# Optimization experiments

Measured on AMD Instinct MI355X. Metric: run time of the kernel, lower is better.

Reference implementation:

```python
"""Two-layer hybrid decoder trunk (causal).

Layer 0 (even): RMSNorm -> one combined input projection whose columns are partitioned
between a GLA (gated linear attention, chunked) head group and a chunked gMLP spatial
gating head group -> concat -> one output projection -> residual; then RMSNorm ->
squared-ReLU MLP -> residual.
Layer 1 (odd): RMSNorm -> one combined input projection partitioned between an RWKV-7
time-mixing head group and a Conformer convolution-module channel group -> concat -> one
output projection -> residual; then RMSNorm -> squared-ReLU MLP -> residual.
Final RMSNorm.

Input  x: (BATCH, SEQ, D_MODEL) float32.  Output: (BATCH, SEQ, D_MODEL).
"""
import jax, jax.numpy as jnp
from jax import lax
import numpy as np

D_MODEL = 1024
BATCH = 4
SEQ = 8192
DEPTH = 2

RMS_EPS = 1e-6
LN_EPS = 1e-5
N_EVEN = (DEPTH + 1) // 2
N_ODD = DEPTH // 2

GLA_WIDTH = D_MODEL // 2
GLA_HEADS = 4
GLA_DK = GLA_WIDTH // 2 // GLA_HEADS
GLA_DV = GLA_WIDTH // GLA_HEADS
GLA_KEY = GLA_HEADS * GLA_DK
GLA_GATE_RANK = 16
GLA_TAU = 16.0
GLA_CHUNK = 64
SGU_WIDTH = D_MODEL - GLA_WIDTH
SGU_GROUPS = 4
SGU_GROUP_DIM = SGU_WIDTH // SGU_GROUPS
SGU_CHUNK = 128
EVEN_SPLITS = (GLA_KEY, GLA_KEY, GLA_WIDTH, GLA_WIDTH, GLA_GATE_RANK, SGU_WIDTH, SGU_WIDTH)
EVEN_IN = sum(EVEN_SPLITS)

RWKV_WIDTH = D_MODEL // 2
RWKV_HEAD = 64
RWKV_HEADS = RWKV_WIDTH // RWKV_HEAD
RWKV_DECAY_RANK = 32
RWKV_AAA_RANK = 32
RWKV_GATE_RANK = 96
RWKV_GN_EPS = 64e-5
RWKV_SPLITS = (RWKV_WIDTH, RWKV_WIDTH, RWKV_WIDTH, RWKV_DECAY_RANK, RWKV_AAA_RANK, RWKV_GATE_RANK)
RWKV_IN = sum(RWKV_SPLITS)
CONV_WIDTH = D_MODEL - RWKV_WIDTH
CONV_KERNEL = 31
ODD_IN = RWKV_IN + 2 * CONV_WIDTH

D_FF = 4 * D_MODEL


def _split(h, sizes):
    idx = [int(i) for i in np.cumsum(sizes)[:-1]]
    return jnp.split(h, idx, axis=-1)


def _rmsnorm(x, g):
    xf = x.astype(jnp.float32)
    y = xf * lax.rsqrt(jnp.mean(xf * xf, axis=-1, keepdims=True) + RMS_EPS)
    return (y * g.astype(jnp.float32)).astype(x.dtype)


def _layernorm(x, g, b, eps):
    mu = jnp.mean(x, axis=-1, keepdims=True)
    var = jnp.mean(jnp.square(x - mu), axis=-1, keepdims=True)
    return (x - mu) * lax.rsqrt(var + eps) * g.astype(jnp.float32) + b.astype(jnp.float32)


def _token_shift(x):
    return jnp.pad(x[:, :-1], ((0, 0), (1, 0), (0, 0)))


def _gla(q, k, v, g, alpha_lr, w_alpha2, b_alpha, gn_gain):
    """Chunked gated linear attention. S_t = diag(a_t) S_{t-1} + k_t^T v_t, o_t = q_t S_t."""
    B, T, _ = q.shape
    N = T // GLA_CHUNK
    log_a = jax.nn.log_sigmoid(alpha_lr @ w_alpha2.astype(jnp.float32) + b_alpha.astype(jnp.float32)) / GLA_TAU

    def heads(t, d):
        return t.reshape(B, N, GLA_CHUNK, GLA_HEADS, d).transpose(0, 3, 1, 2, 4)

    qh = heads(q, GLA_DK) * (GLA_DK ** -0.5)
    kh = heads(k, GLA_DK)
    vh = heads(v, GLA_DV)
    b = jnp.cumsum(heads(log_a, GLA_DK), axis=3)
    b_last = b[:, :, :, -1:, :]
    q_dec = qh * jnp.exp(b)
    k_dec = kh * jnp.exp(-b)
    k_state = kh * jnp.exp(b_last - b)
    mask = jnp.tril(jnp.ones((GLA_CHUNK, GLA_CHUNK), dtype=bool))
    att = jnp.where(mask, jnp.einsum('bhncd,bhnsd->bhncs', q_dec, k_dec), 0.0)
    o_intra = jnp.einsum('bhncs,bhnsv->bhncv', att, vh)

    def step(S, inp):
        qd, ks, vv, dl = inp
        o = jnp.einsum('bhcd,bhdv->bhcv', qd, S)
        S = S * dl[..., None] + jnp.einsum('bhcd,bhcv->bhdv', ks, vv)
        return S, o

    xs = (jnp.moveaxis(q_dec, 2, 0), jnp.moveaxis(k_state, 2, 0), jnp.moveaxis(vh, 2, 0),
          jnp.moveaxis(jnp.exp(b_last[:, :, :, 0, :]), 2, 0))
    S0 = jnp.zeros((B, GLA_HEADS, GLA_DK, GLA_DV), jnp.float32)
    _, o_inter = lax.scan(step, S0, xs)
    o = o_intra + jnp.moveaxis(o_inter, 0, 2)
    o = o * lax.rsqrt(jnp.mean(o * o, axis=-1, keepdims=True) + RMS_EPS)
    o = o.transpose(0, 2, 3, 1, 4).reshape(B, T, GLA_WIDTH) * gn_gain.astype(jnp.float32)
    return o * jax.nn.silu(g)


def _sgu(u, sv, ln_g, ln_b, w_s, b_s):
    """Chunked causal spatial gating unit: u * (W_s norm(v) + b) within 128-position chunks."""
    B, T, _ = u.shape
    N = T // SGU_CHUNK
    u = jax.nn.gelu(u)
    sv = _layernorm(jax.nn.gelu(sv), ln_g, ln_b, LN_EPS)
    vh = sv.reshape(B, N, SGU_CHUNK, SGU_GROUPS, SGU_GROUP_DIM)
    mask = jnp.tril(jnp.ones((SGU_CHUNK, SGU_CHUNK), dtype=bool))
    w = jnp.where(mask[None], w_s.astype(jnp.float32), 0.0)
    s = jnp.einsum('gts,bnsgc->bntgc', w, vh) + b_s.astype(jnp.float32).T[:, :, None]
    return u * s.reshape(B, T, SGU_WIDTH)


def _rwkv7_scan(r, w, k, v, kk, a):
    """S_t = S_{t-1}(diag(w_t) - kk_t^T (kk_t*a_t)) + v_t^T k_t ; y_t = S_t r_t. Inputs (B,T,H,N)."""
    B, T, H, N = r.shape

    def step(S, inp):
        r_t, w_t, k_t, v_t, kk_t, a_t = inp
        sa = -jnp.einsum('bhvk,bhk->bhv', S, kk_t)
        S = (S * w_t[:, :, None, :] + sa[..., None] * (kk_t * a_t)[:, :, None, :]
             + v_t[..., None] * k_t[:, :, None, :])
        return S, jnp.einsum('bhvk,bhk->bhv', S, r_t)

    xs = tuple(jnp.moveaxis(t, 1, 0) for t in (r, w, k, v, kk, a))
    _, y = lax.scan(step, jnp.zeros((B, H, N, N), jnp.float32), xs)
    return jnp.moveaxis(y, 0, 1)


def _rwkv7(h, mu, w0, w2, a0, a2, g2, k_k, k_a, r_k, gn_g, gn_b):
    B, T, _ = h.shape
    f32 = jnp.float32
    h = h + (_token_shift(h) - h) * mu.astype(f32)
    r, k, v, xw, xa, xg = _split(h, RWKV_SPLITS)
    wlog = -jax.nn.softplus(-(w0.astype(f32) + jnp.tanh(xw) @ w2.astype(f32))) - 0.5
    decay = jnp.exp(-jnp.exp(wlog))
    a = jax.nn.sigmoid(a0.astype(f32) + xa @ a2.astype(f32))
    g = jax.nn.sigmoid(xg) @ g2.astype(f32)
    hd = lambda t: t.reshape(B, T, RWKV_HEADS, RWKV_HEAD)
    kk = hd(k * k_k.astype(f32))
    kk = kk / jnp.maximum(jnp.sqrt(jnp.sum(kk * kk, axis=-1, keepdims=True)), 1e-12)
    k = k * (1.0 + (a - 1.0) * k_a.astype(f32))
    rh, kh, vh = hd(r), hd(k), hd(v)
    y = _rwkv7_scan(rh, hd(decay), kh, vh, kk, hd(a))
    mu_y = jnp.mean(y, axis=-1, keepdims=True)
    var_y = jnp.mean(jnp.square(y - mu_y), axis=-1, keepdims=True)
    y = ((y - mu_y) * lax.rsqrt(var_y + RWKV_GN_EPS)).reshape(B, T, RWKV_WIDTH)
    y = y * gn_g.astype(f32) + gn_b.astype(f32)
    bonus = jnp.sum(rh * kh * r_k.astype(f32), axis=-1, keepdims=True) * vh
    y = y + bonus.reshape(B, T, RWKV_WIDTH)
    return y * g


def _conformer_conv(h, conv_w, conv_b, ln_g, ln_b):
    """GLU -> causal depthwise conv (width 31) -> LayerNorm over channels -> swish."""
    a, gate = _split(h, (CONV_WIDTH, CONV_WIDTH))
    z = a * jax.nn.sigmoid(gate)
    z = jnp.pad(z, ((0, 0), (CONV_KERNEL - 1, 0), (0, 0)))
    y = lax.conv_general_dilated(z, conv_w.astype(jnp.float32)[:, None, :], window_strides=(1,),
                                 padding='VALID', dimension_numbers=('NWC', 'WIO', 'NWC'),
                                 feature_group_count=CONV_WIDTH)
    y = y + conv_b.astype(jnp.float32)
    return jax.nn.silu(_layernorm(y, ln_g, ln_b, LN_EPS))


def setup_inputs(seed: int = 0) -> dict:
    key = jax.random.key(seed)
    keys = jax.random.split(key, 40)
    f32 = jnp.float32
    D = D_MODEL

    def nrm(i, shape, scale):
        return scale * jax.random.normal(keys[i], shape, f32)

    def gain(i, shape):
        return 1.0 + nrm(i, shape, 0.05)

    w0_ramp = jnp.linspace(-6.5, -1.5, RWKV_WIDTH, dtype=f32)
    return {
        "x": nrm(0, (BATCH, SEQ, D), 1.0),
        "norm_mix": gain(1, (DEPTH, D)),
        "norm_ffn": gain(2, (DEPTH, D)),
        "w_up": nrm(3, (DEPTH, D, D_FF), D ** -0.5),
        "w_down": nrm(4, (DEPTH, D_FF, D), D_FF ** -0.5),
        "norm_final": gain(5, (D,)),
        "even_w_in": nrm(6, (N_EVEN, D, EVEN_IN), D ** -0.5),
        "even_w_out": nrm(7, (N_EVEN, D, D), D ** -0.5),
        "gla_w_alpha2": nrm(8, (N_EVEN, GLA_GATE_RANK, GLA_KEY), GLA_GATE_RANK ** -0.5),
        "gla_b_alpha": nrm(9, (N_EVEN, GLA_KEY), 0.5),
        "gla_norm": gain(10, (N_EVEN, GLA_WIDTH)),
        "sgu_ln_g": gain(11, (N_EVEN, SGU_WIDTH)),
        "sgu_ln_b": nrm(12, (N_EVEN, SGU_WIDTH), 0.02),
        "sgu_w": nrm(13, (N_EVEN, SGU_GROUPS, SGU_CHUNK, SGU_CHUNK), SGU_CHUNK ** -0.5),
        "sgu_b": gain(14, (N_EVEN, SGU_GROUPS, SGU_CHUNK)),
        "odd_w_in": nrm(15, (N_ODD, D, ODD_IN), D ** -0.5),
        "odd_w_out": nrm(16, (N_ODD, D, D), D ** -0.5),
        "rwkv_mu": jax.random.uniform(keys[17], (N_ODD, RWKV_IN), f32),
        "rwkv_w0": w0_ramp[None, :] + nrm(18, (N_ODD, RWKV_WIDTH), 0.1),
        "rwkv_w2": nrm(19, (N_ODD, RWKV_DECAY_RANK, RWKV_WIDTH), 0.5 * RWKV_DECAY_RANK ** -0.5),
        "rwkv_a0": nrm(20, (N_ODD, RWKV_WIDTH), 0.1),
        "rwkv_a2": nrm(21, (N_ODD, RWKV_AAA_RANK, RWKV_WIDTH), RWKV_AAA_RANK ** -0.5),
        "rwkv_g2": nrm(22, (N_ODD, RWKV_GATE_RANK, RWKV_WIDTH), RWKV_GATE_RANK ** -0.5),
        "rwkv_k_k": 0.85 + nrm(23, (N_ODD, RWKV_WIDTH), 0.05),
        "rwkv_k_a": gain(24, (N_ODD, RWKV_WIDTH)),
        "rwkv_r_k": nrm(25, (N_ODD, RWKV_HEADS, RWKV_HEAD), 0.1),
        "rwkv_gn_g": gain(26, (N_ODD, RWKV_WIDTH)),
        "rwkv_gn_b": nrm(27, (N_ODD, RWKV_WIDTH), 0.02),
        "conv_w": nrm(28, (N_ODD, CONV_KERNEL, CONV_WIDTH), CONV_KERNEL ** -0.5),
        "conv_b": nrm(29, (N_ODD, CONV_WIDTH), 0.02),
        "conv_ln_g": gain(30, (N_ODD, CONV_WIDTH)),
        "conv_ln_b": nrm(31, (N_ODD, CONV_WIDTH), 0.02),
    }


def reference(x, norm_mix, norm_ffn, w_up, w_down, norm_final, even_w_in, even_w_out,
              gla_w_alpha2, gla_b_alpha, gla_norm, sgu_ln_g, sgu_ln_b, sgu_w, sgu_b,
              odd_w_in, odd_w_out, rwkv_mu, rwkv_w0, rwkv_w2, rwkv_a0, rwkv_a2, rwkv_g2,
              rwkv_k_k, rwkv_k_a, rwkv_r_k, rwkv_gn_g, rwkv_gn_b, conv_w, conv_b,
              conv_ln_g, conv_ln_b):
    for layer in range(DEPTH):
        j = layer // 2
        h = _rmsnorm(x, norm_mix[layer])
        if layer % 2 == 0:
            p = (h @ even_w_in[j]).astype(jnp.float32)
            q, k, v, g, alr, u, sv = _split(p, EVEN_SPLITS)
            o_a = _gla(q, k, v, g, alr, gla_w_alpha2[j], gla_b_alpha[j], gla_norm[j])
            o_b = _sgu(u, sv, sgu_ln_g[j], sgu_ln_b[j], sgu_w[j], sgu_b[j])
            m = jnp.concatenate([o_a, o_b], axis=-1).astype(x.dtype)
            x = x + m @ even_w_out[j]
        else:
            p = (h @ odd_w_in[j]).astype(jnp.float32)
            o_c = _rwkv7(p[..., :RWKV_IN], rwkv_mu[j], rwkv_w0[j], rwkv_w2[j], rwkv_a0[j],
                         rwkv_a2[j], rwkv_g2[j], rwkv_k_k[j], rwkv_k_a[j], rwkv_r_k[j],
                         rwkv_gn_g[j], rwkv_gn_b[j])
            o_d = _conformer_conv(p[..., RWKV_IN:], conv_w[j], conv_b[j], conv_ln_g[j], conv_ln_b[j])
            m = jnp.concatenate([o_c, o_d], axis=-1).astype(x.dtype)
            x = x + m @ odd_w_out[j]
        f = jnp.square(jax.nn.relu(_rmsnorm(x, norm_ffn[layer]) @ w_up[layer]))
        x = x + f @ w_down[layer]
    return _rmsnorm(x, norm_final)
```

## Files before the change

### kernel.hip

```cpp
#include <hip/hip_runtime.h>
#include <hip/hip_cooperative_groups.h>
#include <cstdio>
#include <cstdint>
#include <type_traits>
namespace cg = cooperative_groups;

#ifndef ONE_LAUNCH
#define ONE_LAUNCH 1
#endif
#ifndef REP_STAGE
#define REP_STAGE 0
#endif
#ifndef REP_SGU
#define REP_SGU 1
#endif
#ifndef REP_GLAA
#define REP_GLAA 1
#endif
#ifndef REP_CONV
#define REP_CONV 1
#endif
#ifndef REP_PREP
#define REP_PREP 1
#endif
#ifndef REPEAT_PH
#define REPEAT_PH 0
#endif

#ifndef PH_MASK
#define PH_MASK 0xFFFF
#endif
#define PHK(b) (((PH_MASK) >> (b)) & 1)
#define LAS __attribute__((address_space(3)))
typedef unsigned short bf16_t;
typedef short bf16x8 __attribute__((ext_vector_type(8)));
typedef float f32x4 __attribute__((ext_vector_type(4)));
typedef float f32x2 __attribute__((ext_vector_type(2)));
typedef float f32x16 __attribute__((ext_vector_type(16)));
typedef unsigned u32x4 __attribute__((ext_vector_type(4)));
typedef unsigned u32x2 __attribute__((ext_vector_type(2)));
typedef LAS float lfloat;

constexpr int BATCH = 4, SEQ = 8192, D = 1024, FF = 4096;
constexpr int M = BATCH * SEQ;
constexpr int NP = 2816;
constexpr float RMS_EPS = 1e-6f, LN_EPS = 1e-5f, GN_EPS = 64e-5f;
constexpr int EC_Q = 0, EC_K = 256, EC_V = 512, EC_G = 1024, EC_U = 1536, EC_SV = 2048, EC_Z = 2560;
constexpr int OC_R = 0, OC_K = 512, OC_V = 1024, OC_CA = 1536, OC_CG = 2048, OC_XW = 2560, OC_XA = 2592, OC_XG = 2624;

constexpr size_t MiB = 1u << 20;
constexpr size_t WS_WIN0 = 2 * MiB, WS_WOUT0 = 8 * MiB, WS_WUP0 = 10 * MiB, WS_WDN0 = 18 * MiB;
constexpr size_t WS_WIN1 = 26 * MiB, WS_WOUT1 = 32 * MiB, WS_WUP1 = 34 * MiB, WS_WDN1 = 42 * MiB;
constexpr size_t WS_CTL = 0;
constexpr size_t WS_TAB = 1 * MiB;
constexpr size_t TAB_W2T = 0, TAB_A2T = 65536, TAB_G2T = 131072, TAB_CWT = 327680, TAB_GA2T = 393216, TAB_W2TB = 409600, TAB_A2TB = 442368, TAB_G2TB = 475136, TAB_SGUW = 589824;
constexpr size_t WS_SSP = 50 * MiB;
constexpr size_t WS_XN = 52 * MiB;
constexpr size_t WS_X = 436 * MiB;
constexpr size_t WS_MIX = 116 * MiB;
constexpr size_t WS_P = 180 * MiB;
constexpr size_t WS_H = 180 * MiB;
constexpr size_t WS_FREE = 436 * MiB;
constexpr size_t WS_END = 512 * MiB;
constexpr size_t WS_GLA_ST = WS_XN;
constexpr size_t WS_GLA_DL = 500 * MiB;
constexpr size_t WS_GLA_GD = WS_GLA_DL + 512 * 1024;
constexpr size_t WS_GLA_GL = WS_XN + 32 * MiB;
constexpr size_t WS_R_GP = WS_XN, WS_R_RP = WS_XN + 32 * MiB;
constexpr size_t WS_R_HADD = 356 * MiB, WS_R_Y0 = 388 * MiB;
constexpr size_t OUT_R_Y = 0, OUT_R_GC = 32 * MiB, OUT_R_BVF = 34 * MiB;
static_assert(WS_P + (size_t)M * NP * 2 <= WS_R_HADD, "P vs rwkv scratch");
static_assert(WS_R_Y0 + 32 * MiB <= WS_X && WS_X + 64 * MiB <= WS_GLA_DL && WS_GLA_DL + MiB <= WS_END, "ws map");

constexpr int NWAVES = 8, NTHREADS = 512;
constexpr int LDS_BYTES = 147456;

__device__ __forceinline__ float bf2f(unsigned v) { return __uint_as_float(v << 16); }
__device__ __forceinline__ unsigned f2bf(float f) { unsigned u = __float_as_uint(f); return (u + 0x7fffu + ((u >> 16) & 1u)) >> 16; }
__device__ __forceinline__ unsigned pk2(float lo, float hi) { return f2bf(lo) | (f2bf(hi) << 16); }
__device__ __forceinline__ float sigmoidf_(float x) { return 1.0f / (1.0f + __expf(-x)); }
__device__ __forceinline__ float fsigmoid(float x) { return __builtin_amdgcn_rcpf(1.0f + __expf(-x)); }
__device__ __forceinline__ float ftanh(float x) { return 1.0f - 2.0f * __builtin_amdgcn_rcpf(1.0f + __expf(2.0f * x)); }
__device__ __forceinline__ float silu_fast(float x) { return x * fsigmoid(x); }
__device__ __forceinline__ float siluf_(float x) { return x * sigmoidf_(x); }
__device__ __forceinline__ float geluf_(float x) { const float u = 1.5957691216057308f * (x + 0.044715f * x * x * x); return x * sigmoidf_(u); }
__device__ __forceinline__ float logsigmoidf_(float z) { return fminf(z, 0.f) - __logf(1.0f + __expf(-fabsf(z))); }
__device__ __forceinline__ float wave_sum(float v) {
#pragma unroll
    for (int o = 1; o < 64; o <<= 1) v += __shfl_xor(v, o);
    return v;
}
__device__ __forceinline__ void unpack8(const u32x4 w, float* f) {
    f[0] = bf2f(w.x & 0xffffu); f[1] = __uint_as_float(w.x & 0xffff0000u);
    f[2] = bf2f(w.y & 0xffffu); f[3] = __uint_as_float(w.y & 0xffff0000u);
    f[4] = bf2f(w.z & 0xffffu); f[5] = __uint_as_float(w.z & 0xffff0000u);
    f[6] = bf2f(w.w & 0xffffu); f[7] = __uint_as_float(w.w & 0xffff0000u);
}
__device__ __forceinline__ float ldbf(const bf16_t* p) { return bf2f((unsigned)*p); }

namespace pg8 {
#define PG8_LAS __attribute__((address_space(3)))
constexpr int BM = 256, BK = 64, HALF = 128, HTB = HALF * BK * 2, STAGE_BYTES = 8 * HTB, NXCD = 8, WGM = 8;
__host__ __device__ __forceinline__ int lds_byte(int r, int c) { const int st = (r >> 4) * 2 + (c >> 5), rr = r & 15, cc = c & 31, ob = rr * 64 + cc * 2; return st * 1024 + (ob ^ (((ob >> 9) & 1) << 5)); }
__host__ __device__ __forceinline__ void stage_rc(int b, int& R, int& C) { const int st = b / 1024, sb = b % 1024, swz = sb ^ (((sb >> 9) & 1) << 5); R = (st >> 1) * 16 + swz / 64; C = (st & 1) * 32 + (swz % 64) / 2; }
__host__ __device__ __forceinline__ int perm32(int rho) { const int n = rho >> 4, i = rho & 15; return 8 * (i >> 2) + 4 * n + (i & 3); }

struct Unit { int pm, pn; };
struct Gemm { const bf16_t* A; const bf16_t* Bt; int M, N, K; };
struct StaticOrder {
    int nM, nN, nwg, G, c;
    __host__ __device__ void init(int M_, int N_, int G_, int c_) { nM = M_ / BM; nN = N_ / BM; nwg = nM * nN; G = G_; c = c_; }
    __host__ __device__ bool next(int i, Unit& u) const {
        const long L = (long)i * G + c; if (L >= nwg) return false;
        int wgid = (int)L; { const int q = nwg / NXCD, r = nwg % NXCD, xcd = wgid % NXCD, off = wgid / NXCD; wgid = (xcd < r ? xcd * (q + 1) : r * (q + 1) + (xcd - r) * q) + off; }
        const int nig = WGM * nN, gid = wgid / nig, fm = gid * WGM, gsz = (nM - fm) < WGM ? (nM - fm) : WGM;
        u.pm = fm + ((wgid % nig) % gsz); u.pn = (wgid % nig) / gsz; return true;
    }
    __device__ __forceinline__ void a_ready(const Unit&) const {}
    __device__ __forceinline__ void done(const Unit&) const {}
};
typedef float f32x2_t_ __attribute__((ext_vector_type(2))); typedef __bf16 bf16x2_t_ __attribute__((ext_vector_type(2)));
__device__ __forceinline__ unsigned cvt_pk_bf16(float lo, float hi) { const f32x2_t_ v = {lo, hi}; const bf16x2_t_ b = __builtin_convertvector(v, bf16x2_t_); return __builtin_bit_cast(unsigned, b); }

__device__ __forceinline__ float row_rstd(const float* ssp, int r) {
    const f32x4* p = (const f32x4*)(ssp + (size_t)r * 16);
    const f32x4 a = p[0], b = p[1], c = p[2], d = p[3];
    const float s = ((a[0] + a[1]) + (a[2] + a[3])) + ((b[0] + b[1]) + (b[2] + b[3])) + ((c[0] + c[1]) + (c[2] + c[3])) + ((d[0] + d[1]) + (d[2] + d[3]));
    return 1.0f / sqrtf(s * (1.0f / 1024.0f) + RMS_EPS);
}
struct RstdState { float rs[2][4]; };
__device__ __forceinline__ void rstd_issue(const float* ssp, int row0, int fq, f32x4 (&raw)[2][4]) {
#pragma unroll
    for (int ai = 0; ai < 2; ++ai)
#pragma unroll
        for (int m = 0; m < 4; ++m) raw[ai][m] = *(const f32x4*)(ssp + (size_t)(row0 + ai * HALF + m * 16) * 16 + fq * 4);
}
__device__ __forceinline__ void rstd_finish(const f32x4 (&raw)[2][4], RstdState& st) {
#pragma unroll
    for (int ai = 0; ai < 2; ++ai)
#pragma unroll
        for (int m = 0; m < 4; ++m) { float s = (raw[ai][m][0] + raw[ai][m][1]) + (raw[ai][m][2] + raw[ai][m][3]);
            s += __shfl_xor(s, 16); s += __shfl_xor(s, 32);
            st.rs[ai][m] = __builtin_amdgcn_rsqf(s * (1.0f / 1024.0f) + RMS_EPS); }
}
template <int ACT> struct EpiProj {
    static constexpr bool PERM = true, AFTER_DRAIN = false;
    typedef RstdState State;
    bf16_t* O; int ldc; const float* ssp;
    __device__ __forceinline__ void init(State& st, const Unit& u, int wr, int fr, int fq) const {
        f32x4 raw[2][4]; rstd_issue(ssp, u.pm * BM + wr * 64 + fr, fq, raw); rstd_finish(raw, st);
    }
    __device__ __forceinline__ void operator()(const f32x4 (&acc)[2][2][4][2], State& st, const Unit& u, const Unit& un, bool has_next, int wr, int wc, int fr, int fq) const {
        const int row0 = u.pm * BM + wr * 64 + fr, col0 = u.pn * BM + wc * 32 + 8 * fq;
        f32x4 raw[2][4];
        if (has_next) rstd_issue(ssp, un.pm * BM + wr * 64 + fr, fq, raw);
#pragma unroll
        for (int ai = 0; ai < 2; ++ai)
#pragma unroll
            for (int m = 0; m < 4; ++m) { bf16_t* rowp = O + (size_t)(row0 + ai * HALF + m * 16) * ldc + col0; const float sc = st.rs[ai][m];
#pragma unroll
                for (int bj = 0; bj < 2; ++bj) { f32x4 v0 = acc[ai][bj][m][0] * sc, v1 = acc[ai][bj][m][1] * sc;
                    if (ACT == 1) {
#pragma unroll
                        for (int e = 0; e < 4; ++e) { const float a = fmaxf(v0[e], 0.f), b = fmaxf(v1[e], 0.f); v0[e] = a * a; v1[e] = b * b; } }
                    u32x4 w; w.x = cvt_pk_bf16(v0[0], v0[1]); w.y = cvt_pk_bf16(v0[2], v0[3]); w.z = cvt_pk_bf16(v1[0], v1[1]); w.w = cvt_pk_bf16(v1[2], v1[3]);
                    *(u32x4*)(rowp + bj * HALF) = w; } }
        if (has_next) rstd_finish(raw, st);
    }
};
template <bool BASE_F32> struct EpiRes {
    static constexpr bool PERM = true, AFTER_DRAIN = false;
    struct State {};
    const float* basef; bf16_t* X; float* ssp;
    __device__ __forceinline__ void init(State&, const Unit&, int, int, int) const {}
    __device__ __forceinline__ void operator()(const f32x4 (&acc)[2][2][4][2], State&, const Unit& u, const Unit&, bool, int wr, int wc, int fr, int fq) const {
        const int row0 = u.pm * BM + wr * 64 + fr, col0 = u.pn * BM + wc * 32 + 8 * fq;
#pragma unroll
        for (int ai = 0; ai < 2; ++ai) {
            f32x4 bf_[4][2][2]; u32x4 bb_[4][2];
#pragma unroll
            for (int m = 0; m < 4; ++m) { const size_t off = (size_t)(row0 + ai * HALF + m * 16) * D + col0;
#pragma unroll
                for (int bj = 0; bj < 2; ++bj) { if (BASE_F32) { bf_[m][bj][0] = *(const f32x4*)(basef + off + bj * HALF); bf_[m][bj][1] = *(const f32x4*)(basef + off + bj * HALF + 4); } else bb_[m][bj] = *(const u32x4*)(X + off + bj * HALF); } }
#pragma unroll
            for (int m = 0; m < 4; ++m) { const int r = row0 + ai * HALF + m * 16; const size_t off = (size_t)r * D + col0; float ss = 0.f;
#pragma unroll
                for (int bj = 0; bj < 2; ++bj) { f32x4 b0, b1;
                    if (BASE_F32) { b0 = bf_[m][bj][0]; b1 = bf_[m][bj][1]; }
                    else { const u32x4 bw = bb_[m][bj];
                        b0 = (f32x4){bf2f(bw.x & 0xffffu), __uint_as_float(bw.x & 0xffff0000u), bf2f(bw.y & 0xffffu), __uint_as_float(bw.y & 0xffff0000u)};
                        b1 = (f32x4){bf2f(bw.z & 0xffffu), __uint_as_float(bw.z & 0xffff0000u), bf2f(bw.w & 0xffffu), __uint_as_float(bw.w & 0xffff0000u)}; }
                    const f32x4 v0 = b0 + acc[ai][bj][m][0], v1 = b1 + acc[ai][bj][m][1];
                    ss += ((v0[0] * v0[0] + v0[1] * v0[1]) + (v0[2] * v0[2] + v0[3] * v0[3])) + ((v1[0] * v1[0] + v1[1] * v1[1]) + (v1[2] * v1[2] + v1[3] * v1[3]));
                    u32x4 w; w.x = cvt_pk_bf16(v0[0], v0[1]); w.y = cvt_pk_bf16(v0[2], v0[3]); w.z = cvt_pk_bf16(v1[0], v1[1]); w.w = cvt_pk_bf16(v1[2], v1[3]);
                    *(u32x4*)(X + off + bj * HALF) = w; }
                ss += __shfl_xor(ss, 16); ss += __shfl_xor(ss, 32);
                if (fq == 0) ssp[(size_t)r * 16 + u.pn * 4 + wc] = ss; }
        }
    }
};

template <class Epi, class Sched, bool ALIGN_EPI = false, bool SP2 = false>
__device__ __forceinline__ void gemm_phase(PG8_LAS unsigned char* lds, const int tid, const Gemm g, const Sched& S, const Epi& E) {
    const int wid = __builtin_amdgcn_readfirstlane(tid >> 6), lane = tid & 63, wr = wid >> 2, wc = wid & 3, fr = lane & 15, fq = lane >> 4;
    const int K = g.K, nt = K / BK;
    unsigned voffA[2], voffB[2];
#pragma unroll
    for (int i = 0; i < 2; ++i) { int R, C; stage_rc(tid * 16 + i * 8192, R, C); const int Rb = Epi::PERM ? ((R & ~31) + perm32(R & 31)) : R;
        voffA[i] = (unsigned)(R * K + C) * 2u; voffB[i] = (unsigned)(Rb * K + C) * 2u; }
    const size_t kstep = (size_t)(BK * 2);
    const size_t hstep = (size_t)HALF * K * 2;
    const size_t tstep = 2 * hstep;
    const unsigned ldsw = (unsigned)wid * 1024u;
    const int aoff = lds_byte(wr * 64 + fr, fq * 8), boff = lds_byte(wc * 32 + fr, fq * 8);
#define PG8_SA(b, h) (((b) * 2 + (h)) * HTB)
#define PG8_SB(b, h) ((4 + (b) * 2 + (h)) * HTB)
#define PG8_STAGE(bufoff, gbase, voff) do { _Pragma("unroll") for (int _i = 0; _i < 2; ++_i) \
        __builtin_amdgcn_global_load_lds((const unsigned*)((const char*)(gbase) + (voff)[_i]), (PG8_LAS unsigned*)(lds + (bufoff) + ldsw + _i * 8192), 16, 0, 0); } while (0)
#define PG8_LDA(dst, b, h) do { _Pragma("unroll") for (int m = 0; m < 4; ++m) _Pragma("unroll") for (int k = 0; k < 2; ++k) dst[m][k] = *(const PG8_LAS bf16x8*)(lds + PG8_SA(b, h) + aoff + m * 2048 + k * 1024); } while (0)
#define PG8_LDB(dst, b, h) do { _Pragma("unroll") for (int n = 0; n < 2; ++n) _Pragma("unroll") for (int k = 0; k < 2; ++k) dst[n][k] = *(const PG8_LAS bf16x8*)(lds + PG8_SB(b, h) + boff + n * 2048 + k * 1024); } while (0)
#define PG8_MMA(ai, bj, At, Bt) do { __builtin_amdgcn_s_setprio(1); _Pragma("unroll") for (int m = 0; m < 4; ++m) _Pragma("unroll") for (int n = 0; n < 2; ++n) _Pragma("unroll") for (int k = 0; k < 2; ++k) \
        acc[ai][bj][m][n] = __builtin_amdgcn_mfma_f32_16x16x32_bf16(Bt[n][k], At[m][k], acc[ai][bj][m][n], 0, 0, 0); __builtin_amdgcn_s_setprio(0); } while (0)
#define PG8_WAIT_V(n) asm volatile("s_waitcnt vmcnt(" #n ")" ::: "memory")
#define PG8_WAIT_L(n) asm volatile("s_waitcnt lgkmcnt(" #n ")" ::: "memory")
#define PG8_BAR __builtin_amdgcn_s_barrier()
#define PG8_SCHED __builtin_amdgcn_sched_barrier(0)
    Unit cur, nxt; int ui = 0;
    if (!S.next(0, cur)) return;
    f32x4 acc[2][2][4][2];
#pragma unroll
    for (int a = 0; a < 2; ++a)
#pragma unroll
        for (int b = 0; b < 2; ++b)
#pragma unroll
            for (int m = 0; m < 4; ++m)
#pragma unroll
                for (int n = 0; n < 2; ++n) acc[a][b][m][n] = (f32x4){0.f, 0.f, 0.f, 0.f};
    bf16x8 At[4][2], B0[2][2], B1[2][2];
    const char* cA = (const char*)g.A + (size_t)cur.pm * tstep; const char* cB = (const char*)g.Bt + (size_t)cur.pn * tstep;
    S.a_ready(cur);
    typename Epi::State est; E.init(est, cur, wr, fr, fq);
    if constexpr (SP2) {
        PG8_STAGE(PG8_SB(0, 0), cB, voffB); PG8_STAGE(PG8_SB(0, 1), cB + hstep, voffB); PG8_STAGE(PG8_SA(0, 0), cA, voffA); PG8_STAGE(PG8_SA(0, 1), cA + hstep, voffA);
        if (wr == 1) PG8_BAR;
        PG8_WAIT_V(2); PG8_BAR;
        PG8_STAGE(PG8_SB(1, 0), cB + kstep, voffB); PG8_STAGE(PG8_SA(1, 0), cA + kstep, voffA); PG8_STAGE(PG8_SB(1, 1), cB + hstep + kstep, voffB);
        PG8_WAIT_V(6); PG8_BAR;
    } else {
        PG8_STAGE(PG8_SB(0, 0), cB, voffB); PG8_STAGE(PG8_SA(0, 0), cA, voffA); PG8_STAGE(PG8_SB(0, 1), cB + hstep, voffB); PG8_STAGE(PG8_SA(0, 1), cA + hstep, voffA);
        if (wr == 1) PG8_BAR;
        PG8_WAIT_V(4); PG8_BAR;
        PG8_STAGE(PG8_SB(1, 0), cB + kstep, voffB); PG8_STAGE(PG8_SA(1, 0), cA + kstep, voffA); PG8_STAGE(PG8_SB(1, 1), cB + hstep + kstep, voffB);
        PG8_WAIT_V(6); PG8_BAR;
    }
    for (;;) {
        const bool has_next = S.next(ui + 1, nxt);
        const char* nA = has_next ? (const char*)g.A + (size_t)nxt.pm * tstep : cA; const char* nB = has_next ? (const char*)g.Bt + (size_t)nxt.pn * tstep : cB;
        for (int t = 0; t < nt; t += 2) {
            const bool last = (t == nt - 2);
            const char* a1 = cA + (size_t)(t + 1) * kstep;
            const char* a2 = last ? nA : cA + (size_t)(t + 2) * kstep; const char* b2 = last ? nB : cB + (size_t)(t + 2) * kstep;
            const char* a3 = a2 + kstep; const char* b3 = b2 + kstep;
            if (last && has_next) S.a_ready(nxt);
            if constexpr (SP2) {
            PG8_LDB(B0, 0, 0); PG8_LDB(B1, 0, 1); PG8_SCHED; PG8_LDA(At, 0, 0); PG8_STAGE(PG8_SA(1, 1), a1 + hstep, voffA);
            PG8_WAIT_V(8); PG8_WAIT_L(0); PG8_BAR; PG8_MMA(0, 0, At, B0); PG8_MMA(0, 1, At, B1); PG8_BAR; PG8_SCHED;
            PG8_LDA(At, 0, 1); PG8_STAGE(PG8_SB(0, 0), b2, voffB); PG8_STAGE(PG8_SB(0, 1), b2 + hstep, voffB); PG8_STAGE(PG8_SA(0, 0), a2, voffA);
            PG8_WAIT_V(8); PG8_WAIT_L(0); PG8_BAR; PG8_MMA(1, 0, At, B0); PG8_MMA(1, 1, At, B1); PG8_BAR; PG8_SCHED;
            PG8_LDB(B0, 1, 0); PG8_LDB(B1, 1, 1); PG8_SCHED; PG8_LDA(At, 1, 0); PG8_STAGE(PG8_SA(0, 1), a2 + hstep, voffA);
            PG8_WAIT_V(8); PG8_WAIT_L(0); PG8_BAR; PG8_MMA(0, 0, At, B0); PG8_MMA(0, 1, At, B1); PG8_BAR; PG8_SCHED;
            PG8_LDA(At, 1, 1); PG8_STAGE(PG8_SB(1, 0), b3, voffB); PG8_STAGE(PG8_SB(1, 1), b3 + hstep, voffB); PG8_STAGE(PG8_SA(1, 0), a3, voffA);
            PG8_WAIT_V(8); PG8_WAIT_L(0); PG8_BAR; PG8_MMA(1, 0, At, B0); PG8_MMA(1, 1, At, B1); PG8_BAR; PG8_SCHED;
            } else {
            PG8_LDB(B0, 0, 0); PG8_SCHED; PG8_LDA(At, 0, 0); PG8_STAGE(PG8_SA(1, 1), a1 + hstep, voffA);
            PG8_WAIT_L(8); PG8_BAR; PG8_WAIT_L(0); PG8_MMA(0, 0, At, B0); PG8_BAR; PG8_SCHED;
            PG8_LDB(B1, 0, 1); PG8_STAGE(PG8_SB(0, 0), b2, voffB);
            PG8_BAR; PG8_WAIT_L(0); PG8_MMA(0, 1, At, B1); PG8_BAR;
            PG8_LDA(At, 0, 1); PG8_STAGE(PG8_SA(0, 0), a2, voffA);
            PG8_BAR; PG8_WAIT_L(0); PG8_MMA(1, 0, At, B0); PG8_BAR; PG8_SCHED;
            PG8_STAGE(PG8_SB(0, 1), b2 + hstep, voffB);
            PG8_WAIT_V(6); PG8_BAR; PG8_MMA(1, 1, At, B1); PG8_BAR;
            PG8_LDB(B0, 1, 0); PG8_SCHED; PG8_LDA(At, 1, 0); PG8_STAGE(PG8_SA(0, 1), a2 + hstep, voffA);
            PG8_WAIT_L(8); PG8_BAR; PG8_WAIT_L(0); PG8_MMA(0, 0, At, B0); PG8_BAR; PG8_SCHED;
            PG8_LDB(B1, 1, 1); PG8_STAGE(PG8_SB(1, 0), b3, voffB);
            PG8_BAR; PG8_WAIT_L(0); PG8_MMA(0, 1, At, B1); PG8_BAR;
            PG8_LDA(At, 1, 1); PG8_STAGE(PG8_SA(1, 0), a3, voffA);
            PG8_BAR; PG8_WAIT_L(0); PG8_MMA(1, 0, At, B0); PG8_BAR; PG8_SCHED;
            PG8_STAGE(PG8_SB(1, 1), b3 + hstep, voffB);
            PG8_WAIT_V(6); PG8_BAR; PG8_MMA(1, 1, At, B1); PG8_BAR;
            }
        }
        if constexpr (ALIGN_EPI) { if (wr == 0) PG8_BAR; }
        if constexpr (!Epi::AFTER_DRAIN) { E(acc, est, cur, nxt, has_next, wr, wc, fr, fq); S.done(cur); }
        if (!has_next) break;
#pragma unroll
        for (int a = 0; a < 2; ++a)
#pragma unroll
            for (int b = 0; b < 2; ++b)
#pragma unroll
                for (int m = 0; m < 4; ++m)
#pragma unroll
                    for (int n = 0; n < 2; ++n) acc[a][b][m][n] = (f32x4){0.f, 0.f, 0.f, 0.f};
        cur = nxt; cA = nA; cB = nB; ++ui;
        if constexpr (ALIGN_EPI) { if (wr == 1) PG8_BAR; }
    }
    PG8_WAIT_V(0);
    if constexpr (!ALIGN_EPI) { if (wr == 0) PG8_BAR; }
    PG8_BAR;
#undef PG8_SA
#undef PG8_SB
#undef PG8_STAGE
#undef PG8_LDA
#undef PG8_LDB
#undef PG8_MMA
#undef PG8_WAIT_V
#undef PG8_WAIT_L
#undef PG8_BAR
#undef PG8_SCHED
}
}


#define XB_TMO      128
#define XB_XCNT(j)  (256  + 64 * (j))
#define XB_XSUB(j)  (1280 + 64 * (j))
#define XB_XGEN(j)  (2304 + 64 * (j))
#define XB_TOP      3328
#define XB_TOPGEN   3392
#define XCD_BAR_WORDS 3456
#define XB_SPIN_CAP (1u << 18)
__device__ __forceinline__ unsigned xb_ld(unsigned* p)              { return __hip_atomic_load(p, __ATOMIC_RELAXED, __HIP_MEMORY_SCOPE_AGENT); }
__device__ __forceinline__ unsigned xb_add(unsigned* p, unsigned v) { return __hip_atomic_fetch_add(p, v, __ATOMIC_RELAXED, __HIP_MEMORY_SCOPE_AGENT); }
__device__ __forceinline__ unsigned xb_xcc_id() { return (unsigned)__builtin_amdgcn_s_getreg((3 << 11) | 20) & 0xFu; }
#define XB_SPIN(cond, bar) do { unsigned _sp = 0; while (cond) { __builtin_amdgcn_s_sleep(1); \
    if ((++_sp & 255u) == 0u) { if (xb_ld(&(bar)[XB_TMO])) break; if (_sp > XB_SPIN_CAP) { atomicAdd(&(bar)[XB_TMO], 1u); break; } } } } while (0)
struct XcdBarrier { unsigned* bar; unsigned x; volatile LAS unsigned* st; };
__device__ __forceinline__ XcdBarrier xcd_barrier_post(unsigned* bar, volatile LAS unsigned* st) {
    XcdBarrier b; b.bar = bar; b.x = xb_xcc_id(); b.st = st;
    if (threadIdx.x == 0) (void)xb_add(&bar[XB_XCNT(b.x)], 1u);
    return b;
}
__device__ __forceinline__ void xcd_barrier_complete(unsigned* bar, unsigned x, unsigned& nloc, unsigned& nx) {
    const unsigned G = gridDim.x * gridDim.y * gridDim.z;
    unsigned sum, cnt, mine, sp = 0u;
    for (;;) {
        sum = 0u; cnt = 0u; mine = 0u;
#pragma unroll
        for (unsigned j = 0; j < 16; ++j) { const unsigned c = xb_ld(&bar[XB_XCNT(j)]); sum += c; cnt += (c > 0u) ? 1u : 0u; mine = (j == x) ? c : mine; }
        if (sum == G) break;
        __builtin_amdgcn_s_sleep(1);
        if ((++sp & 255u) == 0u) { if (xb_ld(&bar[XB_TMO])) break; if (sp > XB_SPIN_CAP) { atomicAdd(&bar[XB_TMO], 1u); break; } }
    }
    nloc = mine > 0u ? mine : 1u; nx = cnt > 0u ? cnt : 1u;
}
__device__ __forceinline__ void xcd_barrier(const XcdBarrier& b) {
    asm volatile("s_waitcnt vmcnt(0)" ::: "memory");
    __syncthreads();
    if (threadIdx.x == 0) {
        unsigned* bar = b.bar;
        __builtin_amdgcn_s_waitcnt(0);
        asm volatile("buffer_inv sc1" ::: "memory");
        unsigned nloc = b.st[0], nx = b.st[1];
        if (nloc == 0u) { xcd_barrier_complete(bar, b.x, nloc, nx); b.st[0] = nloc; b.st[1] = nx; }
        const unsigned old = xb_add(&bar[XB_XSUB(b.x)], 1u);
        const unsigned gen = old / nloc;
        if (old + 1u == (gen + 1u) * nloc) {
            __builtin_amdgcn_fence(__ATOMIC_RELEASE, "agent");
            asm volatile("s_waitcnt vmcnt(0)" ::: "memory");
            const unsigned og = xb_add(&bar[XB_TOP], 1u);
            const unsigned tg = og / nx;
            if (og + 1u == (tg + 1u) * nx) xb_add(&bar[XB_TOPGEN], 1u);
            else XB_SPIN(xb_ld(&bar[XB_TOPGEN]) == tg, bar);
            xb_add(&bar[XB_XGEN(b.x)], 1u);
            asm volatile("s_waitcnt vmcnt(0)" ::: "memory");
        } else {
            XB_SPIN(xb_ld(&bar[XB_XGEN(b.x)]) == gen, bar);
            asm volatile("s_waitcnt vmcnt(0)" ::: "memory");
        }
    }
    __syncthreads();
}

struct Args { const float* in[32]; float* out; unsigned char* ws; int ph_lo, ph_hi; };
enum { I_X = 0, I_NORM_MIX, I_NORM_FFN, I_W_UP, I_W_DOWN, I_NORM_FINAL, I_EVEN_W_IN, I_EVEN_W_OUT, I_GLA_W_ALPHA2, I_GLA_B_ALPHA, I_GLA_NORM,
       I_SGU_LN_G, I_SGU_LN_B, I_SGU_W, I_SGU_B, I_ODD_W_IN, I_ODD_W_OUT, I_RWKV_MU, I_RWKV_W0, I_RWKV_W2, I_RWKV_A0, I_RWKV_A2, I_RWKV_G2,
       I_RWKV_K_K, I_RWKV_K_A, I_RWKV_R_K, I_RWKV_GN_G, I_RWKV_GN_B, I_CONV_W, I_CONV_B, I_CONV_LN_G, I_CONV_LN_B };

struct Ctx { LAS unsigned char* lds; int tid, lane, wave, bid, nblk; };
__device__ __forceinline__ Ctx mk_ctx(LAS unsigned char* lds) { Ctx C; C.lds = lds; int t = threadIdx.x, b = blockIdx.x, g = gridDim.x; asm volatile("" : "+v"(t), "+s"(b), "+s"(g));
    C.tid = t; C.lane = t & 63; C.wave = __builtin_amdgcn_readfirstlane(t >> 6); C.bid = b; C.nblk = g; return C; }
typedef __attribute__((address_space(4))) const Args CArgs;
__device__ __forceinline__ CArgs* get_args() { CArgs* p = (CArgs*)__builtin_amdgcn_kernarg_segment_ptr(); asm volatile("" : "+s"(p)); return p; }

template <int MODE> __device__ __forceinline__ int colmap(int n) {
    if (MODE == 0) return n;
    if (MODE == 1) return n < 1536 ? n : (n < 2560 ? n + 16 : -2);
    return n < 1536 ? n : (n < 2560 ? n + 160 : (n < 2720 ? n - 1024 : -1));
}
template <int MODE> __device__ __forceinline__ void p0_transpose_item(const float* W, const float* gain, int K, int Nsrc, int Ndst, bf16_t* WT, LAS float* scr, int item, int lane) {
    const int nblk = Ndst / 32, kb = item / nblk, nb = item % nblk, k0 = 64 * kb, n0 = 32 * nb;
    const int src = colmap<MODE>(n0 + (lane & 31));
    if (MODE == 1 && n0 >= 2560) return;
    float wv_[32];
#pragma unroll
    for (int i = 0; i < 32; ++i) { const int kk = 2 * i + (lane >> 5); wv_[i] = src >= 0 ? W[(size_t)(k0 + kk) * Nsrc + src] : 0.f; }
    if (gain) {
#pragma unroll
        for (int i = 0; i < 32; ++i) wv_[i] *= gain[k0 + 2 * i + (lane >> 5)]; }
#pragma unroll
    for (int i = 0; i < 32; ++i) scr[(2 * i + (lane >> 5)) * 33 + (lane & 31)] = wv_[i];
    asm volatile("s_waitcnt lgkmcnt(0)" ::: "memory");
    const int c = lane & 7;
#pragma unroll
    for (int j = 0; j < 4; ++j) { const int n = (lane >> 3) + 8 * j; const LAS float* s = scr + (8 * c) * 33 + n;
        u32x4 o; o.x = pk2(s[0 * 33], s[1 * 33]); o.y = pk2(s[2 * 33], s[3 * 33]); o.z = pk2(s[4 * 33], s[5 * 33]); o.w = pk2(s[6 * 33], s[7 * 33]);
        *(u32x4*)(WT + (size_t)(n0 + n) * K + k0 + 8 * c) = o; }
    asm volatile("s_waitcnt lgkmcnt(0)" ::: "memory");
}
constexpr int I_IN = (D / 64) * (NP / 32), I_OUT = (D / 64) * (D / 32), I_UP = (D / 64) * (FF / 32), I_DN = (FF / 64) * (D / 32);
constexpr int PER_LAYER = I_IN + I_OUT + I_UP + I_DN;
__device__ __forceinline__ void p0_weights(const Ctx& C, CArgs& a, int lo, int hi, int gw, int NGW) {
    LAS float* scr = (LAS float*)(C.lds + C.wave * 16384);
    unsigned char* ws = a.ws;
    for (int it = lo + gw; it < hi; it += NGW) {
        const int layer = it / PER_LAYER; int r = it % PER_LAYER;
        if (r < I_IN) { if (layer == 0) p0_transpose_item<1>(a.in[I_EVEN_W_IN], a.in[I_NORM_MIX], D, 2576, NP, (bf16_t*)(ws + WS_WIN0), scr, r, C.lane);
                        else p0_transpose_item<2>(a.in[I_ODD_W_IN], a.in[I_NORM_MIX] + D, D, 2720, NP, (bf16_t*)(ws + WS_WIN1), scr, r, C.lane); continue; } r -= I_IN;
        if (r < I_OUT) { p0_transpose_item<0>(layer == 0 ? a.in[I_EVEN_W_OUT] : a.in[I_ODD_W_OUT], nullptr, D, D, D, (bf16_t*)(ws + (layer == 0 ? WS_WOUT0 : WS_WOUT1)), scr, r, C.lane); continue; } r -= I_OUT;
        if (r < I_UP) { p0_transpose_item<0>(a.in[I_W_UP] + (size_t)layer * D * FF, a.in[I_NORM_FFN] + layer * D, D, FF, FF, (bf16_t*)(ws + (layer == 0 ? WS_WUP0 : WS_WUP1)), scr, r, C.lane); continue; } r -= I_UP;
        p0_transpose_item<0>(a.in[I_W_DOWN] + (size_t)layer * FF * D, nullptr, FF, D, D, (bf16_t*)(ws + (layer == 0 ? WS_WDN0 : WS_WDN1)), scr, r, C.lane);
    }
}
__device__ __forceinline__ void p0_prologue(const Ctx& C, CArgs& a) {
    const int gw = C.bid * NWAVES + C.wave, NGW = C.nblk * NWAVES;
    unsigned char* ws = a.ws;
    p0_weights(C, a, 0, I_IN, gw, NGW);
    { const int gt = C.bid * NTHREADS + C.tid, NGT = C.nblk * NTHREADS; float* tab = (float*)(ws + WS_TAB);
      for (int i = gt; i < 512 * 32; i += NGT) { const int c = i >> 5, j = i & 31; tab[TAB_W2T / 4 + i] = a.in[I_RWKV_W2][j * 512 + c]; tab[TAB_A2T / 4 + i] = a.in[I_RWKV_A2][j * 512 + c];
          ((bf16_t*)(ws + WS_TAB + TAB_W2TB))[i] = (bf16_t)f2bf(a.in[I_RWKV_W2][j * 512 + c]); ((bf16_t*)(ws + WS_TAB + TAB_A2TB))[i] = (bf16_t)f2bf(a.in[I_RWKV_A2][j * 512 + c]);
          tab[TAB_CWT / 4 + i] = j < 31 ? a.in[I_CONV_W][j * 512 + c] : 0.f; }
      for (int i = gt; i < 512 * 96; i += NGT) { const int c = i / 96, j = i % 96; tab[TAB_G2T / 4 + i] = a.in[I_RWKV_G2][j * 512 + c]; ((bf16_t*)(ws + WS_TAB + TAB_G2TB))[i] = (bf16_t)f2bf(a.in[I_RWKV_G2][j * 512 + c]); }
      for (int i = gt; i < 256 * 128; i += NGT) { const int n = i >> 7, k8 = i & 127; float wa[16];
#pragma unroll
          for (int j = 0; j < 16; ++j) wa[j] = a.in[I_GLA_W_ALPHA2][j * 256 + n];
          unsigned o[4];
#pragma unroll
          for (int e = 0; e < 8; ++e) { const int k = 8 * k8 + e; const f32x4* wr = (const f32x4*)(a.in[I_EVEN_W_IN] + (size_t)k * 2576 + 1536); float acc = 0.f;
#pragma unroll
              for (int j4 = 0; j4 < 4; ++j4) { const f32x4 v = wr[j4]; acc += v[0] * wa[4 * j4] + v[1] * wa[4 * j4 + 1] + v[2] * wa[4 * j4 + 2] + v[3] * wa[4 * j4 + 3]; }
              acc *= a.in[I_NORM_MIX][k];
              if (e & 1) o[e >> 1] |= f2bf(acc) << 16; else o[e >> 1] = f2bf(acc); }
          *(u32x4*)((bf16_t*)(ws + WS_WIN0) + (size_t)(2560 + n) * D + 8 * k8) = (u32x4){o[0], o[1], o[2], o[3]}; }
      for (int i = gt; i < 4 * 128 * 128; i += NGT) { const int t = (i >> 7) & 127, sx = i & 127; ((bf16_t*)(ws + WS_TAB + TAB_SGUW))[i] = (bf16_t)f2bf(sx <= t ? a.in[I_SGU_W][i] : 0.f); } }
    const float* x = a.in[I_X]; bf16_t* X = (bf16_t*)(ws + WS_X); float* SSP = (float*)(ws + WS_SSP);
    for (int m = gw; m < M; m += 2 * NGW) {
        const int m2 = m + NGW; const bool has2 = m2 < M;
        const f32x4* xr = (const f32x4*)(x + (size_t)m * D) + C.lane; const f32x4* xr2 = (const f32x4*)(x + (size_t)(has2 ? m2 : m) * D) + C.lane; f32x4 v[4], v2[4]; float s = 0.f, s2 = 0.f;
#pragma unroll
        for (int j = 0; j < 4; ++j) { v[j] = xr[64 * j]; v2[j] = xr2[64 * j]; }
#pragma unroll
        for (int j = 0; j < 4; ++j) { s += (v[j][0] * v[j][0] + v[j][1] * v[j][1]) + (v[j][2] * v[j][2] + v[j][3] * v[j][3]); s2 += (v2[j][0] * v2[j][0] + v2[j][1] * v2[j][1]) + (v2[j][2] * v2[j][2] + v2[j][3] * v2[j][3]); }
        s = wave_sum(s); s2 = wave_sum(s2);
        u32x2* o8 = (u32x2*)(X + (size_t)m * D) + C.lane;
#pragma unroll
        for (int j = 0; j < 4; ++j) { u32x2 w; w.x = pk2(v[j][0], v[j][1]); w.y = pk2(v[j][2], v[j][3]); o8[64 * j] = w; }
        if (C.lane < 16) SSP[(size_t)m * 16 + C.lane] = (C.lane == 0) ? s : 0.f;
        if (has2) { u32x2* o82 = (u32x2*)(X + (size_t)m2 * D) + C.lane;
#pragma unroll
            for (int j = 0; j < 4; ++j) { u32x2 w; w.x = pk2(v2[j][0], v2[j][1]); w.y = pk2(v2[j][2], v2[j][3]); o82[64 * j] = w; }
            if (C.lane < 16) SSP[(size_t)m2 * 16 + C.lane] = (C.lane == 0) ? s2 : 0.f; }
    }
}

constexpr int RP = 72;
__device__ __forceinline__ bf16x8 ldfrag(LAS unsigned char* lds, int base, int row, int col) { return *(const LAS bf16x8*)(lds + base + (row * RP + col) * 2); }
__device__ __forceinline__ bf16x8 ldfrag2(LAS unsigned char* lds, int base, int pitch, int row, int c0, int c1) {
    const u32x2 lo = *(const LAS u32x2*)(lds + base + (row * pitch + c0) * 2), hi = *(const LAS u32x2*)(lds + base + (row * pitch + c1) * 2);
    const u32x4 w = (u32x4){lo.x, lo.y, hi.x, hi.y}; return __builtin_bit_cast(bf16x8, w);
}
__device__ __forceinline__ bf16x8 ldfrag_lo(LAS unsigned char* lds, int base, int pitch, int row, int c0) {
    const u32x2 lo = *(const LAS u32x2*)(lds + base + (row * pitch + c0) * 2); const u32x4 w = (u32x4){lo.x, lo.y, 0u, 0u}; return __builtin_bit_cast(bf16x8, w);
}
__device__ __forceinline__ bf16x8 mkfrag(const f32x4 lo, const f32x4 hi) { const u32x4 w = (u32x4){pg8::cvt_pk_bf16(lo[0], lo[1]), pg8::cvt_pk_bf16(lo[2], lo[3]), pg8::cvt_pk_bf16(hi[0], hi[1]), pg8::cvt_pk_bf16(hi[2], hi[3])}; return __builtin_bit_cast(bf16x8, w); }
__device__ __forceinline__ bf16x8 mkfrag_lo(const f32x4 lo) { const u32x4 w = (u32x4){pg8::cvt_pk_bf16(lo[0], lo[1]), pg8::cvt_pk_bf16(lo[2], lo[3]), 0u, 0u}; return __builtin_bit_cast(bf16x8, w); }
#define MFMA16(a, b, c) __builtin_amdgcn_mfma_f32_16x16x32_bf16((a), (b), (c), 0, 0, 0)
#define DPP_ADD(v, ctrl) (v) += __int_as_float(__builtin_amdgcn_mov_dpp(__float_as_int(v), (ctrl), 0xF, 0xF, true))
__device__ __forceinline__ float wave_sum_dpp(float v) {
    DPP_ADD(v, 0xB1); DPP_ADD(v, 0x4E); DPP_ADD(v, 0x141); DPP_ADD(v, 0x140);
    { auto p = __builtin_amdgcn_permlane16_swap(__float_as_uint(v), __float_as_uint(v), false, false); v = __uint_as_float(p[0]) + __uint_as_float(p[1]); }
    { auto p = __builtin_amdgcn_permlane32_swap(__float_as_uint(v), __float_as_uint(v), false, false); v = __uint_as_float(p[0]) + __uint_as_float(p[1]); }
    return v;
}
constexpr int GP_ = 72;
__device__ __forceinline__ void gla_decay(const Ctx& C, CArgs& a, const bf16_t* P, int tok0, int h, LAS float* TOT, float (&bv)[8], float& total) {
    const int col = h * 64 + C.lane; const float ba = a.in[I_GLA_B_ALPHA][col];
    float z[8];
#pragma unroll
    for (int i = 0; i < 8; ++i) z[i] = ldbf(P + (size_t)(tok0 + 8 * C.wave + i) * NP + EC_Z + col);
    float pre = 0.f;
#pragma unroll
    for (int i = 0; i < 8; ++i) { pre += logsigmoidf_(z[i] + ba) * (1.0f / 16.0f); bv[i] = pre; }
    TOT[C.wave * 64 + C.lane] = pre;
    __syncthreads();
    float off = 0.f, tot = 0.f;
#pragma unroll
    for (int w = 0; w < 8; ++w) { const float tv = TOT[w * 64 + C.lane]; tot += tv; if (w < C.wave) off += tv; }
#pragma unroll
    for (int i = 0; i < 8; ++i) bv[i] += off;
    total = tot;
}
__device__ __forceinline__ void gla_load_vt(const Ctx& C, const bf16_t* P, int tok0, int h, LAS unsigned char* VT) {
    unsigned lo[4], hi[4];
#pragma unroll
    for (int i = 0; i < 8; ++i) { const bf16_t* pr = P + (size_t)(tok0 + 8 * C.wave + i) * NP + EC_V + h * 128 + C.lane; const unsigned x0 = pr[0], x1 = pr[64];
        if (i & 1) { lo[i >> 1] |= x0 << 16; hi[i >> 1] |= x1 << 16; } else { lo[i >> 1] = x0; hi[i >> 1] = x1; } }
    *(LAS u32x4*)(VT + (C.lane * GP_ + 8 * C.wave) * 2) = (u32x4){lo[0], lo[1], lo[2], lo[3]};
    *(LAS u32x4*)(VT + ((C.lane + 64) * GP_ + 8 * C.wave) * 2) = (u32x4){hi[0], hi[1], hi[2], hi[3]};
}
__device__ __forceinline__ void gla_a_unit(const Ctx& C, CArgs& a, int uid, f32x4 (&Srun)[4], float& dprod) {
    const int h = uid & 3, n = (uid >> 2) & 127, b = uid >> 9, tok0 = b * SEQ + n * 64;
    const bf16_t* P = (const bf16_t*)(a.ws + WS_P);
    LAS unsigned char* lds = C.lds; constexpr int L_VT_ = 0, L_KST_ = 128 * GP_ * 2, L_TOT_ = L_KST_ + 64 * GP_ * 2, L_DLS_ = L_TOT_ + 2048;
    const int q = C.lane >> 4, li = C.lane & 15, w = C.wave;
    float kv[8];
#pragma unroll
    for (int i = 0; i < 8; ++i) kv[i] = ldbf(P + (size_t)(tok0 + 8 * w + i) * NP + EC_K + h * 64 + C.lane);
    gla_load_vt(C, P, tok0, h, lds + L_VT_);
    float bv[8], total;
    gla_decay(C, a, P, tok0, h, (LAS float*)(lds + L_TOT_), bv, total);
    { unsigned o[4];
#pragma unroll
      for (int i = 0; i < 8; ++i) { const unsigned x = f2bf(kv[i] * __expf(total - bv[i])); if (i & 1) o[i >> 1] |= x << 16; else o[i >> 1] = x; }
      *(LAS u32x4*)(lds + L_KST_ + (C.lane * GP_ + 8 * w) * 2) = (u32x4){o[0], o[1], o[2], o[3]}; }
    const int ug = (b * 4 + h) * 128 + n;
    const float dl = __expf(total);
    if (w == 0) { ((float*)(a.ws + WS_GLA_DL))[ug * 64 + C.lane] = dprod; ((LAS float*)(lds + L_DLS_))[C.lane] = dl; }
    dprod *= dl;
    __syncthreads();
    bf16_t* ST = (bf16_t*)(a.ws + WS_GLA_ST) + (size_t)ug * 8192;
    const bf16x8 v0 = *(const LAS bf16x8*)(lds + L_VT_ + ((16 * w + li) * GP_ + 8 * q) * 2), v1 = *(const LAS bf16x8*)(lds + L_VT_ + ((16 * w + li) * GP_ + 32 + 8 * q) * 2);
#pragma unroll
    for (int dt = 0; dt < 4; ++dt) { f32x4 c4 = (f32x4){0.f, 0.f, 0.f, 0.f};
        c4 = MFMA16(*(const LAS bf16x8*)(lds + L_KST_ + ((16 * dt + li) * GP_ + 8 * q) * 2), v0, c4); c4 = MFMA16(*(const LAS bf16x8*)(lds + L_KST_ + ((16 * dt + li) * GP_ + 32 + 8 * q) * 2), v1, c4);
        *(u32x2*)(ST + (16 * w + li) * 64 + 16 * dt + 4 * q) = (u32x2){pg8::cvt_pk_bf16(Srun[dt][0], Srun[dt][1]), pg8::cvt_pk_bf16(Srun[dt][2], Srun[dt][3])};
        const f32x4 dl4 = *(const LAS f32x4*)(lds + L_DLS_ + (16 * dt + 4 * q) * 4);
        Srun[dt] = Srun[dt] * dl4 + c4; }
    __syncthreads();
}
__device__ __forceinline__ void gla_a_group(LAS unsigned char* ldsb, CArgs& a, int gidx) {
    const int bh = gidx >> 4, g = gidx & 15, b = bh >> 2, h = bh & 3;
    f32x4 Srun[4]; float dprod = 1.f;
#pragma unroll
    for (int dt = 0; dt < 4; ++dt) Srun[dt] = (f32x4){0.f, 0.f, 0.f, 0.f};
#pragma unroll 1
    for (int j = 0; j < 8; ++j) { const Ctx Cu = mk_ctx(ldsb); gla_a_unit(Cu, a, (b << 9) | ((8 * g + j) << 2) | h, Srun, dprod); }
    const Ctx C = mk_ctx(ldsb); const int q = C.lane >> 4, li = C.lane & 15, w = C.wave;
    bf16_t* GL = (bf16_t*)(a.ws + WS_GLA_GL) + (size_t)gidx * 8192;
#pragma unroll
    for (int dt = 0; dt < 4; ++dt) *(u32x2*)(GL + (16 * w + li) * 64 + 16 * dt + 4 * q) = (u32x2){pg8::cvt_pk_bf16(Srun[dt][0], Srun[dt][1]), pg8::cvt_pk_bf16(Srun[dt][2], Srun[dt][3])};
    if (w == 0) ((float*)(a.ws + WS_GLA_GD))[gidx * 64 + C.lane] = dprod;
}
__device__ __forceinline__ void gla_c_unit(const Ctx& C, CArgs& a, int uid, const float (&carry)[2][8]) {
    const int h = uid & 3, n = (uid >> 2) & 127, b = uid >> 9, tok0 = b * SEQ + n * 64;
    const bf16_t* P = (const bf16_t*)(a.ws + WS_P);
    LAS unsigned char* lds = C.lds;
    constexpr int L_VT_ = 0, L_SB_ = 128 * GP_ * 2, L_QD_ = 2 * 128 * GP_ * 2, L_KD_ = L_QD_ + 64 * GP_ * 2, L_TOT_ = L_KD_ + 64 * GP_ * 2, L_PS_ = L_TOT_ + 2048;
    const int q = C.lane >> 4, li = C.lane & 15, w = C.wave;
    const int ug = (b * 4 + h) * 128 + n;
    float qv[8], kv[8];
#pragma unroll
    for (int i = 0; i < 8; ++i) { const bf16_t* pr = P + (size_t)(tok0 + 8 * w + i) * NP + h * 64 + C.lane; qv[i] = ldbf(pr + EC_Q); kv[i] = ldbf(pr + EC_K); }
    { const u32x4* ST = (const u32x4*)((const bf16_t*)(a.ws + WS_GLA_ST) + (size_t)ug * 8192); const int d8 = C.tid & 7;
      const f32x4* dcp = (const f32x4*)((const float*)(a.ws + WS_GLA_DL) + (size_t)ug * 64 + 8 * d8); const f32x4 dc0 = dcp[0], dc1 = dcp[1];
#pragma unroll
      for (int k = 0; k < 2; ++k) { const int p = C.tid + 512 * k, v = p >> 3; float f[8]; unpack8(ST[p], f);
#pragma unroll
          for (int e = 0; e < 8; ++e) f[e] += carry[k][e] * (e < 4 ? dc0[e] : dc1[e - 4]);
          *(LAS u32x4*)(lds + L_SB_ + (v * GP_ + 8 * d8) * 2) = (u32x4){pg8::cvt_pk_bf16(f[0], f[1]), pg8::cvt_pk_bf16(f[2], f[3]), pg8::cvt_pk_bf16(f[4], f[5]), pg8::cvt_pk_bf16(f[6], f[7])}; } }
    gla_load_vt(C, P, tok0, h, lds + L_VT_);
    float bv[8], total;
    gla_decay(C, a, P, tok0, h, (LAS float*)(lds + L_TOT_), bv, total);
#pragma unroll
    for (int i = 0; i < 8; ++i) { const int t = 8 * w + i;
        *((LAS bf16_t*)(lds + L_QD_) + t * GP_ + C.lane) = (bf16_t)f2bf(qv[i] * 0.125f * __expf(bv[i]));
        *((LAS bf16_t*)(lds + L_KD_) + t * GP_ + C.lane) = (bf16_t)f2bf(kv[i] * __expf(-bv[i])); }
    __syncthreads();
    const int ct = w & 3, vh = w >> 2;
    const bf16x8 qf0 = *(const LAS bf16x8*)(lds + L_QD_ + ((16 * ct + li) * GP_ + 8 * q) * 2), qf1 = *(const LAS bf16x8*)(lds + L_QD_ + ((16 * ct + li) * GP_ + 32 + 8 * q) * 2);
    f32x4 at[4];
#pragma unroll
    for (int st = 0; st < 4; ++st) { at[st] = (f32x4){0.f, 0.f, 0.f, 0.f};
        if (st <= ct) { at[st] = MFMA16(*(const LAS bf16x8*)(lds + L_KD_ + ((16 * st + li) * GP_ + 8 * q) * 2), qf0, at[st]); at[st] = MFMA16(*(const LAS bf16x8*)(lds + L_KD_ + ((16 * st + li) * GP_ + 32 + 8 * q) * 2), qf1, at[st]);
#pragma unroll
            for (int r = 0; r < 4; ++r) if (16 * st + 4 * q + r > 16 * ct + li) at[st][r] = 0.f; } }
    const bf16x8 ab0 = mkfrag(at[0], at[1]), ab1 = mkfrag(at[2], at[3]);
    f32x4 o[4]; float ss = 0.f;
#pragma unroll
    for (int vt = 0; vt < 4; ++vt) { const int vrow = 16 * (4 * vh + vt) + li; f32x4 c4 = (f32x4){0.f, 0.f, 0.f, 0.f};
        c4 = MFMA16(ldfrag2(lds, L_VT_, GP_, vrow, 4 * q, 16 + 4 * q), ab0, c4);
        if (ct >= 2) c4 = MFMA16(ldfrag2(lds, L_VT_, GP_, vrow, 32 + 4 * q, 48 + 4 * q), ab1, c4);
        c4 = MFMA16(*(const LAS bf16x8*)(lds + L_SB_ + (vrow * GP_ + 8 * q) * 2), qf0, c4); c4 = MFMA16(*(const LAS bf16x8*)(lds + L_SB_ + (vrow * GP_ + 32 + 8 * q) * 2), qf1, c4);
        o[vt] = c4; ss += (c4[0] * c4[0] + c4[1] * c4[1]) + (c4[2] * c4[2] + c4[3] * c4[3]); }
    { auto p1 = __builtin_amdgcn_permlane16_swap(__float_as_uint(ss), __float_as_uint(ss), false, false); ss = __uint_as_float(p1[0]) + __uint_as_float(p1[1]);
      auto p2 = __builtin_amdgcn_permlane32_swap(__float_as_uint(ss), __float_as_uint(ss), false, false); ss = __uint_as_float(p2[0]) + __uint_as_float(p2[1]); }
    LAS float* PS = (LAS float*)(lds + L_PS_);
    if (q == 0) PS[(16 * ct + li) * 2 + vh] = ss;
    __syncthreads();
    const float tot = PS[(16 * ct + li) * 2] + PS[(16 * ct + li) * 2 + 1];
    const float rstd = 1.0f / sqrtf(tot * (1.0f / 128.0f) + RMS_EPS);
    const size_t m = (size_t)(tok0 + 16 * ct + li);
#pragma unroll
    for (int vt = 0; vt < 4; ++vt) { const int vch = h * 128 + 16 * (4 * vh + vt) + 4 * q;
        const u32x2 gw = *(const u32x2*)(P + m * NP + EC_G + vch); const f32x4 gn = *(const f32x4*)(a.in[I_GLA_NORM] + vch);
        const f32x4 gvv = (f32x4){bf2f(gw.x & 0xffffu), __uint_as_float(gw.x & 0xffff0000u), bf2f(gw.y & 0xffffu), __uint_as_float(gw.y & 0xffff0000u)};
        f32x4 r4;
#pragma unroll
        for (int e = 0; e < 4; ++e) r4[e] = o[vt][e] * rstd * gn[e] * silu_fast(gvv[e]);
        *(u32x2*)((bf16_t*)(a.ws + WS_MIX) + m * D + vch) = (u32x2){pg8::cvt_pk_bf16(r4[0], r4[1]), pg8::cvt_pk_bf16(r4[2], r4[3])}; }
    __syncthreads();
}
__device__ __forceinline__ void gla_c_group(LAS unsigned char* ldsb, CArgs& a, int gidx) {
    const int bh = gidx >> 4, g = gidx & 15, b = bh >> 2, h = bh & 3;
    float carry[2][8], prod[8];
    { const Ctx C = mk_ctx(ldsb); const int d8 = C.tid & 7;
#pragma unroll
      for (int e = 0; e < 8; ++e) { carry[0][e] = 0.f; carry[1][e] = 0.f; prod[e] = 1.f; }
      for (int j0 = g - 1; j0 >= 0; j0 -= 4) {
          u32x4 l0[4], l1[4]; f32x4 da[4], db[4];
#pragma unroll
          for (int x = 0; x < 4; ++x) { const int j = j0 - x; if (j >= 0) { const int gj = (bh << 4) | j; const u32x4* GL = (const u32x4*)((const bf16_t*)(a.ws + WS_GLA_GL) + (size_t)gj * 8192); l0[x] = GL[C.tid]; l1[x] = GL[C.tid + 512];
                  const f32x4* gd = (const f32x4*)((const float*)(a.ws + WS_GLA_GD) + gj * 64 + 8 * d8); da[x] = gd[0]; db[x] = gd[1]; } }
#pragma unroll
          for (int x = 0; x < 4; ++x) { const int j = j0 - x; if (j >= 0) { float f0[8], f1[8]; unpack8(l0[x], f0); unpack8(l1[x], f1);
#pragma unroll
                  for (int e = 0; e < 8; ++e) { carry[0][e] += f0[e] * prod[e]; carry[1][e] += f1[e] * prod[e]; prod[e] *= (e < 4 ? da[x][e] : db[x][e - 4]); } } }
      } }
#pragma unroll 1
    for (int j = 0; j < 8; ++j) { const Ctx Cu = mk_ctx(ldsb); gla_c_unit(Cu, a, (b << 9) | ((8 * g + j) << 2) | h, carry); }
}
__device__ __forceinline__ float gelu_fast(float x) { const float u = 1.5957691216057308f * (x + 0.044715f * x * x * x); return x * fsigmoid(u); }
__device__ __forceinline__ void sgu_unit(const Ctx& C, CArgs& a, int uid) {
    const int tok0 = uid * 128;
    const bf16_t* P = (const bf16_t*)(a.ws + WS_P); bf16_t* MIX = (bf16_t*)(a.ws + WS_MIX);
    LAS unsigned char* lds = C.lds;
    constexpr int SP = 136, L_WL = 0, L_VHT = 128 * SP * 2, L_STS = 2 * 128 * SP * 2;
    LAS float* STS = (LAS float*)(lds + L_STS);
    const int q = C.lane >> 4, li = C.lane & 15, w = C.wave;
#pragma unroll 4
    for (int i = 0; i < 16; ++i) { const int t = 16 * w + i; const u32x4 wv = *(const u32x4*)(P + (size_t)(tok0 + t) * NP + EC_SV + 8 * C.lane); float f[8]; unpack8(wv, f); float s = 0.f;
#pragma unroll
        for (int j = 0; j < 8; ++j) { f[j] = gelu_fast(f[j]); s += f[j]; }
        const float mean = wave_sum_dpp(s) * (1.0f / 512.0f); float qq = 0.f;
#pragma unroll
        for (int j = 0; j < 8; ++j) { const float d = f[j] - mean; qq += d * d; }
        const float var = wave_sum_dpp(qq) * (1.0f / 512.0f);
        if (C.lane == 0) { STS[2 * t] = mean; STS[2 * t + 1] = 1.0f / sqrtf(var + LN_EPS); } }
    __syncthreads();
#pragma unroll 1
    for (int g = 0; g < 4; ++g) {
        { const unsigned char* wsrc = a.ws + WS_TAB + TAB_SGUW + (size_t)g * 32768;
#pragma unroll
          for (int k = 0; k < 4; ++k) { const int p = C.tid + 512 * k, row = p >> 4, c16 = p & 15; *(LAS u32x4*)(lds + L_WL + row * (SP * 2) + c16 * 16) = *(const u32x4*)(wsrc + p * 16); } }
#pragma unroll
        for (int k = 0; k < 4; ++k) { const int it = C.tid + 512 * k, sx = it >> 4, c8 = it & 15; const u32x4 wv = *(const u32x4*)(P + (size_t)(tok0 + sx) * NP + EC_SV + g * 128 + 8 * c8); float f[8]; unpack8(wv, f);
            const float mean = STS[2 * sx], rstd = STS[2 * sx + 1]; const float* lg = a.in[I_SGU_LN_G] + g * 128 + 8 * c8; const float* lb = a.in[I_SGU_LN_B] + g * 128 + 8 * c8;
#pragma unroll
            for (int j = 0; j < 8; ++j) *((LAS bf16_t*)(lds + L_VHT) + (8 * c8 + j) * SP + sx) = (bf16_t)f2bf((gelu_fast(f[j]) - mean) * rstd * lg[j] + lb[j]); }
        __syncthreads();
        const int ct4 = w >> 2;
#pragma unroll
        for (int tp = 0; tp < 2; ++tp) { const int tt = tp == 0 ? (w & 3) : 7 - (w & 3); const int nks = (tt + 2) >> 1;
            bf16x8 wf[4];
#pragma unroll
            for (int ks = 0; ks < 4; ++ks) if (ks < nks) wf[ks] = *(const LAS bf16x8*)(lds + L_WL + ((16 * tt + li) * SP + 32 * ks + 8 * q) * 2);
            const size_t m = (size_t)(tok0 + 16 * tt + li); const float bias = a.in[I_SGU_B][g * 128 + 16 * tt + li];
#pragma unroll
            for (int ct = 0; ct < 4; ++ct) { const int ctile = 4 * ct4 + ct; f32x4 acc = (f32x4){0.f, 0.f, 0.f, 0.f};
#pragma unroll
                for (int ks = 0; ks < 4; ++ks) if (ks < nks) acc = MFMA16(*(const LAS bf16x8*)(lds + L_VHT + ((16 * ctile + li) * SP + 32 * ks + 8 * q) * 2), wf[ks], acc);
                const int ch = g * 128 + 16 * ctile + 4 * q;
                const u32x2 uw = *(const u32x2*)(P + m * NP + EC_U + ch);
                const f32x4 uv = (f32x4){bf2f(uw.x & 0xffffu), __uint_as_float(uw.x & 0xffff0000u), bf2f(uw.y & 0xffffu), __uint_as_float(uw.y & 0xffff0000u)};
                f32x4 o;
#pragma unroll
                for (int e = 0; e < 4; ++e) o[e] = (acc[e] + bias) * gelu_fast(uv[e]);
                *(u32x2*)(MIX + m * D + 512 + ch) = (u32x2){pg8::cvt_pk_bf16(o[0], o[1]), pg8::cvt_pk_bf16(o[2], o[3])}; } }
        __syncthreads();
    }
}

__device__ __forceinline__ float lerp_tok(const bf16_t* P, size_t m, int col, float mu) {
    const float cur = ldbf(P + m * NP + col); const float prev = ((m & (SEQ - 1)) != 0) ? ldbf(P + (m - 1) * NP + col) : 0.f;
    return cur + (prev - cur) * mu;
}
__device__ __forceinline__ void conv_unit(const Ctx& C, CArgs& a, int uid) {
    const int b = uid >> 7, i64 = uid & 127, t0 = i64 * 64; const size_t mb = (size_t)b * SEQ;
    const bf16_t* P = (const bf16_t*)(a.ws + WS_P); bf16_t* MIX = (bf16_t*)(a.ws + WS_MIX);
    LAS bf16_t* Z = (LAS bf16_t*)C.lds; LAS float* YG = (LAS float*)(C.lds + 94 * 512 * 2);
#pragma unroll
    for (int bt = 0; bt < 2; ++bt) {
        u32x4 wa[6], wg[6];
#pragma unroll
        for (int k = 0; k < 6; ++k) { const int i = C.tid + 512 * (6 * bt + k); const int j = i >> 6, c8 = i & 63, t = t0 - 30 + j; wa[k] = (u32x4){0u, 0u, 0u, 0u}; wg[k] = wa[k];
            if (i < 94 * 64 && t >= 0) { const bf16_t* pr = P + (mb + t) * NP; wa[k] = *(const u32x4*)(pr + OC_CA + 8 * c8); wg[k] = *(const u32x4*)(pr + OC_CG + 8 * c8); } }
#pragma unroll
        for (int k = 0; k < 6; ++k) { const int i = C.tid + 512 * (6 * bt + k); const int j = i >> 6, c8 = i & 63;
            if (i < 94 * 64) { float fa[8], fg[8]; unpack8(wa[k], fa); unpack8(wg[k], fg); u32x4 o;
                o.x = pk2(fa[0] * fsigmoid(fg[0]), fa[1] * fsigmoid(fg[1])); o.y = pk2(fa[2] * fsigmoid(fg[2]), fa[3] * fsigmoid(fg[3]));
                o.z = pk2(fa[4] * fsigmoid(fg[4]), fa[5] * fsigmoid(fg[5])); o.w = pk2(fa[6] * fsigmoid(fg[6]), fa[7] * fsigmoid(fg[7]));
                *(LAS u32x4*)(Z + j * 512 + 8 * c8) = o; } }
    }
    __syncthreads();
    const int c = C.tid; float w[31];
    { const f32x4* wp = (const f32x4*)((const float*)(a.ws + WS_TAB + TAB_CWT) + c * 32);
#pragma unroll
      for (int j = 0; j < 8; ++j) { const f32x4 v = wp[j]; w[4 * j] = v[0]; w[4 * j + 1] = v[1]; w[4 * j + 2] = v[2]; if (j < 7) w[4 * j + 3] = v[3]; } }
    const float cb = a.in[I_CONV_B][c];
    float lg[8], lb[8];
#pragma unroll
    for (int k = 0; k < 8; ++k) { lg[k] = a.in[I_CONV_LN_G][C.lane + 64 * k]; lb[k] = a.in[I_CONV_LN_B][C.lane + 64 * k]; }
#pragma unroll 1
    for (int grp = 0; grp < 8; ++grp) {
        float zw[38];
#pragma unroll
        for (int j = 0; j < 38; ++j) zw[j] = bf2f((unsigned)Z[(8 * grp + j) * 512 + c]);
#pragma unroll
        for (int q = 0; q < 8; ++q) { float y = cb;
#pragma unroll
            for (int j = 0; j < 31; ++j) y += w[j] * zw[q + j];
            YG[q * 512 + c] = y; }
        __syncthreads();
        { float v[8]; float s = 0.f;
#pragma unroll
          for (int k = 0; k < 8; ++k) { v[k] = YG[C.wave * 512 + C.lane + 64 * k]; s += v[k]; }
          const float mean = wave_sum_dpp(s) * (1.0f / 512.0f); float q2 = 0.f;
#pragma unroll
          for (int k = 0; k < 8; ++k) { v[k] -= mean; q2 += v[k] * v[k]; }
          const float rstd = 1.0f / sqrtf(wave_sum_dpp(q2) * (1.0f / 512.0f) + LN_EPS);
          const size_t m = mb + t0 + 8 * grp + C.wave;
#pragma unroll
          for (int k = 0; k < 8; ++k) MIX[m * D + 512 + C.lane + 64 * k] = (bf16_t)f2bf(silu_fast(v[k] * rstd * lg[k] + lb[k])); }
        __syncthreads();
    }
}
constexpr int RMAT = 64 * RP * 2;
constexpr int L_PT = 0, L_RT = RMAT, L_BH = 2 * RMAT, L_KH = 3 * RMAT, L_BT = 4 * RMAT, L_KT = 5 * RMAT, L_VT = 6 * RMAT, L_NAPB = 7 * RMAT, L_NAPK = 8 * RMAT,
              L_ARB = 9 * RMAT, L_ARK = 10 * RMAT, L_WMT = 11 * RMAT, L_U0T = 12 * RMAT, L_BV = 13 * RMAT, L_AII = 14 * RMAT, L_TII = L_AII + 4096, L_REND = L_TII + 2560;
constexpr int L_TOT = L_AII;
constexpr int L_XWB = L_RT, L_XAB = L_RT + 5120, L_XWO = L_KH, L_XAO = L_NAPB;
constexpr int L_RAW = L_ARK, L_XRAW = L_PT;
static_assert(L_RAW + 65 * 192 * 2 <= L_BV && 65 * 64 * 2 <= RMAT, "raw tiles");
static_assert(L_REND <= LDS_BYTES - 64, "rwkv LDS map");
struct PrepK { float w0; f32x4 mx0, mx1; f32x4 m0v, m1v, k0v, k1v, v0v, v1v, a0a, a0b, ks0, ks1, ka0, ka1, rk0, rk1; bf16x8 lrf[4]; int colb, ldsb, rstride; };
__device__ __forceinline__ void prep_load_consts(const Ctx& C, CArgs& a, int h, PrepK& K) {
    const float* mu = a.in[I_RWKV_MU]; const int q = C.lane >> 4, li = C.lane & 15, w = C.wave;
    K.w0 = a.in[I_RWKV_W0][h * 64 + C.lane];
    const int g8 = C.tid & 7; K.mx0 = *(const f32x4*)(mu + 1536 + 8 * g8); K.mx1 = *(const f32x4*)(mu + 1536 + 8 * g8 + 4);
    const int chB = h * 64 + 8 * (C.tid & 7);
    K.m0v = *(const f32x4*)(mu + chB); K.m1v = *(const f32x4*)(mu + chB + 4); K.k0v = *(const f32x4*)(mu + 512 + chB); K.k1v = *(const f32x4*)(mu + 512 + chB + 4); K.v0v = *(const f32x4*)(mu + 1024 + chB); K.v1v = *(const f32x4*)(mu + 1024 + chB + 4);
    K.a0a = *(const f32x4*)(a.in[I_RWKV_A0] + chB); K.a0b = *(const f32x4*)(a.in[I_RWKV_A0] + chB + 4);
    K.ks0 = *(const f32x4*)(a.in[I_RWKV_K_K] + chB); K.ks1 = *(const f32x4*)(a.in[I_RWKV_K_K] + chB + 4); K.ka0 = *(const f32x4*)(a.in[I_RWKV_K_A] + chB); K.ka1 = *(const f32x4*)(a.in[I_RWKV_K_A] + chB + 4);
    K.rk0 = *(const f32x4*)(a.in[I_RWKV_R_K] + chB); K.rk1 = *(const f32x4*)(a.in[I_RWKV_R_K] + chB + 4);
    { const bf16_t* tb = (const bf16_t*)(a.ws + WS_TAB + ((w >> 2) == 0 ? TAB_W2TB : TAB_A2TB)) + (size_t)(h * 64 + li) * 32 + 8 * q;
#pragma unroll
      for (int nt = 0; nt < 4; ++nt) K.lrf[nt] = *(const bf16x8*)(tb + nt * 16 * 32); }
    const int p = C.tid & 31;
    K.colb = p < 24 ? (p >> 3) * 512 + h * 64 + 8 * (p & 7) : OC_XW + 8 * (p - 24);
    K.ldsb = p < 24 ? L_RAW + ((p >> 3) * 64 + 8 * (p & 7)) * 2 : L_XRAW + 8 * (p - 24) * 2;
    K.rstride = p < 24 ? 384 : 128;
}
__device__ __forceinline__ void prep_load_raw(const Ctx& C, CArgs& a, int uid, const PrepK& K, u32x4 (&pf)[5]) {
    const int n = (uid >> 3) & 127, b = uid >> 10; const size_t m0 = (size_t)b * SEQ + n * 64;
    const bf16_t* base = (const bf16_t*)(a.ws + WS_P) + (m0 + (C.tid >> 5)) * NP + K.colb;
#pragma unroll
    for (int k = 0; k < 4; ++k) pf[k] = *(const u32x4*)(base + (size_t)(16 * k) * NP);
    pf[4] = (u32x4){0u, 0u, 0u, 0u};
    if (C.tid < 32 && n != 0) pf[4] = *(const u32x4*)((const bf16_t*)(a.ws + WS_P) + (m0 - 1) * NP + K.colb);
}
__device__ __forceinline__ void rwkv_prep_unit(const Ctx& C, CArgs& a, int uid, int next_uid, const PrepK& K, u32x4 (&pf)[5]) {
    const int h = uid & 7, n = (uid >> 3) & 127, b = uid >> 10; const size_t m0 = (size_t)b * SEQ + n * 64;
    LAS unsigned char* lds = C.lds;
    LAS float* AII = (LAS float*)(lds + L_AII);
    const int q = C.lane >> 4, li = C.lane & 15, w = C.wave;
    const float w0 = K.w0;
    const f32x4 m0v = K.m0v, m1v = K.m1v, k0v = K.k0v, k1v = K.k1v, v0v = K.v0v, v1v = K.v1v, a0a = K.a0a, a0b = K.a0b, ks0 = K.ks0, ks1 = K.ks1, ka0 = K.ka0, ka1 = K.ka1, rk0 = K.rk0, rk1 = K.rk1;
    LAS bf16_t* RAW = (LAS bf16_t*)(lds + L_RAW);
    LAS float* TOT = (LAS float*)(lds + L_TOT);
    { LAS unsigned char* dst = lds + K.ldsb + (1 + (C.tid >> 5)) * K.rstride;
#pragma unroll
      for (int k = 0; k < 4; ++k) *(LAS u32x4*)(dst + 16 * k * K.rstride) = pf[k];
      if (C.tid < 32) *(LAS u32x4*)(lds + K.ldsb) = pf[4]; }
    if (next_uid >= 0) prep_load_raw(C, a, next_uid, K, pf);
    __syncthreads();
    { const int t = C.tid >> 3, g8 = C.tid & 7; float cur[8], prv[8];
      unpack8(*(const LAS u32x4*)(lds + L_XRAW + ((t + 1) * 64 + 8 * g8) * 2), cur); unpack8(*(const LAS u32x4*)(lds + L_XRAW + (t * 64 + 8 * g8) * 2), prv);
      float o[8];
#pragma unroll
      for (int e = 0; e < 8; ++e) { const float v = cur[e] + (prv[e] - cur[e]) * (e < 4 ? K.mx0[e] : K.mx1[e - 4]); o[e] = g8 < 4 ? ftanh(v) : v; }
      *(LAS u32x4*)(lds + (g8 < 4 ? L_XWB : L_XAB) + (t * 40 + 8 * (g8 & 3)) * 2) = (u32x4){pg8::cvt_pk_bf16(o[0], o[1]), pg8::cvt_pk_bf16(o[2], o[3]), pg8::cvt_pk_bf16(o[4], o[5]), pg8::cvt_pk_bf16(o[6], o[7])}; }
    __syncthreads();
    { const int mat = w >> 2, mt = w & 3;
      const bf16x8 af = *(const LAS bf16x8*)(lds + (mat == 0 ? L_XWB : L_XAB) + ((16 * mt + li) * 40 + 8 * q) * 2);
      LAS float* xo = (LAS float*)(lds + (mat == 0 ? L_XWO : L_XAO));
#pragma unroll
      for (int nt = 0; nt < 4; ++nt) { f32x4 c4 = (f32x4){0.f, 0.f, 0.f, 0.f}; c4 = MFMA16(af, K.lrf[nt], c4);
#pragma unroll
          for (int r = 0; r < 4; ++r) xo[(16 * mt + 4 * q + r) * 64 + 16 * nt + li] = c4[r]; } }
    __syncthreads();
    {
        float gl[8];
        { const LAS float* xwo = (const LAS float*)(lds + L_XWO) + C.lane;
          float pre = 0.f;
#pragma unroll
          for (int i = 0; i < 8; ++i) { pre += -0.6065306597126334f * fsigmoid(w0 + xwo[(8 * w + i) * 64]); gl[i] = pre; }
          TOT[w * 64 + C.lane] = pre; }
        __syncthreads();
        float off = 0.f, gC = 0.f;
#pragma unroll
        for (int ww = 0; ww < 8; ++ww) { const float tv = TOT[ww * 64 + C.lane]; gC += tv; if (ww < w) off += tv; }
        if (w == 0) { ((float*)((unsigned char*)a.out + OUT_R_GC))[(size_t)uid * 64 + C.lane] = __expf(gC); TOT[512 + C.lane] = gC; }
        LAS float* G = (LAS float*)(lds + L_XWO) + C.lane;
#pragma unroll
        for (int i = 0; i < 8; ++i) G[(8 * w + i) * 64] = off + gl[i];
    }
    __syncthreads();
    {
        const int t = C.tid >> 3, c8 = C.tid & 7;
        float rr[8], kk8[8], vv[8], av[8], g[8], gp[8], gc8[8];
        { float cur[8], prv[8];
          unpack8(*(const LAS u32x4*)(RAW + (t + 1) * 192 + 8 * c8), cur); unpack8(*(const LAS u32x4*)(RAW + t * 192 + 8 * c8), prv);
#pragma unroll
          for (int e = 0; e < 8; ++e) rr[e] = cur[e] + (prv[e] - cur[e]) * (e < 4 ? m0v[e] : m1v[e - 4]);
          unpack8(*(const LAS u32x4*)(RAW + (t + 1) * 192 + 64 + 8 * c8), cur); unpack8(*(const LAS u32x4*)(RAW + t * 192 + 64 + 8 * c8), prv);
#pragma unroll
          for (int e = 0; e < 8; ++e) kk8[e] = cur[e] + (prv[e] - cur[e]) * (e < 4 ? k0v[e] : k1v[e - 4]);
          unpack8(*(const LAS u32x4*)(RAW + (t + 1) * 192 + 128 + 8 * c8), cur); unpack8(*(const LAS u32x4*)(RAW + t * 192 + 128 + 8 * c8), prv);
#pragma unroll
          for (int e = 0; e < 8; ++e) vv[e] = cur[e] + (prv[e] - cur[e]) * (e < 4 ? v0v[e] : v1v[e - 4]); }
        { const LAS f32x4* xa = (const LAS f32x4*)((const LAS float*)(lds + L_XAO) + t * 64 + 8 * c8); const f32x4 x0 = xa[0], x1 = xa[1];
#pragma unroll
          for (int e = 0; e < 4; ++e) { av[e] = fsigmoid(a0a[e] + x0[e]); av[4 + e] = fsigmoid(a0b[e] + x1[e]); }
          const LAS f32x4* gq = (const LAS f32x4*)((const LAS float*)(lds + L_XWO) + t * 64 + 8 * c8); const f32x4 g0 = gq[0], g1 = gq[1];
          f32x4 p0 = (f32x4){0.f, 0.f, 0.f, 0.f}, p1 = p0; if (t > 0) { p0 = gq[-16]; p1 = gq[-15]; }
          const LAS f32x4* gcq = (const LAS f32x4*)(TOT + 512 + 8 * c8); const f32x4 c0 = gcq[0], c1 = gcq[1];
#pragma unroll
          for (int e = 0; e < 4; ++e) { g[e] = g0[e]; g[4 + e] = g1[e]; gp[e] = p0[e]; gp[4 + e] = p1[e]; gc8[e] = c0[e]; gc8[4 + e] = c1[e]; } }
        __syncthreads();
        float kkv[8], kp[8]; float n2 = 0.f, bon = 0.f;
#pragma unroll
        for (int e = 0; e < 8; ++e) { const float kks_ = e < 4 ? ks0[e] : ks1[e - 4], ka_ = e < 4 ? ka0[e] : ka1[e - 4], rk_ = e < 4 ? rk0[e] : rk1[e - 4];
            kkv[e] = kk8[e] * kks_; n2 += kkv[e] * kkv[e]; kp[e] = kk8[e] * (1.0f + (av[e] - 1.0f) * ka_); bon += rr[e] * kp[e] * rk_; }
        DPP_ADD(n2, 0xB1); DPP_ADD(n2, 0x4E); DPP_ADD(n2, 0x141); DPP_ADD(bon, 0xB1); DPP_ADD(bon, 0x4E); DPP_ADD(bon, 0x141);
        const float rn = __builtin_amdgcn_rsqf(fmaxf(n2, 1e-24f));
        float o_pt[8], o_rt[8], o_bh[8], o_kh[8], o_bv[8];
        LAS bf16_t* BTp = (LAS bf16_t*)(lds + L_BT) + (8 * c8) * RP + t; LAS bf16_t* KTp = (LAS bf16_t*)(lds + L_KT) + (8 * c8) * RP + t; LAS bf16_t* VTp = (LAS bf16_t*)(lds + L_VT) + (8 * c8) * RP + t;
        float t_bt[8], t_kt[8];
#pragma unroll
        for (int e = 0; e < 8; ++e) { const float kn = kkv[e] * rn, bbv = kn * av[e]; const float eg = __expf(g[e]), eng = __builtin_amdgcn_rcpf(eg), egp = __expf(gp[e]), egc = __expf(gc8[e] - g[e]);
            o_pt[e] = kn * egp; o_rt[e] = rr[e] * eg; o_bh[e] = bbv * eng; o_kh[e] = kp[e] * eng; o_bv[e] = bon * vv[e]; t_bt[e] = bbv * egc; t_kt[e] = kp[e] * egc; }
#pragma unroll
        for (int e = 0; e < 8; e += 2) { const unsigned pb = pg8::cvt_pk_bf16(t_bt[e], t_bt[e + 1]), pk = pg8::cvt_pk_bf16(t_kt[e], t_kt[e + 1]), pv = pg8::cvt_pk_bf16(vv[e], vv[e + 1]);
            BTp[e * RP] = (bf16_t)(pb & 0xffffu); BTp[(e + 1) * RP] = (bf16_t)(pb >> 16); KTp[e * RP] = (bf16_t)(pk & 0xffffu); KTp[(e + 1) * RP] = (bf16_t)(pk >> 16); VTp[e * RP] = (bf16_t)(pv & 0xffffu); VTp[(e + 1) * RP] = (bf16_t)(pv >> 16); }
        const int ro = (t * RP + 8 * c8) * 2;
#define PK8(o) (u32x4){pg8::cvt_pk_bf16(o[0], o[1]), pg8::cvt_pk_bf16(o[2], o[3]), pg8::cvt_pk_bf16(o[4], o[5]), pg8::cvt_pk_bf16(o[6], o[7])}
        *(LAS u32x4*)(lds + L_PT + ro) = PK8(o_pt); *(LAS u32x4*)(lds + L_RT + ro) = PK8(o_rt); *(LAS u32x4*)(lds + L_BH + ro) = PK8(o_bh); *(LAS u32x4*)(lds + L_KH + ro) = PK8(o_kh); *(LAS u32x4*)(lds + L_BV + ro) = PK8(o_bv);
#undef PK8
    }
    __syncthreads();
    {
        const int mat = w >> 1, half = w & 1;
        const int xb = mat < 2 ? L_PT : L_RT, yb = (mat & 1) ? L_KH : L_BH;
        const int ob = mat == 0 ? L_NAPB : (mat == 1 ? L_NAPK : (mat == 2 ? L_ARB : L_ARK));
        const bool strict = mat < 2;
        auto row_tiles = [&](auto MTc) { constexpr int mt = decltype(MTc)::value;
            const bf16x8 a0f = ldfrag(lds, xb, 16 * mt + li, 8 * q), a1f = ldfrag(lds, xb, 16 * mt + li, 32 + 8 * q);
            LAS unsigned char* orow = lds + ob + ((16 * mt + li) * RP + 4 * q) * 2;
#pragma unroll
            for (int nt = 0; nt < 4; ++nt) {
                if (nt > mt) { *(LAS u32x2*)(orow + 32 * nt) = (u32x2){0u, 0u}; continue; }
                f32x4 v4 = (f32x4){0.f, 0.f, 0.f, 0.f};
                v4 = MFMA16(ldfrag(lds, yb, 16 * nt + li, 8 * q), a0f, v4); v4 = MFMA16(ldfrag(lds, yb, 16 * nt + li, 32 + 8 * q), a1f, v4);
                if (nt == mt) {
#pragma unroll
                    for (int r = 0; r < 4; ++r) { const bool keep = strict ? (4 * q + r < li) : (4 * q + r <= li); v4[r] = keep ? v4[r] : 0.f; }
                    if (mat == 0) *(LAS f32x4*)(AII + (mt * 16 + li) * 16 + 4 * q) = v4; }
                *(LAS u32x2*)(orow + 32 * nt) = strict ? (u32x2){pg8::cvt_pk_bf16(-v4[0], -v4[1]), pg8::cvt_pk_bf16(-v4[2], -v4[3])} : (u32x2){pg8::cvt_pk_bf16(v4[0], v4[1]), pg8::cvt_pk_bf16(v4[2], v4[3])}; } };
        if (half == 0) { row_tiles(std::integral_constant<int, 0>{}); row_tiles(std::integral_constant<int, 3>{}); }
        else           { row_tiles(std::integral_constant<int, 1>{}); row_tiles(std::integral_constant<int, 2>{}); }
    }
    __syncthreads();
    f32x4 acc[4];
    if (w < 4) {
#pragma unroll
        for (int mt = 0; mt < 4; ++mt)
#pragma unroll
            for (int r = 0; r < 4; ++r) acc[mt][r] = bf2f((unsigned)*((const LAS bf16_t*)(lds + L_PT) + (16 * mt + 4 * q + r) * RP + 16 * w + li));
    } else {
        const int vs = w - 4;
        const bf16x8 b0 = ldfrag(lds, L_VT, 16 * vs + li, 8 * q), b1 = ldfrag(lds, L_VT, 16 * vs + li, 32 + 8 * q);
#pragma unroll
        for (int mt = 0; mt < 4; ++mt) { acc[mt] = (f32x4){0.f, 0.f, 0.f, 0.f};
            acc[mt] = MFMA16(ldfrag(lds, L_NAPK, 16 * mt + li, 8 * q), b0, acc[mt]); acc[mt] = MFMA16(ldfrag(lds, L_NAPK, 16 * mt + li, 32 + 8 * q), b1, acc[mt]); }
    }
    if (w == 0) {
        const int blk = q, c = li; float T[16];
#pragma unroll
        for (int r = 0; r < 16; ++r) { float tv = (r == c) ? 1.f : 0.f; const LAS f32x4* rowp = (const LAS f32x4*)(AII + (blk * 16 + r) * 16);
#pragma unroll
            for (int s4 = 0; s4 < 4; ++s4) { if (4 * s4 < r) { const f32x4 av = rowp[s4];
#pragma unroll
                for (int e = 0; e < 4; ++e) if (4 * s4 + e < r) tv -= av[e] * T[4 * s4 + e]; } }
            T[r] = tv; *((LAS bf16_t*)(lds + L_TII) + (blk * 16 + r) * 20 + c) = (bf16_t)f2bf(tv); }
    }
    __syncthreads();
    {
        const f32x4 z4 = (f32x4){0.f, 0.f, 0.f, 0.f};
        f32x4 X0, X1, X2, X3;
        X0 = MFMA16(ldfrag_lo(lds, L_TII, 20, li, 4 * q), mkfrag_lo(acc[0]), z4);
        acc[1] = MFMA16(ldfrag2(lds, L_NAPB, RP, 16 + li, 4 * q, 16 + 4 * q), mkfrag_lo(X0), acc[1]);
        X1 = MFMA16(ldfrag_lo(lds, L_TII, 20, 16 + li, 4 * q), mkfrag_lo(acc[1]), z4);
        const bf16x8 x01 = mkfrag(X0, X1);
        acc[2] = MFMA16(ldfrag2(lds, L_NAPB, RP, 32 + li, 4 * q, 16 + 4 * q), x01, acc[2]);
        X2 = MFMA16(ldfrag_lo(lds, L_TII, 20, 32 + li, 4 * q), mkfrag_lo(acc[2]), z4);
        acc[3] = MFMA16(ldfrag2(lds, L_NAPB, RP, 48 + li, 4 * q, 16 + 4 * q), x01, acc[3]);
        acc[3] = MFMA16(ldfrag2(lds, L_NAPB, RP, 48 + li, 32 + 4 * q, 48 + 4 * q), mkfrag_lo(X2), acc[3]);
        X3 = MFMA16(ldfrag_lo(lds, L_TII, 20, 48 + li, 4 * q), mkfrag_lo(acc[3]), z4);
        const int ob = (w < 4 ? L_WMT : L_U0T) + ((16 * (w & 3) + li) * RP + 4 * q) * 2;
        *(LAS u32x2*)(lds + ob) = (u32x2){pg8::cvt_pk_bf16(X0[0], X0[1]), pg8::cvt_pk_bf16(X0[2], X0[3])};
        *(LAS u32x2*)(lds + ob + 32) = (u32x2){pg8::cvt_pk_bf16(X1[0], X1[1]), pg8::cvt_pk_bf16(X1[2], X1[3])};
        *(LAS u32x2*)(lds + ob + 64) = (u32x2){pg8::cvt_pk_bf16(X2[0], X2[1]), pg8::cvt_pk_bf16(X2[2], X2[3])};
        *(LAS u32x2*)(lds + ob + 96) = (u32x2){pg8::cvt_pk_bf16(X3[0], X3[1]), pg8::cvt_pk_bf16(X3[2], X3[3])};
    }
    __syncthreads();
    {
        const int outp = w >> 1, half = w & 1;
#pragma unroll
        for (int mm = 0; mm < 2; ++mm) { const int mt = 2 * half + mm;
            if (outp == 0 || outp == 2) {
                const int rb = outp == 0 ? L_BT : L_ARB;
                const bf16x8 b0 = ldfrag(lds, rb, 16 * mt + li, 8 * q), b1 = ldfrag(lds, rb, 16 * mt + li, 32 + 8 * q);
                bf16_t* dst = (bf16_t*)(a.ws + (outp == 0 ? WS_R_GP : WS_R_RP)) + (size_t)uid * 4096 + (16 * mt + li) * 64;
#pragma unroll
                for (int g = 0; g < 2; ++g) { f32x4 d[2];
#pragma unroll
                    for (int e = 0; e < 2; ++e) { const int nt = 2 * g + e; f32x4 c4 = (f32x4){0.f, 0.f, 0.f, 0.f};
                        c4 = MFMA16(ldfrag(lds, L_WMT, 16 * nt + li, 8 * q), b0, c4); c4 = MFMA16(ldfrag(lds, L_WMT, 16 * nt + li, 32 + 8 * q), b1, c4);
                        if (outp == 2) { const u32x2 rw = *(const LAS u32x2*)(lds + L_RT + ((16 * mt + li) * RP + 16 * nt + 4 * q) * 2);
                            d[e] = (f32x4){bf2f(rw.x & 0xffffu) - c4[0], __uint_as_float(rw.x & 0xffff0000u) - c4[1], bf2f(rw.y & 0xffffu) - c4[2], __uint_as_float(rw.y & 0xffff0000u) - c4[3]}; }
                        else d[e] = -c4; }
                    const u32x4 wv = (u32x4){pg8::cvt_pk_bf16(d[0][0], d[0][1]), pg8::cvt_pk_bf16(d[0][2], d[0][3]), pg8::cvt_pk_bf16(d[1][0], d[1][1]), pg8::cvt_pk_bf16(d[1][2], d[1][3])};
                    *(u32x4*)(dst + 32 * g + 8 * q) = wv; }
            } else {
                const int ab0 = outp == 1 ? L_BT : L_ARB, ab1 = outp == 1 ? L_KT : L_ARK;
                const bf16x8 a00 = ldfrag(lds, ab0, 16 * mt + li, 8 * q), a01 = ldfrag(lds, ab0, 16 * mt + li, 32 + 8 * q), a10 = ldfrag(lds, ab1, 16 * mt + li, 8 * q), a11 = ldfrag(lds, ab1, 16 * mt + li, 32 + 8 * q);
                u32x2* dst = (u32x2*)(a.ws + (outp == 1 ? WS_R_HADD : WS_R_Y0)) + (size_t)uid * 1024;
#pragma unroll
                for (int nt = 0; nt < 4; ++nt) { f32x4 c4 = (f32x4){0.f, 0.f, 0.f, 0.f};
                    if (outp == 1) { c4 = MFMA16(a00, ldfrag(lds, L_U0T, 16 * nt + li, 8 * q), c4); c4 = MFMA16(a01, ldfrag(lds, L_U0T, 16 * nt + li, 32 + 8 * q), c4);
                                     c4 = MFMA16(a10, ldfrag(lds, L_VT, 16 * nt + li, 8 * q), c4); c4 = MFMA16(a11, ldfrag(lds, L_VT, 16 * nt + li, 32 + 8 * q), c4); }
                    else {
                                     c4 = MFMA16(ldfrag(lds, L_U0T, 16 * nt + li, 8 * q), a00, c4); c4 = MFMA16(ldfrag(lds, L_U0T, 16 * nt + li, 32 + 8 * q), a01, c4);
                                     c4 = MFMA16(ldfrag(lds, L_VT, 16 * nt + li, 8 * q), a10, c4); c4 = MFMA16(ldfrag(lds, L_VT, 16 * nt + li, 32 + 8 * q), a11, c4); }
                    dst[(nt * 4 + mt) * 64 + C.lane] = (u32x2){pg8::cvt_pk_bf16(c4[0], c4[1]), pg8::cvt_pk_bf16(c4[2], c4[3])}; }
            } }
        { const int nt = w >> 1; u32x2* bvf = (u32x2*)((unsigned char*)a.out + OUT_R_BVF) + (size_t)uid * 1024;
#pragma unroll
          for (int mm = 0; mm < 2; ++mm) { const int mt = 2 * (w & 1) + mm; bvf[(nt * 4 + mt) * 64 + C.lane] = *(const LAS u32x2*)(lds + L_BV + ((16 * mt + li) * RP + 16 * nt + 4 * q) * 2); } }
    }
    __syncthreads();
}
#ifndef R2_SPLIT
#define R2_SPLIT 2
#endif
constexpr int R2_NSB = 32 * R2_SPLIT, R2_NCW = 4 / R2_SPLIT, R2_NH = 2 * R2_NCW, R2_NJ = 18 + 2 * R2_NH + 1, R2_KMAX = (R2_NJ + 3) / 4;
constexpr int R2_OG = 0, R2_OR = 9216, R2_OH = 18432, R2_OY = R2_OH + R2_NH * 1024, R2_OC = R2_OY + R2_NH * 1024, R2_SLOT = R2_OC + 256;
constexpr int R2_NSLOT = (LDS_BYTES - 64) / R2_SLOT < 8 ? (LDS_BYTES - 64) / R2_SLOT : 8;
static_assert(R2_NSLOT >= 3 && (R2_NSLOT - 2) * R2_KMAX <= 63, "R2 ring");
__device__ __forceinline__ void rwkv_scan(const Ctx& C, CArgs& a) {
    if (C.bid >= R2_NSB) return;
    const int bh = C.bid / R2_SPLIT, part = C.bid % R2_SPLIT, b = bh >> 3, h = bh & 7, q = C.lane >> 4, li = C.lane & 15, w = C.wave;
    LAS unsigned char* lds = C.lds;
    unsigned char* ws = a.ws;
    if (w >= 4) {
        const int lw = w - 4;
        const unsigned char* src[R2_KMAX]; unsigned ustr[R2_KMAX]; unsigned ldo[R2_KMAX]; bool act[R2_KMAX];
#pragma unroll
        for (int k = 0; k < R2_KMAX; ++k) { int j = lw + 4 * k; if (j >= R2_NJ) j = 18;
            if (j >= 18 && j < 18 + 2 * R2_NH) j = (j < 18 + R2_NH) ? 18 + R2_NH * part + (j - 18) : 26 + R2_NH * part + (j - 18 - R2_NH); else if (j >= 18) j = 34;
            if (j < 18) { const int isR = j >= 9, jj = j - 9 * isR, p = 64 * jj + C.lane, row = p / 9; int c16 = p % 9; if (c16 > 7) c16 = 7;
                src[k] = ws + (isR ? WS_R_RP : WS_R_GP) + row * 128 + c16 * 16; ustr[k] = 8192u; ldo[k] = (unsigned)((isR ? R2_OR : R2_OG) + jj * 1024); act[k] = true; }
            else if (j < 34) { const int isY = j >= 26, jj = j - 18 - 8 * isY;
                src[k] = ws + (isY ? WS_R_Y0 : WS_R_HADD) + jj * 1024 + C.lane * 16; ustr[k] = 8192u; ldo[k] = (unsigned)((isY ? R2_OY : R2_OH) + (jj - R2_NH * part) * 1024); act[k] = true; }
            else { src[k] = (const unsigned char*)a.out + OUT_R_GC + (C.lane & 15) * 16; ustr[k] = 256u; ldo[k] = (unsigned)R2_OC; act[k] = C.lane < 16; } }
#define R2_ISSUE(n_, slot_) do { const size_t uid_ = ((size_t)b << 10) | ((size_t)(n_) << 3) | (size_t)h; \
        _Pragma("unroll") for (int k = 0; k < R2_KMAX; ++k) { if (act[k]) __builtin_amdgcn_global_load_lds((const unsigned*)(src[k] + uid_ * ustr[k]), (LAS unsigned*)(lds + (slot_) * R2_SLOT + ldo[k]), 16, 0, 0); } } while (0)
#pragma unroll
        for (int i = 0; i < R2_NSLOT - 1; ++i) R2_ISSUE(i, i);
        int slot = R2_NSLOT - 1;
#pragma unroll 1
        for (int n = 0; n < 128; ++n) {
            asm volatile("s_waitcnt vmcnt(%0)" :: "n"((R2_NSLOT - 2) * R2_KMAX) : "memory");
            __builtin_amdgcn_s_barrier();
            const int nn = n + R2_NSLOT - 1 < 128 ? n + R2_NSLOT - 1 : 127;
            R2_ISSUE(nn, slot);
            slot = slot + 1 == R2_NSLOT ? 0 : slot + 1;
        }
        asm volatile("s_waitcnt vmcnt(0)" ::: "memory");
#undef R2_ISSUE
        return;
    }
    if (w >= R2_NCW) {
#pragma unroll 1
        for (int n = 0; n < 128; ++n) __builtin_amdgcn_s_barrier();
        return;
    }
    const int s = part * R2_NCW + w;
    u32x2* YF = (u32x2*)((unsigned char*)a.out + OUT_R_Y);
    f32x4 H[4];
#pragma unroll
    for (int mt = 0; mt < 4; ++mt) H[mt] = (f32x4){0.f, 0.f, 0.f, 0.f};
    int cslot = 0;
#pragma unroll 1
    for (int n = 0; n < 128; ++n) {
        __builtin_amdgcn_s_barrier();
        asm volatile("" ::: "memory");
        LAS unsigned char* sl = lds + cslot * R2_SLOT; cslot = cslot + 1 == R2_NSLOT ? 0 : cslot + 1;
        const bf16x8 hb0 = mkfrag(H[0], H[1]), hb1 = mkfrag(H[2], H[3]);
        const size_t uid = ((size_t)b << 10) | ((size_t)n << 3) | (size_t)h;
#pragma unroll
        for (int mt = 0; mt < 4; ++mt) {
            const bf16x8 g0 = *(const LAS bf16x8*)(sl + R2_OG + (16 * mt + li) * 144 + 16 * q), g1 = *(const LAS bf16x8*)(sl + R2_OG + (16 * mt + li) * 144 + 64 + 16 * q);
            const bf16x8 r0 = *(const LAS bf16x8*)(sl + R2_OR + (16 * mt + li) * 144 + 16 * q), r1 = *(const LAS bf16x8*)(sl + R2_OR + (16 * mt + li) * 144 + 64 + 16 * q);
            const u32x2 ha = *(const LAS u32x2*)(sl + R2_OH + ((w * 4 + mt) * 64 + C.lane) * 8), y0 = *(const LAS u32x2*)(sl + R2_OY + ((w * 4 + mt) * 64 + C.lane) * 8);
            const f32x4 gc = *(const LAS f32x4*)(sl + R2_OC + (16 * mt + 4 * q) * 4);
            f32x4 hn = gc * H[mt] + (f32x4){bf2f(ha.x & 0xffffu), __uint_as_float(ha.x & 0xffff0000u), bf2f(ha.y & 0xffffu), __uint_as_float(ha.y & 0xffff0000u)};
            hn = MFMA16(g0, hb0, hn); hn = MFMA16(g1, hb1, hn);
            f32x4 yv = (f32x4){bf2f(y0.x & 0xffffu), __uint_as_float(y0.x & 0xffff0000u), bf2f(y0.y & 0xffffu), __uint_as_float(y0.y & 0xffff0000u)};
            yv = MFMA16(hb0, r0, yv); yv = MFMA16(hb1, r1, yv);
            YF[uid * 1024 + (s * 4 + mt) * 64 + C.lane] = (u32x2){pg8::cvt_pk_bf16(yv[0], yv[1]), pg8::cvt_pk_bf16(yv[2], yv[3])};
            H[mt] = hn; }
        asm volatile("s_waitcnt lgkmcnt(0)" ::: "memory");
    }
}
__device__ __forceinline__ void rwkv_post_phase(const Ctx& C, CArgs& a) {
    LAS unsigned char* lds = C.lds; const int h = C.wave, q = C.lane >> 4, li = C.lane & 15;
    const bf16_t* P = (const bf16_t*)(a.ws + WS_P); const float* mu = a.in[I_RWKV_MU];
    LAS bf16_t* XR = (LAS bf16_t*)lds;
    LAS bf16_t* XGB = (LAS bf16_t*)(lds + 65 * 96 * 2);
    bf16x8 gf[4][3];
#pragma unroll
    for (int nt = 0; nt < 4; ++nt)
#pragma unroll
        for (int ks = 0; ks < 3; ++ks) gf[nt][ks] = *(const bf16x8*)((const bf16_t*)(a.ws + WS_TAB + TAB_G2TB) + (size_t)(h * 64 + 16 * nt + li) * 96 + 32 * ks + 8 * q);
    f32x4 gg[4], gb[4];
#pragma unroll
    for (int nt = 0; nt < 4; ++nt) { gg[nt] = *(const f32x4*)(a.in[I_RWKV_GN_G] + h * 64 + 16 * nt + 4 * q); gb[nt] = *(const f32x4*)(a.in[I_RWKV_GN_B] + h * 64 + 16 * nt + 4 * q); }
    const u32x2* YF = (const u32x2*)((const unsigned char*)a.out + OUT_R_Y); const u32x2* BVF = (const u32x2*)((const unsigned char*)a.out + OUT_R_BVF); bf16_t* MIX = (bf16_t*)(a.ws + WS_MIX);
#pragma unroll 1
    for (int u = C.bid; u < 512; u += C.nblk) {
        const size_t m0 = (size_t)u * 64; const bool seq0 = (m0 & (SEQ - 1)) == 0;
        const size_t uid = ((size_t)(u >> 7) << 10) | ((size_t)(u & 127) << 3) | (size_t)h;
        for (int i = C.tid; i < 65 * 12; i += NTHREADS) { const int j = i / 12, c8 = i % 12; u32x4 v = (u32x4){0u, 0u, 0u, 0u}; if (j > 0 || !seq0) v = *(const u32x4*)(P + (m0 - 1 + j) * NP + OC_XG + 8 * c8); *(LAS u32x4*)(XR + j * 96 + 8 * c8) = v; }
        u32x2 yf[4][4], bf[4][4];
#pragma unroll
        for (int mt = 0; mt < 4; ++mt)
#pragma unroll
            for (int nt = 0; nt < 4; ++nt) { yf[mt][nt] = YF[uid * 1024 + (nt * 4 + mt) * 64 + C.lane]; bf[mt][nt] = BVF[uid * 1024 + (nt * 4 + mt) * 64 + C.lane]; }
        __syncthreads();
        for (int i = C.tid; i < 64 * 96; i += NTHREADS) { const int t = i / 96, j = i % 96; const float cur = bf2f((unsigned)XR[(t + 1) * 96 + j]), prev = bf2f((unsigned)XR[t * 96 + j]);
            XGB[t * 104 + j] = (bf16_t)f2bf(fsigmoid(cur + (prev - cur) * mu[1600 + j])); }
        __syncthreads();
#pragma unroll
        for (int mt = 0; mt < 4; ++mt) {
            bf16x8 xf[3];
#pragma unroll
            for (int ks = 0; ks < 3; ++ks) xf[ks] = *(const LAS bf16x8*)(XGB + (16 * mt + li) * 104 + 32 * ks + 8 * q);
            f32x4 g[4], y[4]; float sm = 0.f;
#pragma unroll
            for (int nt = 0; nt < 4; ++nt) { f32x4 c4 = (f32x4){0.f, 0.f, 0.f, 0.f};
#pragma unroll
                for (int ks = 0; ks < 3; ++ks) c4 = MFMA16(gf[nt][ks], xf[ks], c4);
                g[nt] = c4;
                const u32x2 yw = yf[mt][nt]; y[nt] = (f32x4){bf2f(yw.x & 0xffffu), __uint_as_float(yw.x & 0xffff0000u), bf2f(yw.y & 0xffffu), __uint_as_float(yw.y & 0xffff0000u)};
                sm += (y[nt][0] + y[nt][1]) + (y[nt][2] + y[nt][3]); }
            { auto p1 = __builtin_amdgcn_permlane16_swap(__float_as_uint(sm), __float_as_uint(sm), false, false); sm = __uint_as_float(p1[0]) + __uint_as_float(p1[1]);
              auto p2 = __builtin_amdgcn_permlane32_swap(__float_as_uint(sm), __float_as_uint(sm), false, false); sm = __uint_as_float(p2[0]) + __uint_as_float(p2[1]); }
            const float mean = sm * (1.0f / 64.0f); float sq = 0.f;
#pragma unroll
            for (int nt = 0; nt < 4; ++nt) { y[nt] = y[nt] - mean; sq += (y[nt][0] * y[nt][0] + y[nt][1] * y[nt][1]) + (y[nt][2] * y[nt][2] + y[nt][3] * y[nt][3]); }
            { auto p1 = __builtin_amdgcn_permlane16_swap(__float_as_uint(sq), __float_as_uint(sq), false, false); sq = __uint_as_float(p1[0]) + __uint_as_float(p1[1]);
              auto p2 = __builtin_amdgcn_permlane32_swap(__float_as_uint(sq), __float_as_uint(sq), false, false); sq = __uint_as_float(p2[0]) + __uint_as_float(p2[1]); }
            const float rstd = 1.0f / sqrtf(sq * (1.0f / 64.0f) + GN_EPS);
            bf16_t* orow = MIX + (m0 + 16 * mt + li) * D + h * 64 + 4 * q;
#pragma unroll
            for (int nt = 0; nt < 4; ++nt) { const u32x2 bw = bf[mt][nt]; const f32x4 bv = (f32x4){bf2f(bw.x & 0xffffu), __uint_as_float(bw.x & 0xffff0000u), bf2f(bw.y & 0xffffu), __uint_as_float(bw.y & 0xffff0000u)};
                const f32x4 o = (y[nt] * rstd * gg[nt] + gb[nt] + bv) * g[nt];
                *(u32x2*)(orow + 16 * nt) = (u32x2){pg8::cvt_pk_bf16(o[0], o[1]), pg8::cvt_pk_bf16(o[2], o[3])}; }
        }
        __syncthreads();
    }
}
__device__ __forceinline__ void final_norm(const Ctx& C, CArgs& a) {
    const int gw = C.bid * NWAVES + C.wave, NGW = C.nblk * NWAVES; const float* ssp = (const float*)(a.ws + WS_SSP); const bf16_t* X = (const bf16_t*)(a.ws + WS_X);
    f32x4 gv[4];
#pragma unroll
    for (int j = 0; j < 4; ++j) gv[j] = *((const f32x4*)a.in[I_NORM_FINAL] + C.lane + 64 * j);
    for (int m = gw; m < M; m += 2 * NGW) { const int m2 = (m + NGW < M) ? m + NGW : m;
        const float rs = pg8::row_rstd(ssp, m), rs2 = pg8::row_rstd(ssp, m2); const u32x2* xr = (const u32x2*)(X + (size_t)m * D) + C.lane; const u32x2* xr2 = (const u32x2*)(X + (size_t)m2 * D) + C.lane;
        u32x2 b1[4], b2[4];
#pragma unroll
        for (int j = 0; j < 4; ++j) { b1[j] = xr[64 * j]; b2[j] = xr2[64 * j]; }
        f32x4* orow = (f32x4*)(a.out + (size_t)m * D) + C.lane; f32x4* orow2 = (f32x4*)(a.out + (size_t)m2 * D) + C.lane;
#pragma unroll
        for (int j = 0; j < 4; ++j) { const f32x4 v = (f32x4){bf2f(b1[j].x & 0xffffu), __uint_as_float(b1[j].x & 0xffff0000u), bf2f(b1[j].y & 0xffffu), __uint_as_float(b1[j].y & 0xffff0000u)}; orow[64 * j] = v * gv[j] * rs; }
        if (m2 != m) {
#pragma unroll
            for (int j = 0; j < 4; ++j) { const f32x4 v = (f32x4){bf2f(b2[j].x & 0xffffu), __uint_as_float(b2[j].x & 0xffff0000u), bf2f(b2[j].y & 0xffffu), __uint_as_float(b2[j].y & 0xffff0000u)}; orow2[64 * j] = v * gv[j] * rs2; } } }
}

constexpr int N_PHASES = 16;
__global__ void __launch_bounds__(NTHREADS, 2) fwd_kernel(Args args) {
    extern __shared__ __attribute__((aligned(16))) unsigned char lds_raw[];
    LAS unsigned char* const lds = (LAS unsigned char*)lds_raw;
#if ONE_LAUNCH
    constexpr int lo = 0, hi = N_PHASES;
#else
    const int lo = get_args()->ph_lo, hi = get_args()->ph_hi;
#endif
#if ONE_LAUNCH
    cg::grid_group grid = cg::this_grid();
    volatile LAS unsigned* const bst = (volatile LAS unsigned*)(lds + LDS_BYTES - 64);
    if (threadIdx.x < 16) bst[threadIdx.x] = 0u;
    __syncthreads();
    if (get_args()->ph_lo < 0) grid.sync();
    (void)xcd_barrier_post((unsigned*)(get_args()->ws + WS_CTL), bst);
#define SEAM(k) do { if ((k) + 1 < hi) { XcdBarrier xb_; xb_.bar = (unsigned*)(get_args()->ws + WS_CTL); xb_.x = xb_xcc_id(); xb_.st = (volatile LAS unsigned*)(lds + LDS_BYTES - 64); xcd_barrier(xb_); } } while (0)
#else
#define SEAM(k) do { } while (0)
#endif
#define IN(k) (lo <= (k) && (k) < hi)
    if (PHK(0) && IN(0)) { const Ctx C = mk_ctx(lds); p0_prologue(C, *get_args()); SEAM(0); }
#define LAYER_BODY(layer) { \
        const int pb = 1 + 7 * layer; \
        if (PHK(1) && IN(pb)) { \
            CArgs& A = *get_args(); unsigned char* ws = A.ws; const Ctx C = mk_ctx(lds); \
            pg8::Gemm g{(const bf16_t*)(ws + WS_X), (const bf16_t*)(ws + (layer == 0 ? WS_WIN0 : WS_WIN1)), M, NP, D}; pg8::StaticOrder S; S.init(M, NP, C.nblk, C.bid); \
            pg8::EpiProj<0> E{(bf16_t*)(ws + WS_P), NP, (const float*)(ws + WS_SSP)}; \
            pg8::gemm_phase<pg8::EpiProj<0>, pg8::StaticOrder, true, true>(C.lds, C.tid, g, S, E); \
            { const int nun = (M / 256) * (NP / 256), extra = nun % C.nblk;        \
              const int nidle = extra ? C.nblk - extra : C.nblk, me = extra ? C.bid - extra : C.bid; \
              if (me >= 0) { const int lo_ = layer == 0 ? I_IN : PER_LAYER + I_IN, hi_ = layer == 0 ? PER_LAYER + I_IN : 2 * PER_LAYER; __syncthreads(); p0_weights(C, A, lo_, hi_, me * NWAVES + C.wave, nidle * NWAVES); } } \
            SEAM(pb); \
        } \
        if (IN(pb + 1)) { \
            CArgs& A = *get_args(); const Ctx C = mk_ctx(lds); \
            if (layer == 0) { if (PHK(2)) { for (int u = C.bid; u < 256; u += C.nblk) { const Ctx Cu = mk_ctx(lds); if (PHK(12)) sgu_unit(Cu, A, u); } for (int gi = C.bid; gi < 256; gi += C.nblk) gla_a_group(lds, A, gi); } } \
            else { if (PHK(3)) { u32x4 pf[5]; PrepK K; int hcur = -1; for (int u = C.bid; u < 4096; u += C.nblk) { const Ctx Cu = mk_ctx(lds); if ((u & 7) != hcur) { hcur = u & 7; prep_load_consts(Cu, A, hcur, K); prep_load_raw(Cu, A, u, K, pf); } const int nu = (u + C.nblk < 4096) ? u + C.nblk : -1; rwkv_prep_unit(Cu, A, u, (nu >= 0 && (nu & 7) == hcur) ? nu : -1, K, pf); } } } \
            SEAM(pb + 1); \
        } \
        if (IN(pb + 2)) { \
            CArgs& A = *get_args(); const Ctx C = mk_ctx(lds); \
            if (layer == 0) { } else { if (PHK(5)) { if (C.bid < R2_NSB || C.nblk <= R2_NSB) rwkv_scan(C, A); if (C.bid >= R2_NSB || C.nblk <= R2_NSB) { const int nb = C.nblk > R2_NSB ? C.nblk - R2_NSB : C.nblk; for (int u = (C.nblk > R2_NSB ? C.bid - R2_NSB : C.bid); u < 512; u += nb) { const Ctx Cu = mk_ctx(lds); for (int rr = 0; rr < REP_CONV; ++rr) conv_unit(Cu, A, u); } } } } \
            if (layer == 1) SEAM(pb + 2); \
        } \
        if (IN(pb + 3)) { \
            CArgs& A = *get_args(); const Ctx C = mk_ctx(lds); \
            if (layer == 0) { if (PHK(6)) for (int gi = C.bid; gi < 256; gi += C.nblk) gla_c_group(lds, A, gi); } \
            else { if (PHK(7)) rwkv_post_phase(C, A); } \
            SEAM(pb + 3); \
        } \
        if (PHK(8) && IN(pb + 4)) { \
            CArgs& A = *get_args(); unsigned char* ws = A.ws; const Ctx C = mk_ctx(lds); \
            pg8::Gemm g{(const bf16_t*)(ws + WS_MIX), (const bf16_t*)(ws + (layer == 0 ? WS_WOUT0 : WS_WOUT1)), M, D, D}; pg8::StaticOrder S; S.init(M, D, C.nblk, C.bid); \
            if (layer == 0) { pg8::EpiRes<true> E{A.in[I_X], (bf16_t*)(ws + WS_X), (float*)(ws + WS_SSP)}; pg8::gemm_phase<pg8::EpiRes<true>, pg8::StaticOrder, true, true>(C.lds, C.tid, g, S, E); } \
            else { pg8::EpiRes<false> E{nullptr, (bf16_t*)(ws + WS_X), (float*)(ws + WS_SSP)}; pg8::gemm_phase<pg8::EpiRes<false>, pg8::StaticOrder, true, true>(C.lds, C.tid, g, S, E); } \
            SEAM(pb + 4); \
        } \
        if (PHK(9) && IN(pb + 5)) { \
            CArgs& A = *get_args(); unsigned char* ws = A.ws; const Ctx C = mk_ctx(lds); \
            pg8::Gemm g{(const bf16_t*)(ws + WS_X), (const bf16_t*)(ws + (layer == 0 ? WS_WUP0 : WS_WUP1)), M, FF, D}; pg8::StaticOrder S; S.init(M, FF, C.nblk, C.bid); \
            pg8::EpiProj<1> E{(bf16_t*)(ws + WS_H), FF, (const float*)(ws + WS_SSP)}; \
            pg8::gemm_phase<pg8::EpiProj<1>, pg8::StaticOrder, true, true>(C.lds, C.tid, g, S, E); \
            SEAM(pb + 5); \
        } \
        if (PHK(10) && IN(pb + 6)) { \
            CArgs& A = *get_args(); unsigned char* ws = A.ws; const Ctx C = mk_ctx(lds); \
            pg8::Gemm g{(const bf16_t*)(ws + WS_H), (const bf16_t*)(ws + (layer == 0 ? WS_WDN0 : WS_WDN1)), M, D, FF}; pg8::StaticOrder S; S.init(M, D, C.nblk, C.bid); \
            pg8::EpiRes<false> E{nullptr, (bf16_t*)(ws + WS_X), (float*)(ws + WS_SSP)}; pg8::gemm_phase<pg8::EpiRes<false>, pg8::StaticOrder, true, true>(C.lds, C.tid, g, S, E); \
            SEAM(pb + 6); \
        } \
    }
    LAYER_BODY(0)
    LAYER_BODY(1)
#undef LAYER_BODY
    if (PHK(11) && IN(15)) { const Ctx C = mk_ctx(lds); final_norm(C, *get_args()); }
#undef IN
#undef SEAM
}

extern "C" void kernel_launch(void* const* d_in, const int* in_sizes, int n_in, void* d_out, int out_size, void* d_ws, size_t ws_size, hipStream_t stream) {
    static int grid = 0;
    if (grid == 0) {
        if (n_in != 32 || in_sizes[0] != M * D || out_size != M * D || ws_size < WS_END) { fprintf(stderr, "kernel_launch: unexpected shapes (n_in %d, in0 %d, out %d, ws %zu); nothing launched\n", n_in, n_in > 0 ? in_sizes[0] : -1, out_size, ws_size); grid = -1; return; }
        int dev = 0, cus = 0, per_cu = 0;
        if (hipGetDevice(&dev) != hipSuccess || hipDeviceGetAttribute(&cus, hipDeviceAttributeMultiprocessorCount, dev) != hipSuccess) { grid = -1; return; }
        if (hipFuncSetAttribute((const void*)fwd_kernel, hipFuncAttributeMaxDynamicSharedMemorySize, LDS_BYTES) != hipSuccess) { fprintf(stderr, "kernel_launch: hipFuncSetAttribute failed\n"); grid = -1; return; }
        if (hipOccupancyMaxActiveBlocksPerMultiprocessor(&per_cu, (const void*)fwd_kernel, NTHREADS, LDS_BYTES) != hipSuccess || per_cu < 1) { fprintf(stderr, "kernel_launch: occupancy query says %d blocks per CU\n", per_cu); per_cu = 1; }
        (void)hipGetLastError();
        grid = cus;
    }
    if (grid < 0) return;
    Args a{};
    for (int i = 0; i < 32; ++i) a.in[i] = (const float*)d_in[i];
    a.out = (float*)d_out; a.ws = (unsigned char*)d_ws;
#if ONE_LAUNCH
    a.ph_lo = 0; a.ph_hi = N_PHASES;
    if (hipMemsetAsync((char*)d_ws + WS_CTL, 0, 16384, stream) != hipSuccess) { fprintf(stderr, "kernel_launch: hipMemsetAsync failed\n"); return; }
    void* kargs[] = { &a };
    hipError_t e = hipLaunchCooperativeKernel((const void*)fwd_kernel, dim3(grid), dim3(NTHREADS), kargs, LDS_BYTES, stream);
    if (e != hipSuccess) fprintf(stderr, "kernel_launch: cooperative launch failed: %s (grid %d)\n", hipGetErrorString(e), grid);
#else
    for (int ph = 0; ph < N_PHASES; ++ph) {
        a.ph_lo = ph; a.ph_hi = ph + 1;
        hipLaunchKernelGGL(fwd_kernel, dim3(grid), dim3(NTHREADS), LDS_BYTES, stream, a);
        if ((REPEAT_PH >> ph) & 1) hipLaunchKernelGGL(fwd_kernel, dim3(grid), dim3(NTHREADS), LDS_BYTES, stream, a);
    }
#endif
}
```

Baseline: 1.979 ms.

## Retune GEMM grouping, prefetch GLA/SGU loads, widen stores, rebalance conv work

Makes the GEMM workgroup-grouping size a per-phase parameter and lowers its default. Also adds write-through non-temporal stores in the projection epilogue and non-temporal loads and stores in the norm phases. GLA chunk units now prefetch the next unit's operands into registers, SGU prefetches its weight and input tiles, and narrow bf16 stores are merged into 16-byte stores with lane permutes. The conv units are rebalanced into uneven spans, the RWKV prep loop runs in reverse order, and one barrier wait is dropped. The extra prefetch registers may reduce occupancy, and the dropped wait could affect memory ordering at the barrier.

```diff
diff --git a/kernel.hip b/kernel.hip
--- a/kernel.hip
+++ b/kernel.hip
@@ -100,7 +100,7 @@
 
 namespace pg8 {
 #define PG8_LAS __attribute__((address_space(3)))
-constexpr int BM = 256, BK = 64, HALF = 128, HTB = HALF * BK * 2, STAGE_BYTES = 8 * HTB, NXCD = 8, WGM = 8;
+constexpr int BM = 256, BK = 64, HALF = 128, HTB = HALF * BK * 2, STAGE_BYTES = 8 * HTB, NXCD = 8, WGM = 4;
 __host__ __device__ __forceinline__ int lds_byte(int r, int c) { const int st = (r >> 4) * 2 + (c >> 5), rr = r & 15, cc = c & 31, ob = rr * 64 + cc * 2; return st * 1024 + (ob ^ (((ob >> 9) & 1) << 5)); }
 __host__ __device__ __forceinline__ void stage_rc(int b, int& R, int& C) { const int st = b / 1024, sb = b % 1024, swz = sb ^ (((sb >> 9) & 1) << 5); R = (st >> 1) * 16 + swz / 64; C = (st & 1) * 32 + (swz % 64) / 2; }
 __host__ __device__ __forceinline__ int perm32(int rho) { const int n = rho >> 4, i = rho & 15; return 8 * (i >> 2) + 4 * n + (i & 3); }
@@ -108,12 +108,12 @@
 struct Unit { int pm, pn; };
 struct Gemm { const bf16_t* A; const bf16_t* Bt; int M, N, K; };
 struct StaticOrder {
-    int nM, nN, nwg, G, c;
-    __host__ __device__ void init(int M_, int N_, int G_, int c_) { nM = M_ / BM; nN = N_ / BM; nwg = nM * nN; G = G_; c = c_; }
+    int nM, nN, nwg, G, c, wgm;
+    __host__ __device__ void init(int M_, int N_, int G_, int c_, int wgm_ = WGM) { nM = M_ / BM; nN = N_ / BM; nwg = nM * nN; G = G_; c = c_; wgm = wgm_; }
     __host__ __device__ bool next(int i, Unit& u) const {
         const long L = (long)i * G + c; if (L >= nwg) return false;
         int wgid = (int)L; { const int q = nwg / NXCD, r = nwg % NXCD, xcd = wgid % NXCD, off = wgid / NXCD; wgid = (xcd < r ? xcd * (q + 1) : r * (q + 1) + (xcd - r) * q) + off; }
-        const int nig = WGM * nN, gid = wgid / nig, fm = gid * WGM, gsz = (nM - fm) < WGM ? (nM - fm) : WGM;
+        const int nig = wgm * nN, gid = wgid / nig, fm = gid * wgm, gsz = (nM - fm) < wgm ? (nM - fm) : wgm;
         u.pm = fm + ((wgid % nig) % gsz); u.pn = (wgid % nig) / gsz; return true;
     }
     __device__ __forceinline__ void a_ready(const Unit&) const {}
@@ -122,6 +122,7 @@
 typedef float f32x2_t_ __attribute__((ext_vector_type(2))); typedef __bf16 bf16x2_t_ __attribute__((ext_vector_type(2)));
 __device__ __forceinline__ unsigned cvt_pk_bf16(float lo, float hi) { const f32x2_t_ v = {lo, hi}; const bf16x2_t_ b = __builtin_convertvector(v, bf16x2_t_); return __builtin_bit_cast(unsigned, b); }
 
+__device__ __forceinline__ void st16_wt(void* p, const u32x4 w) { asm volatile("s_nop 1\n\tglobal_store_dwordx4 %0, %1, off sc1 nt\n\ts_nop 1" :: "v"(p), "v"(w) : "memory"); }
 __device__ __forceinline__ float row_rstd(const float* ssp, int r) {
     const f32x4* p = (const f32x4*)(ssp + (size_t)r * 16);
     const f32x4 a = p[0], b = p[1], c = p[2], d = p[3];
@@ -164,7 +165,7 @@
 #pragma unroll
                         for (int e = 0; e < 4; ++e) { const float a = fmaxf(v0[e], 0.f), b = fmaxf(v1[e], 0.f); v0[e] = a * a; v1[e] = b * b; } }
                     u32x4 w; w.x = cvt_pk_bf16(v0[0], v0[1]); w.y = cvt_pk_bf16(v0[2], v0[3]); w.z = cvt_pk_bf16(v1[0], v1[1]); w.w = cvt_pk_bf16(v1[2], v1[3]);
-                    *(u32x4*)(rowp + bj * HALF) = w; } }
+                    st16_wt(rowp + bj * HALF, w); } }
         if (has_next) rstd_finish(raw, st);
     }
 };
@@ -369,10 +370,10 @@
             asm volatile("s_waitcnt vmcnt(0)" ::: "memory");
             const unsigned og = xb_add(&bar[XB_TOP], 1u);
             const unsigned tg = og / nx;
-            if (og + 1u == (tg + 1u) * nx) xb_add(&bar[XB_TOPGEN], 1u);
+            if (og + 1u == (tg + 1u) * nx) (void)xb_add(&bar[XB_TOPGEN], 1u);
             else XB_SPIN(xb_ld(&bar[XB_TOPGEN]) == tg, bar);
-            xb_add(&bar[XB_XGEN(b.x)], 1u);
-            asm volatile("s_waitcnt vmcnt(0)" ::: "memory");
+            (void)xb_add(&bar[XB_XGEN(b.x)], 1u);
+            asm volatile("" ::: "memory");
         } else {
             XB_SPIN(xb_ld(&bar[XB_XGEN(b.x)]) == gen, bar);
             asm volatile("s_waitcnt vmcnt(0)" ::: "memory");
@@ -457,7 +458,7 @@
         const int m2 = m + NGW; const bool has2 = m2 < M;
         const f32x4* xr = (const f32x4*)(x + (size_t)m * D) + C.lane; const f32x4* xr2 = (const f32x4*)(x + (size_t)(has2 ? m2 : m) * D) + C.lane; f32x4 v[4], v2[4]; float s = 0.f, s2 = 0.f;
 #pragma unroll
-        for (int j = 0; j < 4; ++j) { v[j] = xr[64 * j]; v2[j] = xr2[64 * j]; }
+        for (int j = 0; j < 4; ++j) { v[j] = __builtin_nontemporal_load(xr + 64 * j); v2[j] = __builtin_nontemporal_load(xr2 + 64 * j); }
 #pragma unroll
         for (int j = 0; j < 4; ++j) { s += (v[j][0] * v[j][0] + v[j][1] * v[j][1]) + (v[j][2] * v[j][2] + v[j][3] * v[j][3]); s2 += (v2[j][0] * v2[j][0] + v2[j][1] * v2[j][1]) + (v2[j][2] * v2[j][2] + v2[j][3] * v2[j][3]); }
         s = wave_sum(s); s2 = wave_sum(s2);
@@ -491,6 +492,11 @@
     { auto p = __builtin_amdgcn_permlane32_swap(__float_as_uint(v), __float_as_uint(v), false, false); v = __uint_as_float(p[0]) + __uint_as_float(p[1]); }
     return v;
 }
+__device__ __forceinline__ u32x4 widen_pair(const u32x2 a, const u32x2 b) {
+    auto rx = __builtin_amdgcn_permlane16_swap(a.x, b.x, false, false); auto ry = __builtin_amdgcn_permlane16_swap(a.y, b.y, false, false);
+    return (u32x4){rx[0], ry[0], rx[1], ry[1]};
+}
+__device__ __forceinline__ int pair_coff(int q) { return (q & 1) ? 16 + 4 * (q - 1) : 4 * q; }
 constexpr int GP_ = 72;
 __device__ __forceinline__ void gla_decay(const Ctx& C, CArgs& a, const bf16_t* P, int tok0, int h, LAS float* TOT, float (&bv)[8], float& total) {
     const int col = h * 64 + C.lane; const float ba = a.in[I_GLA_B_ALPHA][col];
@@ -539,12 +545,14 @@
     __syncthreads();
     bf16_t* ST = (bf16_t*)(a.ws + WS_GLA_ST) + (size_t)ug * 8192;
     const bf16x8 v0 = *(const LAS bf16x8*)(lds + L_VT_ + ((16 * w + li) * GP_ + 8 * q) * 2), v1 = *(const LAS bf16x8*)(lds + L_VT_ + ((16 * w + li) * GP_ + 32 + 8 * q) * 2);
+    u32x2 sw[4];
 #pragma unroll
     for (int dt = 0; dt < 4; ++dt) { f32x4 c4 = (f32x4){0.f, 0.f, 0.f, 0.f};
         c4 = MFMA16(*(const LAS bf16x8*)(lds + L_KST_ + ((16 * dt + li) * GP_ + 8 * q) * 2), v0, c4); c4 = MFMA16(*(const LAS bf16x8*)(lds + L_KST_ + ((16 * dt + li) * GP_ + 32 + 8 * q) * 2), v1, c4);
-        *(u32x2*)(ST + (16 * w + li) * 64 + 16 * dt + 4 * q) = (u32x2){pg8::cvt_pk_bf16(Srun[dt][0], Srun[dt][1]), pg8::cvt_pk_bf16(Srun[dt][2], Srun[dt][3])};
+        sw[dt] = (u32x2){pg8::cvt_pk_bf16(Srun[dt][0], Srun[dt][1]), pg8::cvt_pk_bf16(Srun[dt][2], Srun[dt][3])};
         const f32x4 dl4 = *(const LAS f32x4*)(lds + L_DLS_ + (16 * dt + 4 * q) * 4);
         Srun[dt] = Srun[dt] * dl4 + c4; }
+    { bf16_t* srow = ST + (16 * w + li) * 64 + pair_coff(q); *(u32x4*)(srow) = widen_pair(sw[0], sw[1]); *(u32x4*)(srow + 32) = widen_pair(sw[2], sw[3]); }
     __syncthreads();
 }
 __device__ __forceinline__ void gla_a_group(LAS unsigned char* ldsb, CArgs& a, int gidx) {
@@ -560,30 +568,50 @@
     for (int dt = 0; dt < 4; ++dt) *(u32x2*)(GL + (16 * w + li) * 64 + 16 * dt + 4 * q) = (u32x2){pg8::cvt_pk_bf16(Srun[dt][0], Srun[dt][1]), pg8::cvt_pk_bf16(Srun[dt][2], Srun[dt][3])};
     if (w == 0) ((float*)(a.ws + WS_GLA_GD))[gidx * 64 + C.lane] = dprod;
 }
-__device__ __forceinline__ void gla_c_unit(const Ctx& C, CArgs& a, int uid, const float (&carry)[2][8]) {
+struct GlaCRaw { unsigned q[8], k[8], z[8], v0[8], v1[8]; u32x4 st[2]; f32x4 dc0, dc1; u32x2 gw[4]; };
+__device__ __forceinline__ void gla_c_issue(const Ctx& C, CArgs& a, int uid, GlaCRaw& R) {
+    const int h = uid & 3, n = (uid >> 2) & 127, b = uid >> 9, tok0 = b * SEQ + n * 64, ug = (b * 4 + h) * 128 + n;
+    const bf16_t* P = (const bf16_t*)(a.ws + WS_P); const int q = C.lane >> 4, li = C.lane & 15, w = C.wave;
+#pragma unroll
+    for (int i = 0; i < 8; ++i) { const bf16_t* pr = P + (size_t)(tok0 + 8 * w + i) * NP + C.lane;
+        R.q[i] = pr[EC_Q + h * 64]; R.k[i] = pr[EC_K + h * 64]; R.z[i] = pr[EC_Z + h * 64]; R.v0[i] = pr[EC_V + h * 128]; R.v1[i] = pr[EC_V + h * 128 + 64]; }
+    { const u32x4* ST = (const u32x4*)((const bf16_t*)(a.ws + WS_GLA_ST) + (size_t)ug * 8192); R.st[0] = ST[C.tid]; R.st[1] = ST[C.tid + 512];
+      const f32x4* dcp = (const f32x4*)((const float*)(a.ws + WS_GLA_DL) + (size_t)ug * 64 + 8 * (C.tid & 7)); R.dc0 = dcp[0]; R.dc1 = dcp[1]; }
+#pragma unroll
+    for (int vt = 0; vt < 4; ++vt) R.gw[vt] = *(const u32x2*)(P + (size_t)(tok0 + 16 * (w & 3) + li) * NP + EC_G + h * 128 + 16 * (4 * (w >> 2) + vt) + 4 * q);
+}
+__device__ __forceinline__ void gla_c_unit(const Ctx& C, CArgs& a, int uid, int next_uid, const float (&carry)[2][8], GlaCRaw& R) {
     const int h = uid & 3, n = (uid >> 2) & 127, b = uid >> 9, tok0 = b * SEQ + n * 64;
-    const bf16_t* P = (const bf16_t*)(a.ws + WS_P);
     LAS unsigned char* lds = C.lds;
     constexpr int L_VT_ = 0, L_SB_ = 128 * GP_ * 2, L_QD_ = 2 * 128 * GP_ * 2, L_KD_ = L_QD_ + 64 * GP_ * 2, L_TOT_ = L_KD_ + 64 * GP_ * 2, L_PS_ = L_TOT_ + 2048;
     const int q = C.lane >> 4, li = C.lane & 15, w = C.wave;
-    const int ug = (b * 4 + h) * 128 + n;
-    float qv[8], kv[8];
-#pragma unroll
-    for (int i = 0; i < 8; ++i) { const bf16_t* pr = P + (size_t)(tok0 + 8 * w + i) * NP + h * 64 + C.lane; qv[i] = ldbf(pr + EC_Q); kv[i] = ldbf(pr + EC_K); }
-    { const u32x4* ST = (const u32x4*)((const bf16_t*)(a.ws + WS_GLA_ST) + (size_t)ug * 8192); const int d8 = C.tid & 7;
-      const f32x4* dcp = (const f32x4*)((const float*)(a.ws + WS_GLA_DL) + (size_t)ug * 64 + 8 * d8); const f32x4 dc0 = dcp[0], dc1 = dcp[1];
-#pragma unroll
-      for (int k = 0; k < 2; ++k) { const int p = C.tid + 512 * k, v = p >> 3; float f[8]; unpack8(ST[p], f);
-#pragma unroll
-          for (int e = 0; e < 8; ++e) f[e] += carry[k][e] * (e < 4 ? dc0[e] : dc1[e - 4]);
+    u32x2 gwv[4]; f32x4 gnv[4];
+#pragma unroll
+    for (int vt = 0; vt < 4; ++vt) { gwv[vt] = R.gw[vt]; gnv[vt] = *(const f32x4*)(a.in[I_GLA_NORM] + h * 128 + 16 * (4 * (w >> 2) + vt) + 4 * q); }
+    const float ba = a.in[I_GLA_B_ALPHA][h * 64 + C.lane];
+    { const int d8 = C.tid & 7;
+#pragma unroll
+      for (int k = 0; k < 2; ++k) { const int p = C.tid + 512 * k, v = p >> 3; float f[8]; unpack8(R.st[k], f);
+#pragma unroll
+          for (int e = 0; e < 8; ++e) f[e] += carry[k][e] * (e < 4 ? R.dc0[e] : R.dc1[e - 4]);
           *(LAS u32x4*)(lds + L_SB_ + (v * GP_ + 8 * d8) * 2) = (u32x4){pg8::cvt_pk_bf16(f[0], f[1]), pg8::cvt_pk_bf16(f[2], f[3]), pg8::cvt_pk_bf16(f[4], f[5]), pg8::cvt_pk_bf16(f[6], f[7])}; } }
-    gla_load_vt(C, P, tok0, h, lds + L_VT_);
-    float bv[8], total;
-    gla_decay(C, a, P, tok0, h, (LAS float*)(lds + L_TOT_), bv, total);
+    *(LAS u32x4*)(lds + L_VT_ + (C.lane * GP_ + 8 * w) * 2) = (u32x4){R.v0[0] | (R.v0[1] << 16), R.v0[2] | (R.v0[3] << 16), R.v0[4] | (R.v0[5] << 16), R.v0[6] | (R.v0[7] << 16)};
+    *(LAS u32x4*)(lds + L_VT_ + ((C.lane + 64) * GP_ + 8 * w) * 2) = (u32x4){R.v1[0] | (R.v1[1] << 16), R.v1[2] | (R.v1[3] << 16), R.v1[4] | (R.v1[5] << 16), R.v1[6] | (R.v1[7] << 16)};
+    float bv[8]; { LAS float* TOT = (LAS float*)(lds + L_TOT_); float pre = 0.f;
+#pragma unroll
+      for (int i = 0; i < 8; ++i) { pre += logsigmoidf_(bf2f(R.z[i]) + ba) * (1.0f / 16.0f); bv[i] = pre; }
+      TOT[w * 64 + C.lane] = pre;
+      __syncthreads();
+      float off = 0.f;
+#pragma unroll
+      for (int ww = 0; ww < 8; ++ww) { const float tv = TOT[ww * 64 + C.lane]; if (ww < w) off += tv; }
+#pragma unroll
+      for (int i = 0; i < 8; ++i) bv[i] += off; }
 #pragma unroll
     for (int i = 0; i < 8; ++i) { const int t = 8 * w + i;
-        *((LAS bf16_t*)(lds + L_QD_) + t * GP_ + C.lane) = (bf16_t)f2bf(qv[i] * 0.125f * __expf(bv[i]));
-        *((LAS bf16_t*)(lds + L_KD_) + t * GP_ + C.lane) = (bf16_t)f2bf(kv[i] * __expf(-bv[i])); }
+        *((LAS bf16_t*)(lds + L_QD_) + t * GP_ + C.lane) = (bf16_t)f2bf(bf2f(R.q[i]) * 0.125f * __expf(bv[i]));
+        *((LAS bf16_t*)(lds + L_KD_) + t * GP_ + C.lane) = (bf16_t)f2bf(bf2f(R.k[i]) * __expf(-bv[i])); }
+    if (next_uid >= 0) gla_c_issue(C, a, next_uid, R);
     __syncthreads();
     const int ct = w & 3, vh = w >> 2;
     const bf16x8 qf0 = *(const LAS bf16x8*)(lds + L_QD_ + ((16 * ct + li) * GP_ + 8 * q) * 2), qf1 = *(const LAS bf16x8*)(lds + L_QD_ + ((16 * ct + li) * GP_ + 32 + 8 * q) * 2);
@@ -609,20 +637,24 @@
     const float tot = PS[(16 * ct + li) * 2] + PS[(16 * ct + li) * 2 + 1];
     const float rstd = 1.0f / sqrtf(tot * (1.0f / 128.0f) + RMS_EPS);
     const size_t m = (size_t)(tok0 + 16 * ct + li);
-#pragma unroll
-    for (int vt = 0; vt < 4; ++vt) { const int vch = h * 128 + 16 * (4 * vh + vt) + 4 * q;
-        const u32x2 gw = *(const u32x2*)(P + m * NP + EC_G + vch); const f32x4 gn = *(const f32x4*)(a.in[I_GLA_NORM] + vch);
+    u32x2 ow[4];
+#pragma unroll
+    for (int vt = 0; vt < 4; ++vt) {
+        const u32x2 gw = gwv[vt]; const f32x4 gn = gnv[vt];
         const f32x4 gvv = (f32x4){bf2f(gw.x & 0xffffu), __uint_as_float(gw.x & 0xffff0000u), bf2f(gw.y & 0xffffu), __uint_as_float(gw.y & 0xffff0000u)};
         f32x4 r4;
 #pragma unroll
         for (int e = 0; e < 4; ++e) r4[e] = o[vt][e] * rstd * gn[e] * silu_fast(gvv[e]);
-        *(u32x2*)((bf16_t*)(a.ws + WS_MIX) + m * D + vch) = (u32x2){pg8::cvt_pk_bf16(r4[0], r4[1]), pg8::cvt_pk_bf16(r4[2], r4[3])}; }
+        ow[vt] = (u32x2){pg8::cvt_pk_bf16(r4[0], r4[1]), pg8::cvt_pk_bf16(r4[2], r4[3])}; }
+    { bf16_t* orow = (bf16_t*)(a.ws + WS_MIX) + m * D + h * 128 + 64 * vh + pair_coff(q);
+      *(u32x4*)(orow) = widen_pair(ow[0], ow[1]); *(u32x4*)(orow + 32) = widen_pair(ow[2], ow[3]); }
     __syncthreads();
 }
 __device__ __forceinline__ void gla_c_group(LAS unsigned char* ldsb, CArgs& a, int gidx) {
     const int bh = gidx >> 4, g = gidx & 15, b = bh >> 2, h = bh & 3;
-    float carry[2][8], prod[8];
+    float carry[2][8], prod[8]; GlaCRaw R;
     { const Ctx C = mk_ctx(ldsb); const int d8 = C.tid & 7;
+      gla_c_issue(C, a, (b << 9) | ((8 * g) << 2) | h, R);
 #pragma unroll
       for (int e = 0; e < 8; ++e) { carry[0][e] = 0.f; carry[1][e] = 0.f; prod[e] = 1.f; }
       for (int j0 = g - 1; j0 >= 0; j0 -= 4) {
@@ -636,7 +668,7 @@
                   for (int e = 0; e < 8; ++e) { carry[0][e] += f0[e] * prod[e]; carry[1][e] += f1[e] * prod[e]; prod[e] *= (e < 4 ? da[x][e] : db[x][e - 4]); } } }
       } }
 #pragma unroll 1
-    for (int j = 0; j < 8; ++j) { const Ctx Cu = mk_ctx(ldsb); gla_c_unit(Cu, a, (b << 9) | ((8 * g + j) << 2) | h, carry); }
+    for (int j = 0; j < 8; ++j) { const Ctx Cu = mk_ctx(ldsb); gla_c_unit(Cu, a, (b << 9) | ((8 * g + j) << 2) | h, j < 7 ? ((b << 9) | ((8 * g + j + 1) << 2) | h) : -1, carry, R); }
 }
 __device__ __forceinline__ float gelu_fast(float x) { const float u = 1.5957691216057308f * (x + 0.044715f * x * x * x); return x * fsigmoid(u); }
 __device__ __forceinline__ void sgu_unit(const Ctx& C, CArgs& a, int uid) {
@@ -646,81 +678,102 @@
     constexpr int SP = 136, L_WL = 0, L_VHT = 128 * SP * 2, L_STS = 2 * 128 * SP * 2;
     LAS float* STS = (LAS float*)(lds + L_STS);
     const int q = C.lane >> 4, li = C.lane & 15, w = C.wave;
-#pragma unroll 4
-    for (int i = 0; i < 16; ++i) { const int t = 16 * w + i; const u32x4 wv = *(const u32x4*)(P + (size_t)(tok0 + t) * NP + EC_SV + 8 * C.lane); float f[8]; unpack8(wv, f); float s = 0.f;
+    u32x4 wr[4], sr[4];
+#define SGU_ISSUE(g_) do { const unsigned char* wsrc_ = a.ws + WS_TAB + TAB_SGUW + (size_t)(g_) * 32768; \
+        _Pragma("unroll") for (int k = 0; k < 4; ++k) { const int p_ = C.tid + 512 * k; wr[k] = *(const u32x4*)(wsrc_ + p_ * 16); } \
+        _Pragma("unroll") for (int k = 0; k < 4; ++k) { const int it_ = C.tid + 512 * k, sx_ = it_ >> 4, c8_ = it_ & 15; sr[k] = *(const u32x4*)(P + (size_t)(tok0 + sx_) * NP + EC_SV + (g_) * 128 + 8 * c8_); } } while (0)
+    { u32x4 st[16];
+#pragma unroll
+      for (int i = 0; i < 16; ++i) st[i] = *(const u32x4*)(P + (size_t)(tok0 + 16 * w + i) * NP + EC_SV + 8 * C.lane);
+      SGU_ISSUE(0);
+#pragma unroll
+      for (int i = 0; i < 16; ++i) { const int t = 16 * w + i; float f[8]; unpack8(st[i], f); float s = 0.f;
 #pragma unroll
         for (int j = 0; j < 8; ++j) { f[j] = gelu_fast(f[j]); s += f[j]; }
         const float mean = wave_sum_dpp(s) * (1.0f / 512.0f); float qq = 0.f;
 #pragma unroll
         for (int j = 0; j < 8; ++j) { const float d = f[j] - mean; qq += d * d; }
         const float var = wave_sum_dpp(qq) * (1.0f / 512.0f);
-        if (C.lane == 0) { STS[2 * t] = mean; STS[2 * t + 1] = 1.0f / sqrtf(var + LN_EPS); } }
+        if (C.lane == 0) { STS[2 * t] = mean; STS[2 * t + 1] = 1.0f / sqrtf(var + LN_EPS); } } }
     __syncthreads();
 #pragma unroll 1
     for (int g = 0; g < 4; ++g) {
-        { const unsigned char* wsrc = a.ws + WS_TAB + TAB_SGUW + (size_t)g * 32768;
-#pragma unroll
-          for (int k = 0; k < 4; ++k) { const int p = C.tid + 512 * k, row = p >> 4, c16 = p & 15; *(LAS u32x4*)(lds + L_WL + row * (SP * 2) + c16 * 16) = *(const u32x4*)(wsrc + p * 16); } }
-#pragma unroll
-        for (int k = 0; k < 4; ++k) { const int it = C.tid + 512 * k, sx = it >> 4, c8 = it & 15; const u32x4 wv = *(const u32x4*)(P + (size_t)(tok0 + sx) * NP + EC_SV + g * 128 + 8 * c8); float f[8]; unpack8(wv, f);
+#pragma unroll
+        for (int k = 0; k < 4; ++k) { const int p = C.tid + 512 * k, row = p >> 4, c16 = p & 15; *(LAS u32x4*)(lds + L_WL + row * (SP * 2) + c16 * 16) = wr[k]; }
+#pragma unroll
+        for (int k = 0; k < 4; ++k) { const int it = C.tid + 512 * k, sx = it >> 4, c8 = it & 15; float f[8]; unpack8(sr[k], f);
             const float mean = STS[2 * sx], rstd = STS[2 * sx + 1]; const float* lg = a.in[I_SGU_LN_G] + g * 128 + 8 * c8; const float* lb = a.in[I_SGU_LN_B] + g * 128 + 8 * c8;
-#pragma unroll
-            for (int j = 0; j < 8; ++j) *((LAS bf16_t*)(lds + L_VHT) + (8 * c8 + j) * SP + sx) = (bf16_t)f2bf((gelu_fast(f[j]) - mean) * rstd * lg[j] + lb[j]); }
+            const int sxs = (sx & 7) | ((((sx >> 3) ^ ((c8 >> 1) & 7))) << 3);
+#pragma unroll
+            for (int j = 0; j < 8; ++j) *((LAS bf16_t*)(lds + L_VHT) + (8 * c8 + j) * SP + sxs) = (bf16_t)f2bf((gelu_fast(f[j]) - mean) * rstd * lg[j] + lb[j]); }
+        const int ct4 = w >> 2;
+        u32x2 uu[2][4]; float bias2[2];
+#pragma unroll
+        for (int tp = 0; tp < 2; ++tp) { const int tt = tp == 0 ? (w & 3) : 7 - (w & 3); const size_t m = (size_t)(tok0 + 16 * tt + li); bias2[tp] = a.in[I_SGU_B][g * 128 + 16 * tt + li];
+#pragma unroll
+            for (int ct = 0; ct < 4; ++ct) uu[tp][ct] = *(const u32x2*)(P + m * NP + EC_U + g * 128 + 16 * (4 * ct4 + ct) + 4 * q); }
+        if (g < 3) SGU_ISSUE(g + 1);
         __syncthreads();
-        const int ct4 = w >> 2;
 #pragma unroll
         for (int tp = 0; tp < 2; ++tp) { const int tt = tp == 0 ? (w & 3) : 7 - (w & 3); const int nks = (tt + 2) >> 1;
             bf16x8 wf[4];
 #pragma unroll
             for (int ks = 0; ks < 4; ++ks) if (ks < nks) wf[ks] = *(const LAS bf16x8*)(lds + L_WL + ((16 * tt + li) * SP + 32 * ks + 8 * q) * 2);
-            const size_t m = (size_t)(tok0 + 16 * tt + li); const float bias = a.in[I_SGU_B][g * 128 + 16 * tt + li];
+            const size_t m = (size_t)(tok0 + 16 * tt + li); const float bias = bias2[tp];
+            u32x2 ow[4];
 #pragma unroll
             for (int ct = 0; ct < 4; ++ct) { const int ctile = 4 * ct4 + ct; f32x4 acc = (f32x4){0.f, 0.f, 0.f, 0.f};
 #pragma unroll
-                for (int ks = 0; ks < 4; ++ks) if (ks < nks) acc = MFMA16(*(const LAS bf16x8*)(lds + L_VHT + ((16 * ctile + li) * SP + 32 * ks + 8 * q) * 2), wf[ks], acc);
-                const int ch = g * 128 + 16 * ctile + 4 * q;
-                const u32x2 uw = *(const u32x2*)(P + m * NP + EC_U + ch);
+                for (int ks = 0; ks < 4; ++ks) if (ks < nks) acc = MFMA16(*(const LAS bf16x8*)(lds + L_VHT + ((16 * ctile + li) * SP + 8 * ((4 * ks + q) ^ (ctile & 7))) * 2), wf[ks], acc);
+                const u32x2 uw = uu[tp][ct];
                 const f32x4 uv = (f32x4){bf2f(uw.x & 0xffffu), __uint_as_float(uw.x & 0xffff0000u), bf2f(uw.y & 0xffffu), __uint_as_float(uw.y & 0xffff0000u)};
                 f32x4 o;
 #pragma unroll
                 for (int e = 0; e < 4; ++e) o[e] = (acc[e] + bias) * gelu_fast(uv[e]);
-                *(u32x2*)(MIX + m * D + 512 + ch) = (u32x2){pg8::cvt_pk_bf16(o[0], o[1]), pg8::cvt_pk_bf16(o[2], o[3])}; } }
+                ow[ct] = (u32x2){pg8::cvt_pk_bf16(o[0], o[1]), pg8::cvt_pk_bf16(o[2], o[3])}; }
+            { bf16_t* orow = MIX + m * D + 512 + g * 128 + 64 * ct4 + pair_coff(q);
+              *(u32x4*)(orow) = widen_pair(ow[0], ow[1]); *(u32x4*)(orow + 32) = widen_pair(ow[2], ow[3]); } }
         __syncthreads();
     }
+#undef SGU_ISSUE
 }
 
 __device__ __forceinline__ float lerp_tok(const bf16_t* P, size_t m, int col, float mu) {
     const float cur = ldbf(P + m * NP + col); const float prev = ((m & (SEQ - 1)) != 0) ? ldbf(P + (m - 1) * NP + col) : 0.f;
     return cur + (prev - cur) * mu;
 }
-__device__ __forceinline__ void conv_unit(const Ctx& C, CArgs& a, int uid) {
-    const int b = uid >> 7, i64 = uid & 127, t0 = i64 * 64; const size_t mb = (size_t)b * SEQ;
+constexpr int CV_ZR = 118;
+__device__ __forceinline__ void conv_unit(const Ctx& C, CArgs& a, int b, int t0, int T) {
+    const size_t mb = (size_t)b * SEQ; const int nrows = T + 30;
     const bf16_t* P = (const bf16_t*)(a.ws + WS_P); bf16_t* MIX = (bf16_t*)(a.ws + WS_MIX);
-    LAS bf16_t* Z = (LAS bf16_t*)C.lds; LAS float* YG = (LAS float*)(C.lds + 94 * 512 * 2);
-#pragma unroll
-    for (int bt = 0; bt < 2; ++bt) {
-        u32x4 wa[6], wg[6];
-#pragma unroll
-        for (int k = 0; k < 6; ++k) { const int i = C.tid + 512 * (6 * bt + k); const int j = i >> 6, c8 = i & 63, t = t0 - 30 + j; wa[k] = (u32x4){0u, 0u, 0u, 0u}; wg[k] = wa[k];
-            if (i < 94 * 64 && t >= 0) { const bf16_t* pr = P + (mb + t) * NP; wa[k] = *(const u32x4*)(pr + OC_CA + 8 * c8); wg[k] = *(const u32x4*)(pr + OC_CG + 8 * c8); } }
-#pragma unroll
-        for (int k = 0; k < 6; ++k) { const int i = C.tid + 512 * (6 * bt + k); const int j = i >> 6, c8 = i & 63;
-            if (i < 94 * 64) { float fa[8], fg[8]; unpack8(wa[k], fa); unpack8(wg[k], fg); u32x4 o;
+    LAS bf16_t* Z = (LAS bf16_t*)C.lds; LAS float* YG = (LAS float*)(C.lds + CV_ZR * 512 * 2);
+    static_assert(CV_ZR * 1024 + 8 * 512 * 4 <= LDS_BYTES - 64, "conv LDS");
+    u32x4 wa[2][3], wg[2][3];
+#define CV_ISSUE(bt_) do { _Pragma("unroll") for (int k = 0; k < 3; ++k) { const int i = C.tid + 512 * (3 * (bt_) + k); const int j = i >> 6, c8 = i & 63, t = t0 - 30 + j; \
+            wa[(bt_) & 1][k] = (u32x4){0u, 0u, 0u, 0u}; wg[(bt_) & 1][k] = (u32x4){0u, 0u, 0u, 0u}; \
+            if (j < nrows && t >= 0) { const bf16_t* pr = P + (mb + t) * NP; wa[(bt_) & 1][k] = __builtin_nontemporal_load((const u32x4*)(pr + OC_CA + 8 * c8)); wg[(bt_) & 1][k] = __builtin_nontemporal_load((const u32x4*)(pr + OC_CG + 8 * c8)); } } } while (0)
+    CV_ISSUE(0);
+#pragma unroll
+    for (int bt = 0; bt < 5; ++bt) {
+        if (bt < 4) CV_ISSUE(bt + 1);
+#pragma unroll
+        for (int k = 0; k < 3; ++k) { const int i = C.tid + 512 * (3 * bt + k); const int j = i >> 6, c8 = i & 63;
+            if (j < nrows) { float fa[8], fg[8]; unpack8(wa[bt & 1][k], fa); unpack8(wg[bt & 1][k], fg); u32x4 o;
                 o.x = pk2(fa[0] * fsigmoid(fg[0]), fa[1] * fsigmoid(fg[1])); o.y = pk2(fa[2] * fsigmoid(fg[2]), fa[3] * fsigmoid(fg[3]));
                 o.z = pk2(fa[4] * fsigmoid(fg[4]), fa[5] * fsigmoid(fg[5])); o.w = pk2(fa[6] * fsigmoid(fg[6]), fa[7] * fsigmoid(fg[7]));
                 *(LAS u32x4*)(Z + j * 512 + 8 * c8) = o; } }
     }
+#undef CV_ISSUE
     __syncthreads();
     const int c = C.tid; float w[31];
     { const f32x4* wp = (const f32x4*)((const float*)(a.ws + WS_TAB + TAB_CWT) + c * 32);
 #pragma unroll
       for (int j = 0; j < 8; ++j) { const f32x4 v = wp[j]; w[4 * j] = v[0]; w[4 * j + 1] = v[1]; w[4 * j + 2] = v[2]; if (j < 7) w[4 * j + 3] = v[3]; } }
     const float cb = a.in[I_CONV_B][c];
-    float lg[8], lb[8];
-#pragma unroll
-    for (int k = 0; k < 8; ++k) { lg[k] = a.in[I_CONV_LN_G][C.lane + 64 * k]; lb[k] = a.in[I_CONV_LN_B][C.lane + 64 * k]; }
+    f32x4 lg0 = *(const f32x4*)(a.in[I_CONV_LN_G] + 8 * C.lane), lg1 = *(const f32x4*)(a.in[I_CONV_LN_G] + 8 * C.lane + 4), lb0 = *(const f32x4*)(a.in[I_CONV_LN_B] + 8 * C.lane), lb1 = *(const f32x4*)(a.in[I_CONV_LN_B] + 8 * C.lane + 4);
+    const int ngrp = (T + 7) >> 3;
 #pragma unroll 1
-    for (int grp = 0; grp < 8; ++grp) {
+    for (int grp = 0; grp < ngrp; ++grp) {
         float zw[38];
 #pragma unroll
         for (int j = 0; j < 38; ++j) zw[j] = bf2f((unsigned)Z[(8 * grp + j) * 512 + c]);
@@ -730,16 +783,17 @@
             for (int j = 0; j < 31; ++j) y += w[j] * zw[q + j];
             YG[q * 512 + c] = y; }
         __syncthreads();
-        { float v[8]; float s = 0.f;
-#pragma unroll
-          for (int k = 0; k < 8; ++k) { v[k] = YG[C.wave * 512 + C.lane + 64 * k]; s += v[k]; }
-          const float mean = wave_sum_dpp(s) * (1.0f / 512.0f); float q2 = 0.f;
-#pragma unroll
-          for (int k = 0; k < 8; ++k) { v[k] -= mean; q2 += v[k] * v[k]; }
+        if (8 * grp + C.wave < T) { const int tk = C.wave;
+          const f32x4 v0 = *(const LAS f32x4*)(YG + tk * 512 + 8 * C.lane), v1 = *(const LAS f32x4*)(YG + tk * 512 + 8 * C.lane + 4);
+          const float s = ((v0[0] + v0[1]) + (v0[2] + v0[3])) + ((v1[0] + v1[1]) + (v1[2] + v1[3]));
+          const float mean = wave_sum_dpp(s) * (1.0f / 512.0f);
+          const f32x4 d0 = v0 - mean, d1 = v1 - mean;
+          const float q2 = ((d0[0] * d0[0] + d0[1] * d0[1]) + (d0[2] * d0[2] + d0[3] * d0[3])) + ((d1[0] * d1[0] + d1[1] * d1[1]) + (d1[2] * d1[2] + d1[3] * d1[3]));
           const float rstd = 1.0f / sqrtf(wave_sum_dpp(q2) * (1.0f / 512.0f) + LN_EPS);
-          const size_t m = mb + t0 + 8 * grp + C.wave;
-#pragma unroll
-          for (int k = 0; k < 8; ++k) MIX[m * D + 512 + C.lane + 64 * k] = (bf16_t)f2bf(silu_fast(v[k] * rstd * lg[k] + lb[k])); }
+          const size_t m = mb + t0 + 8 * grp + tk;
+          const f32x4 o0 = d0 * rstd * lg0 + lb0, o1 = d1 * rstd * lg1 + lb1;
+          u32x4 ow; ow.x = pk2(silu_fast(o0[0]), silu_fast(o0[1])); ow.y = pk2(silu_fast(o0[2]), silu_fast(o0[3])); ow.z = pk2(silu_fast(o1[0]), silu_fast(o1[1])); ow.w = pk2(silu_fast(o1[2]), silu_fast(o1[3]));
+          *(u32x4*)(MIX + m * D + 512 + 8 * C.lane) = ow; }
         __syncthreads();
     }
 }
@@ -934,6 +988,7 @@
     __syncthreads();
     {
         const int outp = w >> 1, half = w & 1;
+        u32x2 keep[4];
 #pragma unroll
         for (int mm = 0; mm < 2; ++mm) { const int mt = 2 * half + mm;
             if (outp == 0 || outp == 2) {
@@ -953,7 +1008,7 @@
             } else {
                 const int ab0 = outp == 1 ? L_BT : L_ARB, ab1 = outp == 1 ? L_KT : L_ARK;
                 const bf16x8 a00 = ldfrag(lds, ab0, 16 * mt + li, 8 * q), a01 = ldfrag(lds, ab0, 16 * mt + li, 32 + 8 * q), a10 = ldfrag(lds, ab1, 16 * mt + li, 8 * q), a11 = ldfrag(lds, ab1, 16 * mt + li, 32 + 8 * q);
-                u32x2* dst = (u32x2*)(a.ws + (outp == 1 ? WS_R_HADD : WS_R_Y0)) + (size_t)uid * 1024;
+                u32x4* dst = (u32x4*)(a.ws + (outp == 1 ? WS_R_HADD : WS_R_Y0)) + (size_t)uid * 512;
 #pragma unroll
                 for (int nt = 0; nt < 4; ++nt) { f32x4 c4 = (f32x4){0.f, 0.f, 0.f, 0.f};
                     if (outp == 1) { c4 = MFMA16(a00, ldfrag(lds, L_U0T, 16 * nt + li, 8 * q), c4); c4 = MFMA16(a01, ldfrag(lds, L_U0T, 16 * nt + li, 32 + 8 * q), c4);
@@ -961,45 +1016,64 @@
                     else {
                                      c4 = MFMA16(ldfrag(lds, L_U0T, 16 * nt + li, 8 * q), a00, c4); c4 = MFMA16(ldfrag(lds, L_U0T, 16 * nt + li, 32 + 8 * q), a01, c4);
                                      c4 = MFMA16(ldfrag(lds, L_VT, 16 * nt + li, 8 * q), a10, c4); c4 = MFMA16(ldfrag(lds, L_VT, 16 * nt + li, 32 + 8 * q), a11, c4); }
-                    dst[(nt * 4 + mt) * 64 + C.lane] = (u32x2){pg8::cvt_pk_bf16(c4[0], c4[1]), pg8::cvt_pk_bf16(c4[2], c4[3])}; }
+                    const u32x2 rv = (u32x2){pg8::cvt_pk_bf16(c4[0], c4[1]), pg8::cvt_pk_bf16(c4[2], c4[3])};
+                    if (mm == 0) keep[nt] = rv; else dst[(nt * 2 + half) * 64 + C.lane] = (u32x4){keep[nt].x, keep[nt].y, rv.x, rv.y}; }
             } }
-        { const int nt = w >> 1; u32x2* bvf = (u32x2*)((unsigned char*)a.out + OUT_R_BVF) + (size_t)uid * 1024;
-#pragma unroll
-          for (int mm = 0; mm < 2; ++mm) { const int mt = 2 * (w & 1) + mm; bvf[(nt * 4 + mt) * 64 + C.lane] = *(const LAS u32x2*)(lds + L_BV + ((16 * mt + li) * RP + 16 * nt + 4 * q) * 2); } }
-    }
-    __syncthreads();
-}
+        { const int nt = w >> 1; u32x4* bvf = (u32x4*)((unsigned char*)a.out + OUT_R_BVF) + (size_t)uid * 512;
+          const u32x2 b0 = *(const LAS u32x2*)(lds + L_BV + ((16 * (2 * (w & 1)) + li) * RP + 16 * nt + 4 * q) * 2), b1 = *(const LAS u32x2*)(lds + L_BV + ((16 * (2 * (w & 1) + 1) + li) * RP + 16 * nt + 4 * q) * 2);
+          bvf[(nt * 2 + (w & 1)) * 64 + C.lane] = (u32x4){b0.x, b0.y, b1.x, b1.y}; }
+    }
+    __syncthreads();
+}
+#ifndef WGM_IN
+#define WGM_IN 4
+#endif
+#ifndef WGM_UP
+#define WGM_UP 4
+#endif
+#ifndef WGM_N4
+#define WGM_N4 2
+#endif
 #ifndef R2_SPLIT
 #define R2_SPLIT 2
 #endif
-constexpr int R2_NSB = 32 * R2_SPLIT, R2_NCW = 4 / R2_SPLIT, R2_NH = 2 * R2_NCW, R2_NJ = 18 + 2 * R2_NH + 1, R2_KMAX = (R2_NJ + 3) / 4;
-constexpr int R2_OG = 0, R2_OR = 9216, R2_OH = 18432, R2_OY = R2_OH + R2_NH * 1024, R2_OC = R2_OY + R2_NH * 1024, R2_SLOT = R2_OC + 256;
-constexpr int R2_NSLOT = (LDS_BYTES - 64) / R2_SLOT < 8 ? (LDS_BYTES - 64) / R2_SLOT : 8;
+#ifndef R2_AUX
+#define R2_AUX 0
+#endif
+#ifndef R2_HELP
+#define R2_HELP 1
+#endif
+static_assert(!R2_HELP || R2_SPLIT == 2, "helper waves: 2 idle waves, 4 KiB of H_add per chunk");
+constexpr int R2_NSB = 32 * R2_SPLIT, R2_NCW = 4 / R2_SPLIT, R2_NH = 2 * R2_NCW, R2_NHD = R2_HELP ? 0 : R2_NH, R2_NJ = 16 + R2_NHD + 1, R2_KMAX = (R2_NJ + 3) / 4;
+constexpr int R2_OG = 0, R2_OR = 8192, R2_OC = 16384, R2_SLOT = R2_OC + 256;
+constexpr int R2_HSZ = R2_NH * 1024, R2_NHS = 3;
+constexpr int R2_NSLOT = (LDS_BYTES - 64 - R2_NHS * R2_HSZ) / R2_SLOT < 8 ? (LDS_BYTES - 64 - R2_NHS * R2_HSZ) / R2_SLOT : 8;
+constexpr int R2_HR = R2_NSLOT * R2_SLOT;
+static_assert(R2_HELP == 1, "the H_add ring is filled by the helper waves");
 static_assert(R2_NSLOT >= 3 && (R2_NSLOT - 2) * R2_KMAX <= 63, "R2 ring");
 __device__ __forceinline__ void rwkv_scan(const Ctx& C, CArgs& a) {
     if (C.bid >= R2_NSB) return;
-    const int bh = C.bid / R2_SPLIT, part = C.bid % R2_SPLIT, b = bh >> 3, h = bh & 7, q = C.lane >> 4, li = C.lane & 15, w = C.wave;
+    const int h = C.bid & 7, rest_ = C.bid >> 3, part = rest_ % R2_SPLIT, b = rest_ / R2_SPLIT, q = C.lane >> 4, li = C.lane & 15, w = C.wave;
     LAS unsigned char* lds = C.lds;
     unsigned char* ws = a.ws;
     if (w >= 4) {
         const int lw = w - 4;
         const unsigned char* src[R2_KMAX]; unsigned ustr[R2_KMAX]; unsigned ldo[R2_KMAX]; bool act[R2_KMAX];
-#pragma unroll
-        for (int k = 0; k < R2_KMAX; ++k) { int j = lw + 4 * k; if (j >= R2_NJ) j = 18;
-            if (j >= 18 && j < 18 + 2 * R2_NH) j = (j < 18 + R2_NH) ? 18 + R2_NH * part + (j - 18) : 26 + R2_NH * part + (j - 18 - R2_NH); else if (j >= 18) j = 34;
-            if (j < 18) { const int isR = j >= 9, jj = j - 9 * isR, p = 64 * jj + C.lane, row = p / 9; int c16 = p % 9; if (c16 > 7) c16 = 7;
+        const bool full = (R2_NJ % 4 == 0) || lw < (R2_NJ % 4);
+#pragma unroll
+        for (int k = 0; k < R2_KMAX; ++k) { const int j = lw + 4 * k;
+            if (j < 16) { const int isR = j >= 8, jj = j - 8 * isR, p = 64 * jj + C.lane, row = p >> 3, c16 = (p & 7) ^ ((row >> 1) & 7);
                 src[k] = ws + (isR ? WS_R_RP : WS_R_GP) + row * 128 + c16 * 16; ustr[k] = 8192u; ldo[k] = (unsigned)((isR ? R2_OR : R2_OG) + jj * 1024); act[k] = true; }
-            else if (j < 34) { const int isY = j >= 26, jj = j - 18 - 8 * isY;
-                src[k] = ws + (isY ? WS_R_Y0 : WS_R_HADD) + jj * 1024 + C.lane * 16; ustr[k] = 8192u; ldo[k] = (unsigned)((isY ? R2_OY : R2_OH) + (jj - R2_NH * part) * 1024); act[k] = true; }
-            else { src[k] = (const unsigned char*)a.out + OUT_R_GC + (C.lane & 15) * 16; ustr[k] = 256u; ldo[k] = (unsigned)R2_OC; act[k] = C.lane < 16; } }
+            else { src[k] = (const unsigned char*)a.out + OUT_R_GC + (C.lane & 15) * 16; ustr[k] = 256u; ldo[k] = (unsigned)R2_OC; act[k] = (C.lane < 16) && (j < R2_NJ); } }
 #define R2_ISSUE(n_, slot_) do { const size_t uid_ = ((size_t)b << 10) | ((size_t)(n_) << 3) | (size_t)h; \
-        _Pragma("unroll") for (int k = 0; k < R2_KMAX; ++k) { if (act[k]) __builtin_amdgcn_global_load_lds((const unsigned*)(src[k] + uid_ * ustr[k]), (LAS unsigned*)(lds + (slot_) * R2_SLOT + ldo[k]), 16, 0, 0); } } while (0)
+        _Pragma("unroll") for (int k = 0; k < R2_KMAX; ++k) { if (act[k]) __builtin_amdgcn_global_load_lds((const unsigned*)(src[k] + uid_ * ustr[k]), (LAS unsigned*)(lds + (slot_) * R2_SLOT + ldo[k]), 16, 0, R2_AUX); } } while (0)
 #pragma unroll
         for (int i = 0; i < R2_NSLOT - 1; ++i) R2_ISSUE(i, i);
         int slot = R2_NSLOT - 1;
 #pragma unroll 1
         for (int n = 0; n < 128; ++n) {
-            asm volatile("s_waitcnt vmcnt(%0)" :: "n"((R2_NSLOT - 2) * R2_KMAX) : "memory");
+            if (full) asm volatile("s_waitcnt vmcnt(%0)" :: "n"((R2_NSLOT - 2) * R2_KMAX) : "memory");
+            else asm volatile("s_waitcnt vmcnt(%0)" :: "n"((R2_NSLOT - 2) * (R2_KMAX - 1)) : "memory");
             __builtin_amdgcn_s_barrier();
             const int nn = n + R2_NSLOT - 1 < 128 ? n + R2_NSLOT - 1 : 127;
             R2_ISSUE(nn, slot);
@@ -1010,34 +1084,64 @@
         return;
     }
     if (w >= R2_NCW) {
+#if R2_HELP
+        const int hl = (w - R2_NCW) * 64 + C.lane;
+        const unsigned char* hsrc = ws + WS_R_HADD + (size_t)(R2_NH * part) * 1024 + hl * 16;
+        u32x4 hq[4][2];
+#define R2_HLOAD(d_, n_) do { const size_t uid_ = ((size_t)b << 10) | ((size_t)((n_) < 128 ? (n_) : 127) << 3) | (size_t)h; \
+        hq[d_][0] = __builtin_nontemporal_load((const u32x4*)(hsrc + uid_ * 8192)); hq[d_][1] = __builtin_nontemporal_load((const u32x4*)(hsrc + uid_ * 8192 + 2048)); } while (0)
+#define R2_HPUT(d_, slot_) do { LAS unsigned char* hd_ = lds + R2_HR + (slot_) * R2_HSZ + hl * 16; *(LAS u32x4*)(hd_) = hq[d_][0]; *(LAS u32x4*)(hd_ + 2048) = hq[d_][1]; } while (0)
+#pragma unroll
+        for (int d = 0; d < 4; ++d) R2_HLOAD(d, d);
+        R2_HPUT(0, 0); R2_HLOAD(0, 4);
+        int wslot = 1;
+#pragma unroll 1
+        for (int n0 = 0; n0 < 128; n0 += 4) {
+#pragma unroll
+            for (int r = 0; r < 4; ++r) { const int n = n0 + r;
+                asm volatile("s_waitcnt lgkmcnt(0)" ::: "memory");
+                __builtin_amdgcn_s_barrier();
+                if (n + 1 < 128) R2_HPUT((r + 1) & 3, wslot);
+                R2_HLOAD((r + 1) & 3, n + 5);
+                wslot = wslot + 1 == R2_NHS ? 0 : wslot + 1; }
+        }
+#undef R2_HLOAD
+#undef R2_HPUT
+        return;
+#else
 #pragma unroll 1
         for (int n = 0; n < 128; ++n) __builtin_amdgcn_s_barrier();
         return;
+#endif
     }
     const int s = part * R2_NCW + w;
-    u32x2* YF = (u32x2*)((unsigned char*)a.out + OUT_R_Y);
+    u32x4* YF = (u32x4*)((unsigned char*)a.out + OUT_R_Y);
+    u32x2 ykeep = (u32x2){0u, 0u};
     f32x4 H[4];
 #pragma unroll
     for (int mt = 0; mt < 4; ++mt) H[mt] = (f32x4){0.f, 0.f, 0.f, 0.f};
-    int cslot = 0;
+    int cslot = 0, hslot = 0;
 #pragma unroll 1
     for (int n = 0; n < 128; ++n) {
         __builtin_amdgcn_s_barrier();
         asm volatile("" ::: "memory");
         LAS unsigned char* sl = lds + cslot * R2_SLOT; cslot = cslot + 1 == R2_NSLOT ? 0 : cslot + 1;
+        LAS unsigned char* hsl = lds + R2_HR + hslot * R2_HSZ; hslot = hslot + 1 == R2_NHS ? 0 : hslot + 1;
         const bf16x8 hb0 = mkfrag(H[0], H[1]), hb1 = mkfrag(H[2], H[3]);
         const size_t uid = ((size_t)b << 10) | ((size_t)n << 3) | (size_t)h;
 #pragma unroll
         for (int mt = 0; mt < 4; ++mt) {
-            const bf16x8 g0 = *(const LAS bf16x8*)(sl + R2_OG + (16 * mt + li) * 144 + 16 * q), g1 = *(const LAS bf16x8*)(sl + R2_OG + (16 * mt + li) * 144 + 64 + 16 * q);
-            const bf16x8 r0 = *(const LAS bf16x8*)(sl + R2_OR + (16 * mt + li) * 144 + 16 * q), r1 = *(const LAS bf16x8*)(sl + R2_OR + (16 * mt + li) * 144 + 64 + 16 * q);
-            const u32x2 ha = *(const LAS u32x2*)(sl + R2_OH + ((w * 4 + mt) * 64 + C.lane) * 8), y0 = *(const LAS u32x2*)(sl + R2_OY + ((w * 4 + mt) * 64 + C.lane) * 8);
+            const int x0 = (q ^ (li >> 1)) * 16, x1 = ((4 + q) ^ (li >> 1)) * 16;
+            const bf16x8 g0 = *(const LAS bf16x8*)(sl + R2_OG + (16 * mt + li) * 128 + x0), g1 = *(const LAS bf16x8*)(sl + R2_OG + (16 * mt + li) * 128 + x1);
+            const bf16x8 r0 = *(const LAS bf16x8*)(sl + R2_OR + (16 * mt + li) * 128 + x0), r1 = *(const LAS bf16x8*)(sl + R2_OR + (16 * mt + li) * 128 + x1);
+            const u32x2 ha = *(const LAS u32x2*)(hsl + ((w * 2 + (mt >> 1)) * 64 + C.lane) * 16 + (mt & 1) * 8);
             const f32x4 gc = *(const LAS f32x4*)(sl + R2_OC + (16 * mt + 4 * q) * 4);
             f32x4 hn = gc * H[mt] + (f32x4){bf2f(ha.x & 0xffffu), __uint_as_float(ha.x & 0xffff0000u), bf2f(ha.y & 0xffffu), __uint_as_float(ha.y & 0xffff0000u)};
             hn = MFMA16(g0, hb0, hn); hn = MFMA16(g1, hb1, hn);
-            f32x4 yv = (f32x4){bf2f(y0.x & 0xffffu), __uint_as_float(y0.x & 0xffff0000u), bf2f(y0.y & 0xffffu), __uint_as_float(y0.y & 0xffff0000u)};
+            f32x4 yv = (f32x4){0.f, 0.f, 0.f, 0.f};
             yv = MFMA16(hb0, r0, yv); yv = MFMA16(hb1, r1, yv);
-            YF[uid * 1024 + (s * 4 + mt) * 64 + C.lane] = (u32x2){pg8::cvt_pk_bf16(yv[0], yv[1]), pg8::cvt_pk_bf16(yv[2], yv[3])};
+            { const u32x2 yw = (u32x2){pg8::cvt_pk_bf16(yv[0], yv[1]), pg8::cvt_pk_bf16(yv[2], yv[3])};
+              if ((mt & 1) == 0) ykeep = yw; else YF[uid * 512 + (s * 2 + (mt >> 1)) * 64 + C.lane] = (u32x4){ykeep.x, ykeep.y, yw.x, yw.y}; }
             H[mt] = hn; }
         asm volatile("s_waitcnt lgkmcnt(0)" ::: "memory");
     }
@@ -1055,17 +1159,19 @@
     f32x4 gg[4], gb[4];
 #pragma unroll
     for (int nt = 0; nt < 4; ++nt) { gg[nt] = *(const f32x4*)(a.in[I_RWKV_GN_G] + h * 64 + 16 * nt + 4 * q); gb[nt] = *(const f32x4*)(a.in[I_RWKV_GN_B] + h * 64 + 16 * nt + 4 * q); }
-    const u32x2* YF = (const u32x2*)((const unsigned char*)a.out + OUT_R_Y); const u32x2* BVF = (const u32x2*)((const unsigned char*)a.out + OUT_R_BVF); bf16_t* MIX = (bf16_t*)(a.ws + WS_MIX);
+    const u32x4* YF = (const u32x4*)((const unsigned char*)a.out + OUT_R_Y); const u32x4* BVF = (const u32x4*)((const unsigned char*)a.out + OUT_R_BVF); bf16_t* MIX = (bf16_t*)(a.ws + WS_MIX);
 #pragma unroll 1
     for (int u = C.bid; u < 512; u += C.nblk) {
         const size_t m0 = (size_t)u * 64; const bool seq0 = (m0 & (SEQ - 1)) == 0;
         const size_t uid = ((size_t)(u >> 7) << 10) | ((size_t)(u & 127) << 3) | (size_t)h;
         for (int i = C.tid; i < 65 * 12; i += NTHREADS) { const int j = i / 12, c8 = i % 12; u32x4 v = (u32x4){0u, 0u, 0u, 0u}; if (j > 0 || !seq0) v = *(const u32x4*)(P + (m0 - 1 + j) * NP + OC_XG + 8 * c8); *(LAS u32x4*)(XR + j * 96 + 8 * c8) = v; }
-        u32x2 yf[4][4], bf[4][4];
-#pragma unroll
-        for (int mt = 0; mt < 4; ++mt)
-#pragma unroll
-            for (int nt = 0; nt < 4; ++nt) { yf[mt][nt] = YF[uid * 1024 + (nt * 4 + mt) * 64 + C.lane]; bf[mt][nt] = BVF[uid * 1024 + (nt * 4 + mt) * 64 + C.lane]; }
+        u32x2 yf[4][4], y0f[4][4], bf[4][4]; const u32x4* Y0F = (const u32x4*)(a.ws + WS_R_Y0);
+#pragma unroll
+        for (int mp = 0; mp < 2; ++mp)
+#pragma unroll
+            for (int nt = 0; nt < 4; ++nt) { const size_t fi = uid * 512 + (nt * 2 + mp) * 64 + C.lane; const u32x4 ya = __builtin_nontemporal_load(YF + fi), yb = __builtin_nontemporal_load(Y0F + fi), bb = __builtin_nontemporal_load(BVF + fi);
+                yf[2 * mp][nt] = (u32x2){ya.x, ya.y}; yf[2 * mp + 1][nt] = (u32x2){ya.z, ya.w}; y0f[2 * mp][nt] = (u32x2){yb.x, yb.y}; y0f[2 * mp + 1][nt] = (u32x2){yb.z, yb.w};
+                bf[2 * mp][nt] = (u32x2){bb.x, bb.y}; bf[2 * mp + 1][nt] = (u32x2){bb.z, bb.w}; }
         __syncthreads();
         for (int i = C.tid; i < 64 * 96; i += NTHREADS) { const int t = i / 96, j = i % 96; const float cur = bf2f((unsigned)XR[(t + 1) * 96 + j]), prev = bf2f((unsigned)XR[t * 96 + j]);
             XGB[t * 104 + j] = (bf16_t)f2bf(fsigmoid(cur + (prev - cur) * mu[1600 + j])); }
@@ -1081,7 +1187,8 @@
 #pragma unroll
                 for (int ks = 0; ks < 3; ++ks) c4 = MFMA16(gf[nt][ks], xf[ks], c4);
                 g[nt] = c4;
-                const u32x2 yw = yf[mt][nt]; y[nt] = (f32x4){bf2f(yw.x & 0xffffu), __uint_as_float(yw.x & 0xffff0000u), bf2f(yw.y & 0xffffu), __uint_as_float(yw.y & 0xffff0000u)};
+                const u32x2 yw = yf[mt][nt], y0w = y0f[mt][nt];
+                y[nt] = (f32x4){bf2f(yw.x & 0xffffu) + bf2f(y0w.x & 0xffffu), __uint_as_float(yw.x & 0xffff0000u) + __uint_as_float(y0w.x & 0xffff0000u), bf2f(yw.y & 0xffffu) + bf2f(y0w.y & 0xffffu), __uint_as_float(yw.y & 0xffff0000u) + __uint_as_float(y0w.y & 0xffff0000u)};
                 sm += (y[nt][0] + y[nt][1]) + (y[nt][2] + y[nt][3]); }
             { auto p1 = __builtin_amdgcn_permlane16_swap(__float_as_uint(sm), __float_as_uint(sm), false, false); sm = __uint_as_float(p1[0]) + __uint_as_float(p1[1]);
               auto p2 = __builtin_amdgcn_permlane32_swap(__float_as_uint(sm), __float_as_uint(sm), false, false); sm = __uint_as_float(p2[0]) + __uint_as_float(p2[1]); }
@@ -1091,11 +1198,13 @@
             { auto p1 = __builtin_amdgcn_permlane16_swap(__float_as_uint(sq), __float_as_uint(sq), false, false); sq = __uint_as_float(p1[0]) + __uint_as_float(p1[1]);
               auto p2 = __builtin_amdgcn_permlane32_swap(__float_as_uint(sq), __float_as_uint(sq), false, false); sq = __uint_as_float(p2[0]) + __uint_as_float(p2[1]); }
             const float rstd = 1.0f / sqrtf(sq * (1.0f / 64.0f) + GN_EPS);
-            bf16_t* orow = MIX + (m0 + 16 * mt + li) * D + h * 64 + 4 * q;
+            bf16_t* orow = MIX + (m0 + 16 * mt + li) * D + h * 64 + pair_coff(q);
+            u32x2 ow[4];
 #pragma unroll
             for (int nt = 0; nt < 4; ++nt) { const u32x2 bw = bf[mt][nt]; const f32x4 bv = (f32x4){bf2f(bw.x & 0xffffu), __uint_as_float(bw.x & 0xffff0000u), bf2f(bw.y & 0xffffu), __uint_as_float(bw.y & 0xffff0000u)};
                 const f32x4 o = (y[nt] * rstd * gg[nt] + gb[nt] + bv) * g[nt];
-                *(u32x2*)(orow + 16 * nt) = (u32x2){pg8::cvt_pk_bf16(o[0], o[1]), pg8::cvt_pk_bf16(o[2], o[3])}; }
+                ow[nt] = (u32x2){pg8::cvt_pk_bf16(o[0], o[1]), pg8::cvt_pk_bf16(o[2], o[3])}; }
+            *(u32x4*)(orow) = widen_pair(ow[0], ow[1]); *(u32x4*)(orow + 32) = widen_pair(ow[2], ow[3]);
         }
         __syncthreads();
     }
@@ -1109,13 +1218,13 @@
         const float rs = pg8::row_rstd(ssp, m), rs2 = pg8::row_rstd(ssp, m2); const u32x2* xr = (const u32x2*)(X + (size_t)m * D) + C.lane; const u32x2* xr2 = (const u32x2*)(X + (size_t)m2 * D) + C.lane;
         u32x2 b1[4], b2[4];
 #pragma unroll
-        for (int j = 0; j < 4; ++j) { b1[j] = xr[64 * j]; b2[j] = xr2[64 * j]; }
+        for (int j = 0; j < 4; ++j) { b1[j] = __builtin_nontemporal_load(xr + 64 * j); b2[j] = __builtin_nontemporal_load(xr2 + 64 * j); }
         f32x4* orow = (f32x4*)(a.out + (size_t)m * D) + C.lane; f32x4* orow2 = (f32x4*)(a.out + (size_t)m2 * D) + C.lane;
 #pragma unroll
-        for (int j = 0; j < 4; ++j) { const f32x4 v = (f32x4){bf2f(b1[j].x & 0xffffu), __uint_as_float(b1[j].x & 0xffff0000u), bf2f(b1[j].y & 0xffffu), __uint_as_float(b1[j].y & 0xffff0000u)}; orow[64 * j] = v * gv[j] * rs; }
+        for (int j = 0; j < 4; ++j) { const f32x4 v = (f32x4){bf2f(b1[j].x & 0xffffu), __uint_as_float(b1[j].x & 0xffff0000u), bf2f(b1[j].y & 0xffffu), __uint_as_float(b1[j].y & 0xffff0000u)}; __builtin_nontemporal_store(v * gv[j] * rs, orow + 64 * j); }
         if (m2 != m) {
 #pragma unroll
-            for (int j = 0; j < 4; ++j) { const f32x4 v = (f32x4){bf2f(b2[j].x & 0xffffu), __uint_as_float(b2[j].x & 0xffff0000u), bf2f(b2[j].y & 0xffffu), __uint_as_float(b2[j].y & 0xffff0000u)}; orow2[64 * j] = v * gv[j] * rs2; } } }
+            for (int j = 0; j < 4; ++j) { const f32x4 v = (f32x4){bf2f(b2[j].x & 0xffffu), __uint_as_float(b2[j].x & 0xffff0000u), bf2f(b2[j].y & 0xffffu), __uint_as_float(b2[j].y & 0xffff0000u)}; __builtin_nontemporal_store(v * gv[j] * rs2, orow2 + 64 * j); } } }
 }
 
 constexpr int N_PHASES = 16;
@@ -1144,7 +1253,7 @@
         const int pb = 1 + 7 * layer; \
         if (PHK(1) && IN(pb)) { \
             CArgs& A = *get_args(); unsigned char* ws = A.ws; const Ctx C = mk_ctx(lds); \
-            pg8::Gemm g{(const bf16_t*)(ws + WS_X), (const bf16_t*)(ws + (layer == 0 ? WS_WIN0 : WS_WIN1)), M, NP, D}; pg8::StaticOrder S; S.init(M, NP, C.nblk, C.bid); \
+            pg8::Gemm g{(const bf16_t*)(ws + WS_X), (const bf16_t*)(ws + (layer == 0 ? WS_WIN0 : WS_WIN1)), M, NP, D}; pg8::StaticOrder S; S.init(M, NP, C.nblk, C.bid, WGM_IN); \
             pg8::EpiProj<0> E{(bf16_t*)(ws + WS_P), NP, (const float*)(ws + WS_SSP)}; \
             pg8::gemm_phase<pg8::EpiProj<0>, pg8::StaticOrder, true, true>(C.lds, C.tid, g, S, E); \
             { const int nun = (M / 256) * (NP / 256), extra = nun % C.nblk;        \
@@ -1155,12 +1264,16 @@
         if (IN(pb + 1)) { \
             CArgs& A = *get_args(); const Ctx C = mk_ctx(lds); \
             if (layer == 0) { if (PHK(2)) { for (int u = C.bid; u < 256; u += C.nblk) { const Ctx Cu = mk_ctx(lds); if (PHK(12)) sgu_unit(Cu, A, u); } for (int gi = C.bid; gi < 256; gi += C.nblk) gla_a_group(lds, A, gi); } } \
-            else { if (PHK(3)) { u32x4 pf[5]; PrepK K; int hcur = -1; for (int u = C.bid; u < 4096; u += C.nblk) { const Ctx Cu = mk_ctx(lds); if ((u & 7) != hcur) { hcur = u & 7; prep_load_consts(Cu, A, hcur, K); prep_load_raw(Cu, A, u, K, pf); } const int nu = (u + C.nblk < 4096) ? u + C.nblk : -1; rwkv_prep_unit(Cu, A, u, (nu >= 0 && (nu & 7) == hcur) ? nu : -1, K, pf); } } } \
+            else { if (PHK(3)) { u32x4 pf[5]; PrepK K; int hcur = -1;   \
+                for (int u = C.bid + ((4095 - C.bid) / C.nblk) * C.nblk; u >= 0; u -= C.nblk) { const Ctx Cu = mk_ctx(lds); if ((u & 7) != hcur) { hcur = u & 7; prep_load_consts(Cu, A, hcur, K); prep_load_raw(Cu, A, u, K, pf); } const int nu = u - C.nblk; rwkv_prep_unit(Cu, A, u, (nu >= 0 && (nu & 7) == hcur) ? nu : -1, K, pf); } } } \
             SEAM(pb + 1); \
         } \
         if (IN(pb + 2)) { \
             CArgs& A = *get_args(); const Ctx C = mk_ctx(lds); \
-            if (layer == 0) { } else { if (PHK(5)) { if (C.bid < R2_NSB || C.nblk <= R2_NSB) rwkv_scan(C, A); if (C.bid >= R2_NSB || C.nblk <= R2_NSB) { const int nb = C.nblk > R2_NSB ? C.nblk - R2_NSB : C.nblk; for (int u = (C.nblk > R2_NSB ? C.bid - R2_NSB : C.bid); u < 512; u += nb) { const Ctx Cu = mk_ctx(lds); for (int rr = 0; rr < REP_CONV; ++rr) conv_unit(Cu, A, u); } } } } \
+            if (layer == 0) { } else { if (PHK(5)) { if (C.bid < R2_NSB || C.nblk <= R2_NSB) rwkv_scan(C, A); if (C.bid >= R2_NSB || C.nblk <= R2_NSB) { const int nb = C.nblk > R2_NSB ? C.nblk - R2_NSB : C.nblk; if (C.nblk - R2_NSB == 192) {   \
+                    for (int u = C.bid - R2_NSB; u < 384; u += 192) { const Ctx Cu = mk_ctx(lds); const int b_ = u / 96, u96 = u % 96, tri = u96 / 3, r_ = u96 % 3; \
+                        for (int rr = 0; rr < REP_CONV; ++rr) conv_unit(Cu, A, b_, tri * 256 + (r_ == 0 ? 0 : r_ == 1 ? 86 : 171), r_ == 0 ? 86 : 85); } } \
+                else for (int u = (C.nblk > R2_NSB ? C.bid - R2_NSB : C.bid); u < 512; u += nb) { const Ctx Cu = mk_ctx(lds); conv_unit(Cu, A, u >> 7, (u & 127) * 64, 64); } } } } \
             if (layer == 1) SEAM(pb + 2); \
         } \
         if (IN(pb + 3)) { \
@@ -1171,21 +1284,21 @@
         } \
         if (PHK(8) && IN(pb + 4)) { \
             CArgs& A = *get_args(); unsigned char* ws = A.ws; const Ctx C = mk_ctx(lds); \
-            pg8::Gemm g{(const bf16_t*)(ws + WS_MIX), (const bf16_t*)(ws + (layer == 0 ? WS_WOUT0 : WS_WOUT1)), M, D, D}; pg8::StaticOrder S; S.init(M, D, C.nblk, C.bid); \
+            pg8::Gemm g{(const bf16_t*)(ws + WS_MIX), (const bf16_t*)(ws + (layer == 0 ? WS_WOUT0 : WS_WOUT1)), M, D, D}; pg8::StaticOrder S; S.init(M, D, C.nblk, C.bid, WGM_N4); \
             if (layer == 0) { pg8::EpiRes<true> E{A.in[I_X], (bf16_t*)(ws + WS_X), (float*)(ws + WS_SSP)}; pg8::gemm_phase<pg8::EpiRes<true>, pg8::StaticOrder, true, true>(C.lds, C.tid, g, S, E); } \
             else { pg8::EpiRes<false> E{nullptr, (bf16_t*)(ws + WS_X), (float*)(ws + WS_SSP)}; pg8::gemm_phase<pg8::EpiRes<false>, pg8::StaticOrder, true, true>(C.lds, C.tid, g, S, E); } \
             SEAM(pb + 4); \
         } \
         if (PHK(9) && IN(pb + 5)) { \
             CArgs& A = *get_args(); unsigned char* ws = A.ws; const Ctx C = mk_ctx(lds); \
-            pg8::Gemm g{(const bf16_t*)(ws + WS_X), (const bf16_t*)(ws + (layer == 0 ? WS_WUP0 : WS_WUP1)), M, FF, D}; pg8::StaticOrder S; S.init(M, FF, C.nblk, C.bid); \
+            pg8::Gemm g{(const bf16_t*)(ws + WS_X), (const bf16_t*)(ws + (layer == 0 ? WS_WUP0 : WS_WUP1)), M, FF, D}; pg8::StaticOrder S; S.init(M, FF, C.nblk, C.bid, WGM_UP); \
             pg8::EpiProj<1> E{(bf16_t*)(ws + WS_H), FF, (const float*)(ws + WS_SSP)}; \
             pg8::gemm_phase<pg8::EpiProj<1>, pg8::StaticOrder, true, true>(C.lds, C.tid, g, S, E); \
             SEAM(pb + 5); \
         } \
         if (PHK(10) && IN(pb + 6)) { \
             CArgs& A = *get_args(); unsigned char* ws = A.ws; const Ctx C = mk_ctx(lds); \
-            pg8::Gemm g{(const bf16_t*)(ws + WS_H), (const bf16_t*)(ws + (layer == 0 ? WS_WDN0 : WS_WDN1)), M, D, FF}; pg8::StaticOrder S; S.init(M, D, C.nblk, C.bid); \
+            pg8::Gemm g{(const bf16_t*)(ws + WS_H), (const bf16_t*)(ws + (layer == 0 ? WS_WDN0 : WS_WDN1)), M, D, FF}; pg8::StaticOrder S; S.init(M, D, C.nblk, C.bid, WGM_N4); \
             pg8::EpiRes<false> E{nullptr, (bf16_t*)(ws + WS_X), (float*)(ws + WS_SSP)}; pg8::gemm_phase<pg8::EpiRes<false>, pg8::StaticOrder, true, true>(C.lds, C.tid, g, S, E); \
             SEAM(pb + 6); \
         } \
```

Measured after the change: 1.856 ms. -6.2%, faster.
